# Kernel optimization log

Measured on AMD Instinct MI355X. Metric: run time of the kernel, lower is better.

Reference implementation:

```python
"""One inference step of a YOCO-style hybrid decoder trunk (DEPTH layers) for a prompt group and a sample group sharing the same weights.

Layer pattern: the first DEPTH//2 layers use a gated DeltaNet token mixer (mixer A). After the last A layer, including its channel mixer, ONE shared set of native-sparse-attention keys/values is projected from the residual stream. Every later layer uses native sparse attention (mixer B: compressed-block, selected-block top-k and sliding-window branches, merged by sigmoid gates). B layers read that shared K/V through their own query/gate projections. Every layer ends with a PEER product-key expert-retrieval channel mixer. There is a pre-RMSNorm before each sub-layer, and QK-norm plus ALiBi inside NSA.

Inputs:
  x_prompt   (BATCH, SEQ, D_MODEL)          positions 0..SEQ-1 of new sequences
  x_sample   (DEC_BATCH, DEC_SEQ, D_MODEL)  positions PAST_LEN..PAST_LEN+DEC_SEQ-1
  cache_kv   (N_POOL, PAGE_SIZE, 4, NSA_KV_HEADS, NSA_DH)  paged shared NSA rows
             slots: [raw compression key, raw compression value, QK-normed selection key, selection value]
  cache_win  (DEC_BATCH, min(WINDOW, PAST_LEN), 2, NSA_KV_HEADS, NSA_DH)  last window rows
             slots: [QK-normed window key, window value]
  state_gdn  (N_A_LAYERS, DEC_BATCH, GDN_HEADS, GDN_DK, GDN_DV)  delta-rule matrices
  state_conv (N_A_LAYERS, DEC_BATCH, CONV_W-1, GDN_CONV_DIM)     last pre-conv q|k|v rows
  page_table (DEC_BATCH, PAST_LEN // PAGE_SIZE) int32 logical -> physical page
  followed by the weights.
Output tuple:
  y_prompt       (BATCH, SEQ, D_MODEL)
  y_sample       (DEC_BATCH, DEC_SEQ, D_MODEL)
  kv_rows_prompt (BATCH, SEQ, 4, NSA_KV_HEADS, NSA_DH)
  win_prompt     (BATCH, min(WINDOW, SEQ), 2, NSA_KV_HEADS, NSA_DH)
  gdn_prompt     (N_A_LAYERS, BATCH, GDN_HEADS, GDN_DK, GDN_DV)
  conv_prompt    (N_A_LAYERS, BATCH, CONV_W-1, GDN_CONV_DIM)
  kv_rows_sample (DEC_BATCH, DEC_SEQ, 4, NSA_KV_HEADS, NSA_DH)
  win_sample     (DEC_BATCH, min(WINDOW, PAST_LEN), 2, NSA_KV_HEADS, NSA_DH)
  gdn_sample     (N_A_LAYERS, DEC_BATCH, GDN_HEADS, GDN_DK, GDN_DV)
  conv_sample    (N_A_LAYERS, DEC_BATCH, CONV_W-1, GDN_CONV_DIM)
"""
import jax, jax.numpy as jnp
from jax import lax

D_MODEL = 1024
BATCH = 2
SEQ = 8192
DEPTH = 2
DEC_BATCH = 32
DEC_SEQ = 4
PAST_LEN = 8192
PAGE_SIZE = 128

N_A_LAYERS = DEPTH // 2
N_B_LAYERS = DEPTH - N_A_LAYERS
GDN_HEADS = 8
GDN_DK = 128
GDN_DV = 128
GDN_QK_DIM = GDN_HEADS * GDN_DK
GDN_V_DIM = GDN_HEADS * GDN_DV
GDN_CONV_DIM = 2 * GDN_QK_DIM + GDN_V_DIM
GDN_PROJ = GDN_CONV_DIM + GDN_V_DIM + 2 * GDN_HEADS
CONV_W = 4
GDN_CHUNK = 64
NSA_HEADS = 16
NSA_KV_HEADS = 4
NSA_HPG = NSA_HEADS // NSA_KV_HEADS
NSA_DH = D_MODEL // NSA_HEADS
CMP_BLOCK = 32
CMP_STRIDE = 16
CMP_HIDDEN = NSA_DH
SEL_BLOCK = 64
N_SEL = 16
WINDOW = 512
Q_BLOCK = 128
NSA_QG = NSA_HEADS * NSA_DH + 3 * NSA_HEADS
NSA_KV_PROJ = 6 * NSA_KV_HEADS * NSA_DH
PEER_HEADS = 8
PEER_DQ = 256
PEER_HALF = PEER_DQ // 2
N_KEYS = 128
N_EXPERTS = N_KEYS * N_KEYS
PEER_TOPK = 16
PEER_TOKEN_BLOCK = 128
EPS = 1e-6
NEG = -1e30
BIG = 1e30


def rmsnorm(x, gain):
    xf = x.astype(jnp.float32)
    y = xf * lax.rsqrt(jnp.mean(xf * xf, axis=-1, keepdims=True) + EPS)
    return (y * gain.astype(jnp.float32)).astype(x.dtype)


def l2norm(x):
    xf = x.astype(jnp.float32)
    return xf * lax.rsqrt(jnp.sum(xf * xf, axis=-1, keepdims=True) + EPS)


def masked_softmax(s, mask):
    s = jnp.where(mask, s, NEG)
    m = jnp.max(s, axis=-1, keepdims=True)
    p = jnp.exp(s - m) * mask
    return p / jnp.maximum(jnp.sum(p, axis=-1, keepdims=True), 1e-30)


def alibi_slopes():
    h = jnp.arange(1, NSA_HEADS + 1, dtype=jnp.float32)
    return jnp.exp2(-8.0 * h / NSA_HEADS).reshape(NSA_KV_HEADS, NSA_HPG)


def short_conv(u, buf0, w):
    L = u.shape[1]
    buf = jnp.concatenate([buf0.astype(u.dtype), u], axis=1)
    y = sum(buf[:, i:i + L] * w[i] for i in range(CONV_W))
    return jax.nn.silu(y), buf[:, L:]


def gated_delta_rule(q, k, v, g, beta, s0):
    Bsz, L, H, DK = q.shape
    C = GDN_CHUNK if L % GDN_CHUNK == 0 else L
    n = L // C

    def chunks(t):
        t = t.reshape((Bsz, n, C, H) + t.shape[3:])
        return jnp.moveaxis(t, (1, 3), (0, 2))

    qc, kc, vc, gc, bc = chunks(q), chunks(k), chunks(v), chunks(g), chunks(beta)
    gcum = jnp.cumsum(gc, axis=-1)
    idx = jnp.arange(C)
    lower = idx[:, None] >= idx[None, :]
    strict = idx[:, None] > idx[None, :]
    diff = gcum[..., :, None] - gcum[..., None, :]
    decay = jnp.where(lower, jnp.exp(jnp.where(lower, diff, 0.0)), 0.0)
    kb = kc * bc[..., None]
    a_mat = jnp.where(strict, jnp.einsum('nbhik,nbhjk->nbhij', kb, kc) * decay, 0.0)
    eye = jnp.eye(C, dtype=jnp.float32)
    t_mat = lax.linalg.triangular_solve(eye + a_mat, jnp.broadcast_to(eye, a_mat.shape),
                                        left_side=True, lower=True, unit_diagonal=True)
    u = t_mat @ (vc * bc[..., None])
    w = t_mat @ (kb * jnp.exp(gcum)[..., None])
    qk = jnp.where(lower, jnp.einsum('nbhik,nbhjk->nbhij', qc, kc) * decay, 0.0)

    def step(S, xs):
        q_i, k_i, u_i, w_i, g_i, qk_i = xs
        v_new = u_i - w_i @ S
        o = (q_i * jnp.exp(g_i)[..., None]) @ S + qk_i @ v_new
        g_last = g_i[..., -1]
        k_dec = k_i * jnp.exp(g_last[..., None] - g_i)[..., None]
        S = S * jnp.exp(g_last)[..., None, None] + jnp.einsum('bhck,bhcv->bhkv', k_dec, v_new)
        return S, o

    S, o = lax.scan(step, s0, (qc, kc, u, w, gcum, qk))
    o = jnp.moveaxis(o, (0, 2), (1, 3)).reshape(Bsz, L, H, v.shape[-1])
    return o, S


def gdn_mixer(h, s0, conv0, w_in, conv_w, a_log, dt_bias, o_gain, w_out):
    B, L, _ = h.shape
    proj = h @ w_in
    qkv, conv_state = short_conv(proj[..., :GDN_CONV_DIM], conv0, conv_w)
    z = proj[..., GDN_CONV_DIM:GDN_CONV_DIM + GDN_V_DIM].reshape(B, L, GDN_HEADS, GDN_DV)
    a = proj[..., GDN_CONV_DIM + GDN_V_DIM:GDN_CONV_DIM + GDN_V_DIM + GDN_HEADS].astype(jnp.float32)
    b = proj[..., GDN_CONV_DIM + GDN_V_DIM + GDN_HEADS:].astype(jnp.float32)
    q = l2norm(qkv[..., :GDN_QK_DIM].reshape(B, L, GDN_HEADS, GDN_DK)) * (GDN_DK ** -0.5)
    k = l2norm(qkv[..., GDN_QK_DIM:2 * GDN_QK_DIM].reshape(B, L, GDN_HEADS, GDN_DK))
    v = qkv[..., 2 * GDN_QK_DIM:].reshape(B, L, GDN_HEADS, GDN_DV).astype(jnp.float32)
    g = -jnp.exp(a_log.astype(jnp.float32)) * jax.nn.softplus(a + dt_bias.astype(jnp.float32))
    beta = jax.nn.sigmoid(b)
    o, s_new = gated_delta_rule(q, k, v, g, beta, s0.astype(jnp.float32))
    o = rmsnorm(o, o_gain) * jax.nn.silu(z.astype(jnp.float32))
    return o.reshape(B, L, GDN_V_DIM).astype(h.dtype) @ w_out, s_new, conv_state


def peer(h, w_q, sub_keys, u, v):
    shape = h.shape
    flat = h.reshape(-1, D_MODEL)
    n = flat.shape[0]
    blk = PEER_TOKEN_BLOCK
    nb = -(-n // blk)
    flat = jnp.pad(flat, ((0, nb * blk - n), (0, 0))).reshape(nb, blk, D_MODEL)

    def block(hb):
        q = (hb @ w_q).reshape(blk, PEER_HEADS, 2, PEER_HALF)
        s = jnp.einsum('thpd,hpkd->thpk', q, sub_keys, preferred_element_type=jnp.float32)
        s1, i1 = lax.top_k(s[:, :, 0], PEER_TOPK)
        s2, i2 = lax.top_k(s[:, :, 1], PEER_TOPK)
        cand = (s1[..., :, None] + s2[..., None, :]).reshape(blk, PEER_HEADS, PEER_TOPK * PEER_TOPK)
        cidx = (i1[..., :, None] * N_KEYS + i2[..., None, :]).reshape(blk, PEER_HEADS, PEER_TOPK * PEER_TOPK)
        top_s, pos = lax.top_k(cand, PEER_TOPK)
        eidx = jnp.take_along_axis(cidx, pos, axis=-1)
        gate = jax.nn.softmax(top_s, axis=-1)
        ue = u[eidx]
        ve = v[eidx]
        act = jax.nn.gelu(jnp.einsum('td,thkd->thk', hb, ue, preferred_element_type=jnp.float32))
        return jnp.einsum('thk,thkd->td', (gate * act).astype(ve.dtype), ve,
                          preferred_element_type=jnp.float32)

    out = lax.map(block, flat).reshape(nb * blk, D_MODEL)[:n]
    return out.reshape(shape).astype(h.dtype)


def shared_kv_rows(x, kv_ln, kv_w, k_gain):
    B, L, _ = x.shape
    kv = (rmsnorm(x, kv_ln) @ kv_w).reshape(B, L, 6, NSA_KV_HEADS, NSA_DH)
    k_sel = rmsnorm(kv[:, :, 2], k_gain[1])
    k_win = rmsnorm(kv[:, :, 4], k_gain[2])
    rows = jnp.stack([kv[:, :, 0], kv[:, :, 1], k_sel, kv[:, :, 3]], axis=2)
    win = jnp.stack([k_win, kv[:, :, 5]], axis=2)
    return rows, win


def compress(seq, w1, pe, w2):
    B, T, G, Dh = seq.shape
    n_chunk = T // CMP_STRIDE
    c = seq[:, :n_chunk * CMP_STRIDE].reshape(B, n_chunk, CMP_STRIDE, G, Dh)
    first = jnp.einsum('bcrgd,rdh->bcgh', c, w1[:CMP_STRIDE])
    second = jnp.einsum('bcrgd,rdh->bcgh', c, w1[CMP_STRIDE:])
    pe_term = jnp.einsum('rd,rdh->h', pe, w1)
    hid = jax.nn.gelu(first[:, :-1] + second[:, 1:] + pe_term)
    return jnp.einsum('bcgh,hd->bcgd', hid, w2)


def nsa_context(rows, win_all, win_pos0, q_block, band_len, k_gain, phi_w1, phi_pe, phi_w2):
    B, T = rows.shape[:2]
    k_cmp = rmsnorm(compress(rows[:, :, 0], phi_w1[0], phi_pe[0], phi_w2[0]), k_gain[0])
    v_cmp = compress(rows[:, :, 1], phi_w1[1], phi_pe[1], phi_w2[1])
    n_cmp = k_cmp.shape[1]
    cmp_start = jnp.arange(n_cmp, dtype=jnp.int32) * CMP_STRIDE
    cmp_end = cmp_start + CMP_BLOCK - 1
    n_sel = -(-T // SEL_BLOCK)
    sel = jnp.pad(rows[:, :, 2:], ((0, 0), (0, n_sel * SEL_BLOCK - T), (0, 0), (0, 0), (0, 0)))
    sel = sel.reshape(B, n_sel, SEL_BLOCK, 2, NSA_KV_HEADS, NSA_DH).transpose(3, 0, 4, 1, 2, 5)
    sel_start = jnp.arange(n_sel, dtype=jnp.int32) * SEL_BLOCK
    overlap = ((cmp_start[:, None] < sel_start[None, :] + SEL_BLOCK)
               & (cmp_end[:, None] >= sel_start[None, :])).astype(jnp.float32)
    return (k_cmp, v_cmp, cmp_end, sel[0], sel[1], overlap,
            win_all[:, :, 0], win_all[:, :, 1], win_pos0, q_block, band_len)


def nsa_mixer(h, pos0, ctx, w_qg, q_gain, w_out):
    k_cmp, v_cmp, cmp_end, k_sel, v_sel, overlap, k_win, v_win, win_pos0, q_block, band_len = ctx
    B, L, _ = h.shape
    G, HPG, DH = NSA_KV_HEADS, NSA_HPG, NSA_DH
    nb = L // q_block
    proj = h @ w_qg
    q = rmsnorm(proj[..., :NSA_HEADS * DH].reshape(B, L, G, HPG, DH), q_gain)
    gates = jax.nn.sigmoid(proj[..., NSA_HEADS * DH:].astype(jnp.float32)).reshape(B, L, 3, G, HPG)
    q_b = q.reshape(B, nb, q_block, G, HPG, DH).swapaxes(0, 1)
    g_b = gates.reshape(B, nb, q_block, 3, G, HPG).swapaxes(0, 1)
    t_b = (pos0 + jnp.arange(L, dtype=jnp.int32)).reshape(nb, q_block)
    starts = jnp.arange(nb, dtype=jnp.int32) * q_block
    slopes = alibi_slopes()[None, None, :, :, None]
    n_sel = k_sel.shape[2]
    k_top = min(N_SEL, n_sel)
    blk_ids = jnp.arange(n_sel, dtype=jnp.int32)
    bi = jnp.arange(B)[:, None, None, None]
    gi = jnp.arange(G)[None, None, :, None]
    scale = NSA_DH ** -0.5

    def block(args):
        qq, gg, tt, st = args
        dist_c = (tt[:, None] - cmp_end[None, :]).astype(jnp.float32)
        s_c = jnp.einsum('bqgnd,bcgd->bqgnc', qq, k_cmp, preferred_element_type=jnp.float32) * scale
        s_c = s_c - slopes * dist_c[None, :, None, None, :]
        p_c = masked_softmax(s_c, (dist_c >= 0)[None, :, None, None, :])
        o_c = jnp.einsum('bqgnc,bcgd->bqgnd', p_c.astype(v_cmp.dtype), v_cmp,
                         preferred_element_type=jnp.float32)
        imp = jnp.einsum('bqgnc,cj->bqgj', p_c, overlap)
        cur = tt // SEL_BLOCK
        forced = ((blk_ids[None] == 0) | (blk_ids[None] == cur[:, None])
                  | (blk_ids[None] == cur[:, None] - 1))
        visible = blk_ids[None] * SEL_BLOCK <= tt[:, None]
        score = jnp.where(forced[None, :, None], BIG, jnp.where(visible[None, :, None], imp, NEG))
        _, idx = lax.top_k(score, k_top)
        qb = tt.shape[0]
        ks = k_sel[bi, gi, idx].reshape(B, qb, G, k_top * SEL_BLOCK, DH)
        vs = v_sel[bi, gi, idx].reshape(B, qb, G, k_top * SEL_BLOCK, DH)
        spos = (idx[..., None] * SEL_BLOCK + jnp.arange(SEL_BLOCK, dtype=jnp.int32)).reshape(
            B, qb, G, k_top * SEL_BLOCK)
        dist_s = (tt[None, :, None, None] - spos).astype(jnp.float32)
        s_s = jnp.einsum('bqgnd,bqgkd->bqgnk', qq, ks, preferred_element_type=jnp.float32) * scale
        s_s = s_s - slopes * dist_s[:, :, :, None]
        p_s = masked_softmax(s_s, (dist_s >= 0)[:, :, :, None])
        o_s = jnp.einsum('bqgnk,bqgkd->bqgnd', p_s.astype(vs.dtype), vs,
                         preferred_element_type=jnp.float32)
        kw = lax.dynamic_slice_in_dim(k_win, st, band_len, axis=1)
        vw = lax.dynamic_slice_in_dim(v_win, st, band_len, axis=1)
        wpos = win_pos0 + st + jnp.arange(band_len, dtype=jnp.int32)
        dist_w = tt[:, None] - wpos[None, :]
        mask_w = (wpos[None, :] >= 0) & (dist_w >= 0) & (dist_w < WINDOW)
        s_w = jnp.einsum('bqgnd,blgd->bqgnl', qq, kw, preferred_element_type=jnp.float32) * scale
        s_w = s_w - slopes * dist_w.astype(jnp.float32)[None, :, None, None, :]
        p_w = masked_softmax(s_w, mask_w[None, :, None, None, :])
        o_w = jnp.einsum('bqgnl,blgd->bqgnd', p_w.astype(vw.dtype), vw,
                         preferred_element_type=jnp.float32)
        return (gg[:, :, 0, ..., None] * o_c + gg[:, :, 1, ..., None] * o_s
                + gg[:, :, 2, ..., None] * o_w)

    o = lax.map(block, (q_b, g_b, t_b, starts))
    o = o.swapaxes(0, 1).reshape(B, L, NSA_HEADS * DH).astype(h.dtype)
    return o @ w_out


def setup_inputs(seed: int = 0) -> dict:
    key = jax.random.key(seed)
    ks = jax.random.split(key, 32)
    f32 = jnp.float32

    def nrm(k, shape, scale):
        return jax.random.normal(k, shape, f32) * scale

    def gain(k, shape):
        return 1.0 + 0.05 * jax.random.normal(k, shape, f32)

    n_pages = PAST_LEN // PAGE_SIZE
    n_used = DEC_BATCH * n_pages
    n_pool = n_used + max(1, n_used // 4)
    win_buf = min(WINDOW, PAST_LEN)
    perm = jax.random.permutation(ks[6], n_pool)
    page_table = perm[:n_used].reshape(DEC_BATCH, n_pages).astype(jnp.int32)
    return {
        'x_prompt': nrm(ks[0], (BATCH, SEQ, D_MODEL), 1.0),
        'x_sample': nrm(ks[1], (DEC_BATCH, DEC_SEQ, D_MODEL), 1.0),
        'cache_kv': nrm(ks[2], (n_pool, PAGE_SIZE, 4, NSA_KV_HEADS, NSA_DH), 1.0),
        'cache_win': nrm(ks[3], (DEC_BATCH, win_buf, 2, NSA_KV_HEADS, NSA_DH), 1.0),
        'state_gdn': nrm(ks[4], (N_A_LAYERS, DEC_BATCH, GDN_HEADS, GDN_DK, GDN_DV), 0.1),
        'state_conv': nrm(ks[5], (N_A_LAYERS, DEC_BATCH, CONV_W - 1, GDN_CONV_DIM), 1.0),
        'page_table': page_table,
        'a_ln': gain(ks[7], (N_A_LAYERS, D_MODEL)),
        'a_w_in': nrm(ks[8], (N_A_LAYERS, D_MODEL, GDN_PROJ), D_MODEL ** -0.5),
        'a_conv_w': nrm(ks[9], (N_A_LAYERS, CONV_W, GDN_CONV_DIM), 0.5),
        'a_a_log': jnp.log(jax.random.uniform(ks[10], (N_A_LAYERS, GDN_HEADS), f32, 1.0, 16.0)),
        'a_dt_bias': jax.random.uniform(ks[11], (N_A_LAYERS, GDN_HEADS), f32, -4.0, -2.0),
        'a_o_gain': gain(ks[12], (N_A_LAYERS, GDN_DV)),
        'a_w_out': nrm(ks[13], (N_A_LAYERS, GDN_V_DIM, D_MODEL), GDN_V_DIM ** -0.5),
        'kv_ln': gain(ks[14], (D_MODEL,)),
        'kv_w': nrm(ks[15], (D_MODEL, NSA_KV_PROJ), D_MODEL ** -0.5),
        'kv_k_gain': gain(ks[16], (3, NSA_DH)),
        'phi_w1': nrm(ks[17], (2, CMP_BLOCK, NSA_DH, CMP_HIDDEN), (CMP_BLOCK * NSA_DH) ** -0.5),
        'phi_pe': nrm(ks[18], (2, CMP_BLOCK, NSA_DH), 0.1),
        'phi_w2': nrm(ks[19], (2, CMP_HIDDEN, NSA_DH), CMP_HIDDEN ** -0.5),
        'b_ln': gain(ks[20], (N_B_LAYERS, D_MODEL)),
        'b_w_qg': nrm(ks[21], (N_B_LAYERS, D_MODEL, NSA_QG), D_MODEL ** -0.5),
        'b_q_gain': gain(ks[22], (N_B_LAYERS, NSA_DH)),
        'b_w_out': nrm(ks[23], (N_B_LAYERS, NSA_HEADS * NSA_DH, D_MODEL), (NSA_HEADS * NSA_DH) ** -0.5),
        'p_ln': gain(ks[24], (DEPTH, D_MODEL)),
        'p_w_q': nrm(ks[25], (DEPTH, D_MODEL, PEER_HEADS * PEER_DQ), D_MODEL ** -0.5),
        'p_sub_keys': nrm(ks[26], (DEPTH, PEER_HEADS, 2, N_KEYS, PEER_HALF), PEER_HALF ** -0.5),
        'p_u': nrm(ks[27], (DEPTH, N_EXPERTS, D_MODEL), D_MODEL ** -0.5),
        'p_v': nrm(ks[28], (DEPTH, N_EXPERTS, D_MODEL), (PEER_HEADS * PEER_TOPK) ** -0.5),
    }


def reference(x_prompt, x_sample, cache_kv, cache_win, state_gdn, state_conv, page_table,
              a_ln, a_w_in, a_conv_w, a_a_log, a_dt_bias, a_o_gain, a_w_out,
              kv_ln, kv_w, kv_k_gain, phi_w1, phi_pe, phi_w2,
              b_ln, b_w_qg, b_q_gain, b_w_out,
              p_ln, p_w_q, p_sub_keys, p_u, p_v):
    xp, xs = x_prompt, x_sample
    bp, lp = xp.shape[0], xp.shape[1]
    bs, ls = xs.shape[0], xs.shape[1]
    past_len = page_table.shape[1] * cache_kv.shape[1]
    win_buf = cache_win.shape[1]
    q_block_p = Q_BLOCK if lp % Q_BLOCK == 0 else lp
    s_p, c_p, s_s, c_s = [], [], [], []
    for layer in range(DEPTH):
        if layer < N_A_LAYERS:
            i = layer
            zs = jnp.zeros((bp, GDN_HEADS, GDN_DK, GDN_DV), jnp.float32)
            zc = jnp.zeros((bp, CONV_W - 1, GDN_CONV_DIM), xp.dtype)
            yp, sp, cp = gdn_mixer(rmsnorm(xp, a_ln[i]), zs, zc, a_w_in[i], a_conv_w[i],
                                   a_a_log[i], a_dt_bias[i], a_o_gain[i], a_w_out[i])
            ys, ss, cs = gdn_mixer(rmsnorm(xs, a_ln[i]), state_gdn[i], state_conv[i], a_w_in[i],
                                   a_conv_w[i], a_a_log[i], a_dt_bias[i], a_o_gain[i], a_w_out[i])
            xp = xp + yp
            xs = xs + ys
            s_p.append(sp)
            c_p.append(cp)
            s_s.append(ss)
            c_s.append(cs)
        else:
            j = layer - N_A_LAYERS
            xp = xp + nsa_mixer(rmsnorm(xp, b_ln[j]), 0, ctx_p, b_w_qg[j], b_q_gain[j], b_w_out[j])
            xs = xs + nsa_mixer(rmsnorm(xs, b_ln[j]), past_len, ctx_s, b_w_qg[j], b_q_gain[j], b_w_out[j])
        xp = xp + peer(rmsnorm(xp, p_ln[layer]), p_w_q[layer], p_sub_keys[layer], p_u[layer], p_v[layer])
        xs = xs + peer(rmsnorm(xs, p_ln[layer]), p_w_q[layer], p_sub_keys[layer], p_u[layer], p_v[layer])
        if layer == N_A_LAYERS - 1:
            rows_p, win_p = shared_kv_rows(xp, kv_ln, kv_w, kv_k_gain)
            rows_s, win_s = shared_kv_rows(xs, kv_ln, kv_w, kv_k_gain)
            win_pad_p = jnp.pad(win_p, ((0, 0), (WINDOW, 0), (0, 0), (0, 0), (0, 0)))
            ctx_p = nsa_context(rows_p, win_pad_p, -WINDOW, q_block_p, WINDOW + q_block_p,
                                kv_k_gain, phi_w1, phi_pe, phi_w2)
            past = cache_kv[page_table].reshape((bs, past_len) + cache_kv.shape[2:])
            full_s = jnp.concatenate([past.astype(rows_s.dtype), rows_s], axis=1)
            win_all_s = jnp.concatenate([cache_win.astype(win_s.dtype), win_s], axis=1)
            ctx_s = nsa_context(full_s, win_all_s, past_len - win_buf, ls, win_buf + ls,
                                kv_k_gain, phi_w1, phi_pe, phi_w2)
            win_prompt = win_p[:, lp - min(WINDOW, lp):]
            win_sample = win_all_s[:, ls:]
    return (xp, xs, rows_p, win_prompt, jnp.stack(s_p), jnp.stack(c_p),
            rows_s, win_sample, jnp.stack(s_s), jnp.stack(c_s))
```

## Files before the change

### kernel.hip

```cpp
#include <hip/hip_runtime.h>
#include <cstdio>
#include <cstdint>

constexpr int DM = 1024, PB = 2, PT = 8192, SB = 32, SL = 4, PAST = 8192, PAGE = 128;
constexpr int MP = PB * PT;
constexpr int MS = SB * SL;
constexpr int MTOK = MP + MS;
constexpr int GH = 8, GDK = 128, GDV = 128, GCONV = 3072, GPROJ = 4112, CHUNK = 64, NCH = PT / CHUNK;
constexpr int NH = 16, NG = 4, HPG = 4, DH = 64, NQG = 1072, NKV = 1536, NKVQ = 2816, NKVQ_REAL = 2608;
constexpr int WINDOW = 512, NSELP = 128, NSELS = 129, NCMP = 511;
constexpr int PEH = 8, PEDQ = 256, PEHALF = 128, NKEYS = 128, NEXP = 16384, PETOP = 16;
constexpr int NPAGES = PAST / PAGE;
constexpr float EPS = 1e-6f;

constexpr size_t O_YP = 0;
constexpr size_t O_YS = O_YP + (size_t)MP * DM;
constexpr size_t O_KVP = O_YS + (size_t)MS * DM;
constexpr size_t O_WINP = O_KVP + (size_t)MP * 1024;
constexpr size_t O_GDNP = O_WINP + (size_t)PB * 512 * 512;
constexpr size_t O_CONVP = O_GDNP + (size_t)PB * GH * 128 * 128;
constexpr size_t O_KVS = O_CONVP + (size_t)PB * 3 * GCONV;
constexpr size_t O_WINS = O_KVS + (size_t)MS * 1024;
constexpr size_t O_GDNS = O_WINS + (size_t)SB * 512 * 512;
constexpr size_t O_CONVS = O_GDNS + (size_t)SB * GH * 128 * 128;
// ... 93 lines not shown
__device__ __forceinline__ float x32_max(float x) { unsigned a = __builtin_bit_cast(unsigned, x), b = a; PSWAP32(a, b); return fmaxf(__builtin_bit_cast(float, a), __builtin_bit_cast(float, b)); }
__device__ __forceinline__ unsigned x16_umax(unsigned u) { unsigned a = u, b = u; PSWAP16(a, b); return a > b ? a : b; }
__device__ __forceinline__ unsigned x32_umax(unsigned u) { unsigned a = u, b = u; PSWAP32(a, b); return a > b ? a : b; }
#else
__device__ __forceinline__ float x16_sum(float x) { return x + __shfl_xor(x, 16); }
__device__ __forceinline__ float x32_sum(float x) { return x + __shfl_xor(x, 32); }
__device__ __forceinline__ float x16_max(float x) { return fmaxf(x, __shfl_xor(x, 16)); }
__device__ __forceinline__ float x32_max(float x) { return fmaxf(x, __shfl_xor(x, 32)); }
__device__ __forceinline__ unsigned x16_umax(unsigned u) { const unsigned o = __shfl_xor(u, 16); return u > o ? u : o; }
__device__ __forceinline__ unsigned x32_umax(unsigned u) { const unsigned o = __shfl_xor(u, 32); return u > o ? u : o; }
#endif
__device__ __forceinline__ float row_sum16(float x) { x += dpp_f<DPP_XOR1>(x); x += dpp_f<DPP_XOR2>(x); x += dpp_f<DPP_HMIR>(x); x += dpp_f<DPP_MIR>(x); return x; }
__device__ __forceinline__ float wave_sum(float v) { return x32_sum(x16_sum(row_sum16(v))); }
__device__ __forceinline__ float frcp(float x) { return __builtin_amdgcn_rcpf(x); }
__device__ __forceinline__ float frsq(float x) { return __builtin_amdgcn_rsqf(x); }
__device__ __forceinline__ float silu_f(float x) { return x * frcp(1.f + __expf(-x)); }
__device__ __forceinline__ float sigmoid_f(float x) { return frcp(1.f + __expf(-x)); }
__device__ __forceinline__ float gelu_tanh(float x) {
    const float u = 0.7978845608028654f * (x + 0.044715f * x * x * x);
    const float e = __expf(2.f * u);
    const float th = 1.f - 2.f * frcp(e + 1.f);
    return 0.5f * x * (1.f + th);
}
__device__ __forceinline__ bf16x8 ld8(const bf16* p) { return *(const bf16x8*)p; }
__device__ __forceinline__ bf16x8 ld8l(const LAS bf16* p) { return *(const LAS bf16x8*)p; }
#define MFMA16(a, b, c) __builtin_amdgcn_mfma_f32_16x16x32_bf16((a), (b), (c), 0, 0, 0)
__device__ __forceinline__ bf16x8 cvt8(f32x4 a, f32x4 b) {
    v4u r; r.x = pk2(a.x, a.y); r.y = pk2(a.z, a.w); r.z = pk2(b.x, b.y); r.w = pk2(b.z, b.w); return __builtin_bit_cast(bf16x8, r);
}

struct Frame {
    LAS unsigned char* lds;
    int tid, lane, wave, G, bid;
    const __attribute__((address_space(4))) char* ka;
    float* out;
    unsigned char* ws;
};
#define WSP(T, off) ((T*)(F.ws + (off)))
__device__ __forceinline__ const float* fin_(const __attribute__((address_space(4))) char* ka, int i) {
    const __attribute__((address_space(4))) char* p = ka; asm volatile("" : "+s"(p));
    return *(const float* const __attribute__((address_space(4)))*)(p + 8 * i);
}
#define FIN(i) fin_(F.ka, (i))
namespace pg8 {
#define PG8_LAS __attribute__((address_space(3)))
typedef unsigned short bf16_t;
typedef short bf16x8 __attribute__((ext_vector_type(8)));
typedef float f32x4 __attribute__((ext_vector_type(4)));
typedef unsigned u32x4 __attribute__((ext_vector_type(4)));
constexpr int BM = 256, BK = 64, HALF = 128, HTB = HALF * BK * 2  , STAGE_BYTES = 8 * HTB, NXCD = 8, WGM = 8;

__host__ __device__ __forceinline__ int lds_byte(int r, int c) { const int st = (r >> 4) * 2 + (c >> 5), rr = r & 15, cc = c & 31, ob = rr * 64 + cc * 2; return st * 1024 + (ob ^ (((ob >> 9) & 1) << 5)); }
__host__ __device__ __forceinline__ void stage_rc(int b, int& R, int& C) { const int st = b / 1024, sb = b % 1024, swz = sb ^ (((sb >> 9) & 1) << 5); R = (st >> 1) * 16 + swz / 64; C = (st & 1) * 32 + (swz % 64) / 2; }
__host__ __device__ __forceinline__ int perm32(int rho) { const int n = rho >> 4, i = rho & 15; return 8 * (i >> 2) + 4 * n + (i & 3); }

struct Unit { int pm, pn; };
struct Gemm { const bf16_t* A; const bf16_t* Bt; int M, N, K; };

struct StaticOrder {
    int nM, nN, nwg, G, c;
    __host__ __device__ void init(int M, int N, int G_, int c_) { nM = M / BM; nN = N / BM; nwg = nM * nN; G = G_; c = c_; }
    __host__ __device__ bool next(int i, Unit& u) const {
        const long L = (long)i * G + c; if (L >= nwg) return false;
        int wgid = (int)L; { const int q = nwg / NXCD, r = nwg % NXCD, xcd = wgid % NXCD, off = wgid / NXCD; wgid = (xcd < r ? xcd * (q + 1) : r * (q + 1) + (xcd - r) * q) + off; }
        const int nig = WGM * nN, gid = wgid / nig, fm = gid * WGM, gsz = (nM - fm) < WGM ? (nM - fm) : WGM;
        u.pm = fm + ((wgid % nig) % gsz); u.pn = (wgid % nig) / gsz; return true;
    }
    __device__ __forceinline__ void a_ready(const Unit&) const {}
    __device__ __forceinline__ void done(const Unit&) const {}
};
template <class Epi, class Sched, bool ALIGN_EPI = false, bool SP2 = false>
__device__ __forceinline__ void gemm_phase(PG8_LAS unsigned char* lds, const Gemm g, const Sched& S, const Epi& E) {
    const int tid = threadIdx.x, wid = __builtin_amdgcn_readfirstlane(tid >> 6), lane = tid & 63, wr = wid >> 2, wc = wid & 3, fr = lane & 15, fq = lane >> 4;
    const int K = g.K, nt = K / BK;
    unsigned voffA[2], voffB[2];
#pragma unroll
    for (int i = 0; i < 2; ++i) { int R, C; stage_rc(tid * 16 + i * 8192, R, C); const int Rb = Epi::PERM ? ((R & ~31) + perm32(R & 31)) : R;
        voffA[i] = (unsigned)(R * K + C) * 2u; voffB[i] = (unsigned)(Rb * K + C) * 2u; }
    const size_t kstep = (size_t)(BK * 2);
    const size_t hstep = (size_t)HALF * K * 2;
    const size_t tstep = 2 * hstep;
    const unsigned ldsw = (unsigned)wid * 1024u;
    const int aoff = lds_byte(wr * 64 + fr, fq * 8), boff = lds_byte(wc * 32 + fr, fq * 8);
#define PG8_SA(b, h) (((b) * 2 + (h)) * HTB)
#define PG8_SB(b, h) ((4 + (b) * 2 + (h)) * HTB)
#define PG8_STAGE(bufoff, gbase, voff) do { _Pragma("unroll") for (int _i = 0; _i < 2; ++_i) \
        __builtin_amdgcn_global_load_lds((const unsigned*)((const char*)(gbase) + (voff)[_i]), (PG8_LAS unsigned*)(lds + (bufoff) + ldsw + _i * 8192), 16, 0, 0); } while (0)
#define PG8_LDA(dst, b, h) do { _Pragma("unroll") for (int m = 0; m < 4; ++m) _Pragma("unroll") for (int k = 0; k < 2; ++k) dst[m][k] = *(const PG8_LAS bf16x8*)(lds + PG8_SA(b, h) + aoff + m * 2048 + k * 1024); } while (0)
#define PG8_LDB(dst, b, h) do { _Pragma("unroll") for (int n = 0; n < 2; ++n) _Pragma("unroll") for (int k = 0; k < 2; ++k) dst[n][k] = *(const PG8_LAS bf16x8*)(lds + PG8_SB(b, h) + boff + n * 2048 + k * 1024); } while (0)
#define PG8_MMA(ai, bj, At, Bt) do { __builtin_amdgcn_s_setprio(1); _Pragma("unroll") for (int m = 0; m < 4; ++m) _Pragma("unroll") for (int n = 0; n < 2; ++n) _Pragma("unroll") for (int k = 0; k < 2; ++k) \
        acc[ai][bj][m][n] = __builtin_amdgcn_mfma_f32_16x16x32_bf16(Bt[n][k], At[m][k], acc[ai][bj][m][n], 0, 0, 0); __builtin_amdgcn_s_setprio(0); } while (0)
#define PG8_WAIT_V(n) asm volatile("s_waitcnt vmcnt(" #n ")" ::: "memory")
#define PG8_WAIT_L(n) asm volatile("s_waitcnt lgkmcnt(" #n ")" ::: "memory")
#define PG8_BAR __builtin_amdgcn_s_barrier()
#define PG8_SCHED __builtin_amdgcn_sched_barrier(0)
    Unit cur, nxt; int ui = 0;
    if (!S.next(0, cur)) return;
    f32x4 acc[2][2][4][2];
#pragma unroll
    for (int a = 0; a < 2; ++a)
#pragma unroll
        for (int b = 0; b < 2; ++b)
#pragma unroll
            for (int m = 0; m < 4; ++m)
#pragma unroll
                for (int n = 0; n < 2; ++n) acc[a][b][m][n] = (f32x4){0.f, 0.f, 0.f, 0.f};
    bf16x8 At[4][2], B0[2][2], B1[2][2];
    const char* cA = (const char*)g.A + (size_t)cur.pm * tstep; const char* cB = (const char*)g.Bt + (size_t)cur.pn * tstep;
    S.a_ready(cur);
    if constexpr (SP2) {
        PG8_STAGE(PG8_SB(0, 0), cB, voffB); PG8_STAGE(PG8_SB(0, 1), cB + hstep, voffB); PG8_STAGE(PG8_SA(0, 0), cA, voffA); PG8_STAGE(PG8_SA(0, 1), cA + hstep, voffA);
        if (wr == 1) PG8_BAR;
        PG8_WAIT_V(2); PG8_BAR;
        PG8_STAGE(PG8_SB(1, 0), cB + kstep, voffB); PG8_STAGE(PG8_SA(1, 0), cA + kstep, voffA); PG8_STAGE(PG8_SB(1, 1), cB + hstep + kstep, voffB);
        PG8_WAIT_V(6); PG8_BAR;
    } else {
        PG8_STAGE(PG8_SB(0, 0), cB, voffB); PG8_STAGE(PG8_SA(0, 0), cA, voffA); PG8_STAGE(PG8_SB(0, 1), cB + hstep, voffB); PG8_STAGE(PG8_SA(0, 1), cA + hstep, voffA);
        if (wr == 1) PG8_BAR;
        PG8_WAIT_V(4); PG8_BAR;
        PG8_STAGE(PG8_SB(1, 0), cB + kstep, voffB); PG8_STAGE(PG8_SA(1, 0), cA + kstep, voffA); PG8_STAGE(PG8_SB(1, 1), cB + hstep + kstep, voffB);
        PG8_WAIT_V(6); PG8_BAR;
    }
    for (;;) {
        const bool has_next = S.next(ui + 1, nxt);
        const char* nA = has_next ? (const char*)g.A + (size_t)nxt.pm * tstep : cA; const char* nB = has_next ? (const char*)g.Bt + (size_t)nxt.pn * tstep : cB;
        for (int t = 0; t < nt; t += 2) {
            const bool last = (t == nt - 2);
            const char* a1 = cA + (size_t)(t + 1) * kstep;
            const char* a2 = last ? nA : cA + (size_t)(t + 2) * kstep; const char* b2 = last ? nB : cB + (size_t)(t + 2) * kstep;
            const char* a3 = a2 + kstep; const char* b3 = b2 + kstep;
            if (last && has_next) S.a_ready(nxt);
            if constexpr (SP2) {
            PG8_LDB(B0, 0, 0); PG8_LDB(B1, 0, 1); PG8_SCHED; PG8_LDA(At, 0, 0); PG8_STAGE(PG8_SA(1, 1), a1 + hstep, voffA);
            PG8_WAIT_V(8); PG8_WAIT_L(0); PG8_BAR; PG8_MMA(0, 0, At, B0); PG8_MMA(0, 1, At, B1); PG8_BAR; PG8_SCHED;
            PG8_LDA(At, 0, 1); PG8_STAGE(PG8_SB(0, 0), b2, voffB); PG8_STAGE(PG8_SB(0, 1), b2 + hstep, voffB); PG8_STAGE(PG8_SA(0, 0), a2, voffA);
            PG8_WAIT_V(8); PG8_WAIT_L(0); PG8_BAR; PG8_MMA(1, 0, At, B0); PG8_MMA(1, 1, At, B1); PG8_BAR; PG8_SCHED;
            PG8_LDB(B0, 1, 0); PG8_LDB(B1, 1, 1); PG8_SCHED; PG8_LDA(At, 1, 0); PG8_STAGE(PG8_SA(0, 1), a2 + hstep, voffA);
            PG8_WAIT_V(8); PG8_WAIT_L(0); PG8_BAR; PG8_MMA(0, 0, At, B0); PG8_MMA(0, 1, At, B1); PG8_BAR; PG8_SCHED;
            PG8_LDA(At, 1, 1); PG8_STAGE(PG8_SB(1, 0), b3, voffB); PG8_STAGE(PG8_SB(1, 1), b3 + hstep, voffB); PG8_STAGE(PG8_SA(1, 0), a3, voffA);
            PG8_WAIT_V(8); PG8_WAIT_L(0); PG8_BAR; PG8_MMA(1, 0, At, B0); PG8_MMA(1, 1, At, B1); PG8_BAR; PG8_SCHED;
            } else {
            PG8_LDB(B0, 0, 0); PG8_SCHED; PG8_LDA(At, 0, 0); PG8_STAGE(PG8_SA(1, 1), a1 + hstep, voffA);
            PG8_WAIT_L(8); PG8_BAR; PG8_WAIT_L(0); PG8_MMA(0, 0, At, B0); PG8_BAR; PG8_SCHED;
            PG8_LDB(B1, 0, 1); PG8_STAGE(PG8_SB(0, 0), b2, voffB);
            PG8_BAR; PG8_WAIT_L(0); PG8_MMA(0, 1, At, B1); PG8_BAR;
            PG8_LDA(At, 0, 1); PG8_STAGE(PG8_SA(0, 0), a2, voffA);
            PG8_BAR; PG8_WAIT_L(0); PG8_MMA(1, 0, At, B0); PG8_BAR; PG8_SCHED;
            PG8_STAGE(PG8_SB(0, 1), b2 + hstep, voffB);
            PG8_WAIT_V(6); PG8_BAR; PG8_MMA(1, 1, At, B1); PG8_BAR;
            PG8_LDB(B0, 1, 0); PG8_SCHED; PG8_LDA(At, 1, 0); PG8_STAGE(PG8_SA(0, 1), a2 + hstep, voffA);
            PG8_WAIT_L(8); PG8_BAR; PG8_WAIT_L(0); PG8_MMA(0, 0, At, B0); PG8_BAR; PG8_SCHED;
            PG8_LDB(B1, 1, 1); PG8_STAGE(PG8_SB(1, 0), b3, voffB);
            PG8_BAR; PG8_WAIT_L(0); PG8_MMA(0, 1, At, B1); PG8_BAR;
            PG8_LDA(At, 1, 1); PG8_STAGE(PG8_SA(1, 0), a3, voffA);
            PG8_BAR; PG8_WAIT_L(0); PG8_MMA(1, 0, At, B0); PG8_BAR; PG8_SCHED;
            PG8_STAGE(PG8_SB(1, 1), b3 + hstep, voffB);
            PG8_WAIT_V(6); PG8_BAR; PG8_MMA(1, 1, At, B1); PG8_BAR;
            }
        }
        if constexpr (ALIGN_EPI) { if (wr == 0) PG8_BAR; }
        if constexpr (!Epi::AFTER_DRAIN) { E(acc, cur, wr, wc, fr, fq); S.done(cur); }
        if (!has_next) break;
#pragma unroll
        for (int a = 0; a < 2; ++a)
#pragma unroll
            for (int b = 0; b < 2; ++b)
#pragma unroll
                for (int m = 0; m < 4; ++m)
#pragma unroll
                    for (int n = 0; n < 2; ++n) acc[a][b][m][n] = (f32x4){0.f, 0.f, 0.f, 0.f};
        cur = nxt; cA = nA; cB = nB; ++ui;
        if constexpr (ALIGN_EPI) { if (wr == 1) PG8_BAR; }
    }
    PG8_WAIT_V(0);
    if constexpr (!ALIGN_EPI) { if (wr == 0) PG8_BAR; }
    PG8_BAR;
    if constexpr (Epi::AFTER_DRAIN) { E.fused(acc, cur, wr, wc, fr, fq, lds, wid, lane); S.done(cur); }
#undef PG8_SA
#undef PG8_SB
#undef PG8_STAGE
#undef PG8_LDA
#undef PG8_LDB
#undef PG8_MMA
#undef PG8_WAIT_V
#undef PG8_WAIT_L
#undef PG8_BAR
#undef PG8_SCHED
}
}
#define XB_TMO      128
#define XB_XCNT(j)  (256  + 64 * (j))
#define XB_XSUB(j)  (1280 + 64 * (j))
#define XB_XGEN(j)  (2304 + 64 * (j))
#define XB_TOP      3328
#define XB_TOPGEN   3392
#define XCD_BAR_WORDS 3456
#define XB_SPIN_CAP (1u << 18)

__device__ __forceinline__ unsigned xb_ld(unsigned* p)              { return __hip_atomic_load(p, __ATOMIC_RELAXED, __HIP_MEMORY_SCOPE_AGENT); }
__device__ __forceinline__ unsigned xb_add(unsigned* p, unsigned v) { return __hip_atomic_fetch_add(p, v, __ATOMIC_RELAXED, __HIP_MEMORY_SCOPE_AGENT); }
__device__ __forceinline__ unsigned xb_xcc_id() { return (unsigned)__builtin_amdgcn_s_getreg((3 << 11) | 20) & 0xFu; }
#define XB_SPIN(cond, bar) do { unsigned _sp = 0; while (cond) { __builtin_amdgcn_s_sleep(1); \
    if ((++_sp & 255u) == 0u) { if (xb_ld(&(bar)[XB_TMO])) break; if (_sp > XB_SPIN_CAP) { atomicAdd(&(bar)[XB_TMO], 1u); break; } } } } while (0)

struct XcdBarrier {
    unsigned* bar; unsigned x;
    volatile LAS unsigned* st;
};

__device__ __forceinline__ XcdBarrier xcd_barrier_post(unsigned* bar, volatile LAS unsigned* st) {
    XcdBarrier b; b.bar = bar; b.x = xb_xcc_id(); b.st = st;
    if (threadIdx.x == 0) { st[2] = xb_add(&bar[XB_XCNT(b.x)], 1u); st[3] = 1u; }
    return b;
}
__device__ __forceinline__ void xcd_barrier_complete(unsigned* bar, unsigned x, unsigned& nloc, unsigned& nx) {
    const unsigned G = gridDim.x * gridDim.y * gridDim.z;
    unsigned sum, cnt, mine, sp = 0u;
    for (;;) {
        sum = 0u; cnt = 0u; mine = 0u;
#pragma unroll
        for (unsigned j = 0; j < 16; ++j) { const unsigned c = xb_ld(&bar[XB_XCNT(j)]); sum += c; cnt += (c > 0u) ? 1u : 0u; mine = (j == x) ? c : mine; }
        if (sum == G) break;
        __builtin_amdgcn_s_sleep(1);
        if ((++sp & 255u) == 0u) { if (xb_ld(&bar[XB_TMO])) break; if (sp > XB_SPIN_CAP) { atomicAdd(&bar[XB_TMO], 1u); break; } }
    }
    nloc = mine > 0u ? mine : 1u; nx = cnt > 0u ? cnt : 1u;
}

__device__ __forceinline__ void xcd_barrier(const XcdBarrier& b) {
    asm volatile("s_waitcnt vmcnt(0)" ::: "memory");
    __syncthreads();
    if (threadIdx.x == 0) {
        unsigned* bar = b.bar;
        __builtin_amdgcn_s_waitcnt(0);
        unsigned nloc = b.st[0], nx = b.st[1];
        if (nloc == 0u) { xcd_barrier_complete(bar, b.x, nloc, nx); b.st[0] = nloc; b.st[1] = nx; }
        const unsigned old = xb_add(&bar[XB_XSUB(b.x)], 1u);
        const unsigned gen = old / nloc;
        if (old + 1u == (gen + 1u) * nloc) {
            __builtin_amdgcn_fence(__ATOMIC_RELEASE, "agent");
            asm volatile("s_waitcnt vmcnt(0)" ::: "memory");
            const unsigned og = xb_add(&bar[XB_TOP], 1u);
            const unsigned tg = og / nx;
            if (og + 1u == (tg + 1u) * nx) xb_add(&bar[XB_TOPGEN], 1u);
            else XB_SPIN(xb_ld(&bar[XB_TOPGEN]) == tg, bar);
            __builtin_amdgcn_fence(__ATOMIC_ACQUIRE, "agent");
            xb_add(&bar[XB_XGEN(b.x)], 1u);
            asm volatile("s_waitcnt vmcnt(0)" ::: "memory");
        } else {
            XB_SPIN(xb_ld(&bar[XB_XGEN(b.x)]) == gen, bar);
            __builtin_amdgcn_fence(__ATOMIC_ACQUIRE, "agent");
            asm volatile("s_waitcnt vmcnt(0)" ::: "memory");
        }
    }
    __syncthreads();
}

namespace pg8 {
template <class Fn> struct EpiFn {
    static constexpr bool PERM = true, AFTER_DRAIN = false;
    Fn f;
    __device__ __forceinline__ void operator()(const f32x4 (&acc)[2][2][4][2], const Unit& u, int wr, int wc, int fr, int fq) const {
        const int row0 = u.pm * BM + wr * 64 + fr, col0 = u.pn * BM + wc * 32 + 8 * fq;
#pragma unroll
        for (int ai = 0; ai < 2; ++ai)
#pragma unroll
            for (int m = 0; m < 4; ++m)
#pragma unroll
                for (int bj = 0; bj < 2; ++bj) f.e8(row0 + ai * HALF + m * 16, col0 + bj * HALF, acc[ai][bj][m][0], acc[ai][bj][m][1]);
    }
};
}

struct FnBf16 {
    bf16* O; int ld;
    __device__ __forceinline__ void e8(int row, int col, f32x4 a, f32x4 b) const {
        v4u w; w.x = pk2(a.x, a.y); w.y = pk2(a.z, a.w); w.z = pk2(b.x, b.y); w.w = pk2(b.z, b.w);
        *(v4u*)(O + (size_t)row * ld + col) = w;
    }
    __device__ __forceinline__ void e4(int row, int col, f32x4 a) const {
        v2u w; w.x = pk2(a.x, a.y); w.y = pk2(a.z, a.w);
        *(v2u*)(O + (size_t)row * ld + col) = w;
    }
};
struct FnResid {
    float* XS; const float* baseP; const float* baseS;
    __device__ __forceinline__ const float* brow(int row) const { return row < MP ? baseP + (size_t)row * DM : baseS + (size_t)(row - MP) * DM; }
    __device__ __forceinline__ void e8(int row, int col, f32x4 a, f32x4 b) const {
        const float* br = brow(row) + col; float* o = XS + (size_t)row * DM + col;
        const f32x4 x0 = *(const f32x4*)br, x1 = *(const f32x4*)(br + 4);
        *(f32x4*)o = x0 + a; *(f32x4*)(o + 4) = x1 + b;
    }
    __device__ __forceinline__ void e4(int row, int col, f32x4 a) const {
        const float* br = brow(row) + col; float* o = XS + (size_t)row * DM + col;
        *(f32x4*)o = *(const f32x4*)br + a;
    }
};
struct FnF32 {
    float* O; int ld;
    __device__ __forceinline__ void e8(int row, int col, f32x4 a, f32x4 b) const { float* o = O + (size_t)row * ld + col; *(f32x4*)o = a; *(f32x4*)(o + 4) = b; }
    __device__ __forceinline__ void e4(int row, int col, f32x4 a) const { *(f32x4*)(O + (size_t)row * ld + col) = a; }
};
struct FnKvq {
    float* O; const float* ssq;
    __device__ __forceinline__ float rstd(int row) const { const f32x4 s0 = *(const f32x4*)(ssq + (size_t)row * 8), s1 = *(const f32x4*)(ssq + (size_t)row * 8 + 4);
        return frsq((((s0.x + s0.y) + (s0.z + s0.w)) + ((s1.x + s1.y) + (s1.z + s1.w))) * (1.f / DM) + EPS); }
    __device__ __forceinline__ void e8(int row, int col, f32x4 a, f32x4 b) const {
        if (col < NKVQ_REAL) { const float rs = rstd(row); float* o = O + (size_t)row * NKVQ + col; *(f32x4*)o = a * rs; *(f32x4*)(o + 4) = b * rs; }
    }
    __device__ __forceinline__ void e4(int row, int col, f32x4 a) const {
        if (col < NKVQ_REAL) *(f32x4*)(O + (size_t)row * NKVQ + col) = a * rstd(row);
    }
};

template <class Fn>
__device__ __forceinline__ void skinny_gemm(Frame& F, const bf16* A, const bf16* Bt, int N, int row_base, const Fn& fn) {
    const int fr = F.lane & 15, fq = F.lane >> 4;
    const int nun = N / 16;
    for (int u = F.bid; u < nun; u += F.G) {
        const bf16* ap = Bt + (size_t)(u * 16 + fr) * DM + fq * 8;
        const bf16* bp = A + (size_t)(F.wave * 16 + fr) * DM + fq * 8;
        f32x4 acc = {0.f, 0.f, 0.f, 0.f};
#pragma unroll 8
        for (int ks = 0; ks < 32; ++ks) acc = MFMA16(ld8(ap + ks * 32), ld8(bp + ks * 32), acc);
        fn.e4(row_base + F.wave * 16 + fr, u * 16 + 4 * fq, acc);
    }
}

template <class Fn>
__device__ __forceinline__ void gemm_all(Frame& F, const bf16* A, const bf16* Bt, int N, const Fn& fn) {
    pg8::Gemm g{A, Bt, MP, N, DM}; pg8::StaticOrder S; S.init(MP, N, F.G, F.bid);
    pg8::EpiFn<Fn> E{fn};
    pg8::gemm_phase<pg8::EpiFn<Fn>, pg8::StaticOrder, true, true>(F.lds, g, S, E);
    skinny_gemm(F, A + (size_t)MP * DM, Bt, N, MP, fn);
}

__device__ __forceinline__ void p0_transpose_item(const float* W, int N, bf16* WT, int row_off, const float* gain, LAS float* scr, int item, int lane) {
    const int nblk = (N + 31) / 32, kb = item / nblk, nb = item % nblk, k0 = 64 * kb, n0 = 32 * nb;
#pragma unroll 8
    for (int i = 0; i < 32; ++i) { const int kk = 2 * i + (lane >> 5); const int n = n0 + (lane & 31);
        float v = 0.f; if (n < N) { v = W[(size_t)(k0 + kk) * N + n]; if (gain) v *= gain[k0 + kk]; }
        scr[kk * 33 + (lane & 31)] = v; }
    LDS_WAIT(); asm volatile("" ::: "memory");
    const int c = lane & 7;
#pragma unroll
    for (int j = 0; j < 4; ++j) { const int n = (lane >> 3) + 8 * j; const LAS float* s = scr + (8 * c) * 33 + n;
        v4u o; o.x = pk2(s[0 * 33], s[1 * 33]); o.y = pk2(s[2 * 33], s[3 * 33]); o.z = pk2(s[4 * 33], s[5 * 33]); o.w = pk2(s[6 * 33], s[7 * 33]);
        if (n0 + n < N) *(v4u*)(WT + (size_t)(row_off + n0 + n) * DM + k0 + 8 * c) = o; }
    LDS_WAIT(); asm volatile("" ::: "memory");
}
__device__ __forceinline__ void rms_row_to_bf16(const float* xrow, bf16* orow, int lane) {
    const f32x4* xr = (const f32x4*)xrow + lane;
    f32x4 v[4]; float s = 0.f;
#pragma unroll
    for (int j = 0; j < 4; ++j) { v[j] = xr[64 * j]; s += (v[j].x * v[j].x + v[j].y * v[j].y) + (v[j].z * v[j].z + v[j].w * v[j].w); }
    const float rstd = frsq(wave_sum(s) * (1.f / DM) + EPS);
    v2u* o8 = (v2u*)orow + lane;
#pragma unroll
    for (int j = 0; j < 4; ++j) { v2u w; w.x = pk2(v[j].x * rstd, v[j].y * rstd); w.y = pk2(v[j].z * rstd, v[j].w * rstd); o8[64 * j] = w; }
}
__device__ __forceinline__ const float* xin_row(Frame& F, int row) { return row < MP ? FIN(0) + (size_t)row * DM : FIN(1) + (size_t)(row - MP) * DM; }

__device__ __forceinline__ void peer_tables_to_fp8(Frame& F, size_t thr, size_t nthr, size_t lo = 0, size_t hi = (size_t)2 * NEXP * DM / 8) {
    const size_t gt = thr, NGT = nthr;
        for (int t = 0; t < 2; ++t) { const f32x4* src = (const f32x4*)FIN(27 + t); v2u* dst = (v2u*)WSP(unsigned char, t == 0 ? WS_PU : WS_PV); const float* pln = FIN(24);
            for (size_t i0 = lo + gt; i0 < hi; i0 += (size_t)4 * NGT) {
                f32x4 a[4], b[4];
#pragma unroll
                for (int u = 0; u < 4; ++u) { const size_t i = i0 + (size_t)u * NGT; if (i < hi) { a[u] = src[2 * i]; b[u] = src[2 * i + 1]; } }
#pragma unroll
                for (int u = 0; u < 4; ++u) { const size_t i = i0 + (size_t)u * NGT; if (i < hi) {
                    if (t == 0) { const float* gp = pln + ((i >> 21) << 10) + ((i & 127) << 3); a[u] = a[u] * *(const f32x4*)gp * 32.f; b[u] = b[u] * *(const f32x4*)(gp + 4) * 32.f; }
                    else { a[u] = a[u] * 16.f; b[u] = b[u] * 16.f; }
                    int w0 = __builtin_amdgcn_cvt_pk_fp8_f32(a[u].x, a[u].y, 0, false); w0 = __builtin_amdgcn_cvt_pk_fp8_f32(a[u].z, a[u].w, w0, true);
                    int w1 = __builtin_amdgcn_cvt_pk_fp8_f32(b[u].x, b[u].y, 0, false); w1 = __builtin_amdgcn_cvt_pk_fp8_f32(b[u].z, b[u].w, w1, true);
                    dst[((((i >> 21) * 8 + ((i & 127) >> 4)) * (size_t)NEXP + ((i >> 7) & (NEXP - 1))) << 4) + (i & 15)] = (v2u){(unsigned)w0, (unsigned)w1}; } } } }
}

constexpr int FD_BUF = 16384;
__device__ __forceinline__ void fs_direct_task(Frame& F, int task) {
    int lane_ = F.lane; asm volatile("" : "+v"(lane_));
    const int lane = lane_, w = F.wave, fr = lane & 15, fq = lane >> 4, kv = w >> 2, g = w & 3, bs = task >> 4, c0 = (task & 15) * 32;
    LAS unsigned char* L = F.lds; asm volatile("" : "+v"(L));
    const float* cache = FIN(2); const int* pt = (const int*)FIN(6) + bs * NPAGES;
    const float* base[2];
#pragma unroll
    for (int nt = 0; nt < 2; ++nt) { const int t0 = 16 * (c0 + 16 * nt + fr); base[nt] = cache + ((size_t)pt[t0 >> 7] * PAGE + (t0 & 127)) * 1024 + kv * 256 + g * 64 + 8 * fq; }
    const bf16* wsrc[2]; int wdst[2];
#pragma unroll
    for (int q = 0; q < 2; ++q) { const int item = F.tid + 512 * q, kvw = item >> 9, n = (item >> 2) & 127, kq = item & 3;
        wsrc[q] = WSP(bf16, WS_W1BD) + (size_t)(kvw * 128 + n) * 2048 + kvw * 1024 + 8 * kq; wdst[q] = ((kvw * 8 + (n >> 4)) * 64 + kq * 16 + (n & 15)) * 16; }
    f32x4 acc[2][8];
#pragma unroll
    for (int nt = 0; nt < 2; ++nt)
#pragma unroll
        for (int mt = 0; mt < 8; ++mt) acc[nt][mt] = (f32x4){0.f, 0.f, 0.f, 0.f};
    f32x4 S0[2][4], S1[2][4]; v4u wr[2];
#define FD_DATA(S, r) do { const int r_ = (r) < 16 ? (r) : 15; _Pragma("unroll") for (int nt_ = 0; nt_ < 2; ++nt_) { const float* p_ = base[nt_] + r_ * 1024; \
        S[nt_][0] = *(const f32x4*)p_; S[nt_][1] = *(const f32x4*)(p_ + 4); S[nt_][2] = *(const f32x4*)(p_ + 32); S[nt_][3] = *(const f32x4*)(p_ + 36); } } while (0)
#define FD_WLOAD(ks) do { const int ks_ = (ks) < 32 ? (ks) : 31; wr[0] = *(const v4u*)(wsrc[0] + 32 * ks_); wr[1] = *(const v4u*)(wsrc[1] + 32 * ks_); } while (0)
#define FD_WSTORE(buf) do { *(LAS v4u*)(L + (buf) * FD_BUF + wdst[0]) = wr[0]; *(LAS v4u*)(L + (buf) * FD_BUF + wdst[1]) = wr[1]; } while (0)
#define FD_KSTEP(bq, ks, buf) do { \
        _Pragma("unroll") for (int mt_ = 0; mt_ < 8; ++mt_) { const bf16x8 a_ = *(const LAS bf16x8*)(L + (buf) * FD_BUF + ((kv * 8 + mt_) * 64 + lane) * 16); \
            acc[0][mt_] = MFMA16(a_, bq[0], acc[0][mt_]); acc[1][mt_] = MFMA16(a_, bq[1], acc[1][mt_]); } \
        FD_WSTORE((buf) ^ 1); FD_WLOAD((ks) + 2); \
        __syncthreads(); } while (0)
#define FD_ROW(S, r) do { bf16x8 b0_[2], b1_[2]; _Pragma("unroll") for (int nt_ = 0; nt_ < 2; ++nt_) { b0_[nt_] = cvt8(S[nt_][0], S[nt_][1]); b1_[nt_] = cvt8(S[nt_][2], S[nt_][3]); } \
        FD_DATA(S, (r) + 2); \
        FD_KSTEP(b0_, 2 * (r), 0); FD_KSTEP(b1_, 2 * (r) + 1, 1); } while (0)
    FD_WLOAD(0); FD_WSTORE(0); FD_WLOAD(1); FD_DATA(S0, 0); FD_DATA(S1, 1);
    __syncthreads();
#pragma unroll 1
    for (int r = 0; r < 16; r += 2) { FD_ROW(S0, r); FD_ROW(S1, r + 1); }
#undef FD_KSTEP
#undef FD_ROW
#undef FD_DATA
#undef FD_WLOAD
#undef FD_WSTORE
    float* fs = WSP(float, WS_FS) + ((size_t)(bs * 4 + g) * 512 + c0 + fr) * 256 + kv * 128 + 4 * fq;
#pragma unroll
    for (int nt = 0; nt < 2; ++nt)
#pragma unroll
        for (int mt = 0; mt < 8; ++mt) *(f32x4*)(fs + (size_t)nt * 16 * 256 + 16 * mt) = acc[nt][mt];
    __syncthreads();
}

__device__ __forceinline__ void p0_prologue(Frame& F) {
    LAS float* scr = (LAS float*)(F.lds + F.wave * 16384);
    const int gw = F.bid * 8 + F.wave, NGW = F.G * 8;
    const int gt = F.bid * 512 + F.tid, NGT = F.G * 512;
    {
        constexpr int I_IN = 128 * 16, I_OA = 32 * 16, I_KV = 48 * 16, I_QG = 34 * 16, I_OB = 32 * 16, I_PQ = 64 * 16;
        constexpr int NITEMS = I_IN + I_OA + I_KV + I_QG + I_OB + 2 * I_PQ;
        for (int it = gw; it < NITEMS; it += NGW) {
            int r = it;
            if (r < I_IN) {
                const int kb = r / 128, nb = r % 128, k0 = 64 * kb, n0 = 32 * nb; const float* W = FIN(8); const float* gain = FIN(7);
#pragma unroll 8
                for (int i = 0; i < 32; ++i) { const int kk = 2 * i + (F.lane >> 5); scr[kk * 33 + (F.lane & 31)] = W[(size_t)(k0 + kk) * GPROJ + n0 + (F.lane & 31)] * gain[k0 + kk]; }
                LDS_WAIT(); asm volatile("" ::: "memory");
                const int c = F.lane & 7;
#pragma unroll
                for (int j = 0; j < 4; ++j) { const int n = (F.lane >> 3) + 8 * j; const LAS float* s = scr + (8 * c) * 33 + n;
                    v4u o; o.x = pk2(s[0 * 33], s[1 * 33]); o.y = pk2(s[2 * 33], s[3 * 33]); o.z = pk2(s[4 * 33], s[5 * 33]); o.w = pk2(s[6 * 33], s[7 * 33]);
                    *(v4u*)(WSP(bf16, WS_WIN_T) + (size_t)(n0 + n) * DM + k0 + 8 * c) = o; }
                LDS_WAIT(); asm volatile("" ::: "memory");
                continue; }
            r -= I_IN;
            if (r < I_OA) { p0_transpose_item(FIN(13), 1024, WSP(bf16, WS_WOA_T), 0, nullptr, scr, r, F.lane); continue; } r -= I_OA;
            if (r < I_KV) { p0_transpose_item(FIN(15), NKV, WSP(bf16, WS_WKVQ_T), 0, FIN(14), scr, r, F.lane); continue; } r -= I_KV;
            if (r < I_QG) { p0_transpose_item(FIN(21), NQG, WSP(bf16, WS_WKVQ_T), NKV, FIN(20), scr, r, F.lane); continue; } r -= I_QG;
            if (r < I_OB) { p0_transpose_item(FIN(23), 1024, WSP(bf16, WS_WOB_T), 0, nullptr, scr, r, F.lane); continue; } r -= I_OB;
            if (r < I_PQ) { p0_transpose_item(FIN(25), 2048, WSP(bf16, WS_WPQ_T), 0, FIN(24), scr, r, F.lane); continue; } r -= I_PQ;
            p0_transpose_item(FIN(25) + (size_t)1024 * 2048, 2048, WSP(bf16, WS_WPQ_T) + (size_t)2048 * 1024, 0, FIN(24) + 1024, scr, r, F.lane);
        }
        for (int i = gt; i < (NKVQ - NKVQ_REAL) * DM / 8; i += NGT) ((v4u*)(WSP(bf16, WS_WKVQ_T) + (size_t)NKVQ_REAL * DM))[i] = (v4u){0u, 0u, 0u, 0u};
        for (int i = gt; i < 16 * 1024; i += NGT) { const int j = i >> 10, k = i & 1023; WSP(float, WS_WAB)[i] = FIN(7)[k] * FIN(8)[(size_t)k * GPROJ + 4096 + j]; }
    }
    for (int m = gw; m < MTOK; m += NGW) rms_row_to_bf16(xin_row(F, m), WSP(bf16, WS_XNA) + (size_t)m * DM, F.lane);
    {
        if (F.G != 256) peer_tables_to_fp8(F, (size_t)gt, (size_t)NGT);
        const f32x4* sk = (const f32x4*)FIN(26); v4u* dk = (v4u*)WSP(bf16, WS_SUBK);
        for (int i = gt; i < 2 * 8 * 2 * 128 * 128 / 8; i += NGT) { const f32x4 a = sk[2 * i], b = sk[2 * i + 1]; v4u w; w.x = pk2(a.x, a.y); w.y = pk2(a.z, a.w); w.z = pk2(b.x, b.y); w.w = pk2(b.z, b.w); dk[i] = w; }
    }
    for (int i = gt; i < 2 * 64 * 2048; i += NGT) { const int kv = i >> 17, hh = (i >> 11) & 63, k = i & 2047;
        WSP(bf16, WS_W1T)[i] = (bf16)f2bf(FIN(17)[((size_t)kv * 2048 + k) * 64 + hh]); }
    for (int it = gw; it < 128; it += NGW) { const int kv = it >> 6, h = it & 63; float s = 0.f;
        for (int k = F.lane; k < 2048; k += 64) s += FIN(18)[(size_t)kv * 2048 + k] * FIN(17)[((size_t)kv * 2048 + k) * 64 + h];
        s = wave_sum(s); if (F.lane == 0) WSP(float, WS_PETERM)[it] = s; }
    {
        bf16* wbd = WSP(bf16, WS_W1BD);
        for (int i = gt; i < 256 * 2048; i += NGT) { const int n = i >> 11, col = i & 2047, kv = n >> 7, sec = (n >> 6) & 1, hh = n & 63;
            float v = 0.f; if ((col >> 10) == kv) { const int k = col & 1023, r = (k >> 6) + 16 * sec, d = k & 63; v = FIN(17)[(((size_t)kv * 32 + r) * 64 + d) * 64 + hh]; }
            wbd[i] = (bf16)f2bf(v); }
    }
    {
        const f32x4* src = (const f32x4*)FIN(3); f32x4* dst = (f32x4*)(F.out + O_WINS);
        const int per_b = 508 * 512 / 4;
        for (int i = gt; i < SB * per_b; i += NGT) { const int b = i / per_b, r = i % per_b; dst[(size_t)b * (512 * 512 / 4) + r] = src[(size_t)b * (512 * 512 / 4) + 4 * 512 / 4 + r]; }
    }
    for (int i = gt; i < SB * NG * 544 * 64; i += NGT) {
        const int d = i & 63, r = (i >> 6) % 544, bg = (i >> 6) / 544, g = bg & 3, b = bg >> 2;
        if (r < 512) { const float* cw = FIN(3) + (((size_t)b * 512 + r) * 2) * 256 + g * 64 + d;
            WSP(bf16, WS_SKWIN)[i] = (bf16)f2bf(cw[0]);
            WSP(bf16, WS_SVWINT)[((size_t)bg * 64 + d) * 544 + r] = (bf16)f2bf(cw[256]); }
        else if (r >= 516) { WSP(bf16, WS_SKWIN)[i] = 0; WSP(bf16, WS_SVWINT)[((size_t)bg * 64 + d) * 544 + r] = 0; }
    }
}

constexpr int P2_QS = 0, P2_KS = 17408, P2_KBGT = 34816, P2_VBT = 53248, P2_AM = 71680, P2_TB = 89088, P2_G = 98304, P2_TF = 99328, P2_XF = 116736;
constexpr int QS_LD = 136, KT_LD = 72, AM_LD = 68, TB_LD = 72;

__device__ __forceinline__ float softplus_f(float x) { return fmaxf(x, 0.f) + __logf(1.f + __expf(-fabsf(x))); }

__device__ __forceinline__ void p2_chunk(Frame& F, int unit) {
    const int c = unit & 127, h = (unit >> 7) & 7, b = unit >> 10;
    const int t0 = c * CHUNK, lane = F.lane, w = F.wave, fr = lane & 15, fq = lane >> 4;
    LAS unsigned char* L = F.lds; asm volatile("" : "+v"(L));
    LAS bf16* qs = (LAS bf16*)(L + P2_QS); LAS bf16* ks = (LAS bf16*)(L + P2_KS);
    LAS bf16* kbgT = (LAS bf16*)(L + P2_KBGT); LAS bf16* vbT = (LAS bf16*)(L + P2_VBT);
    LAS float* Am = (LAS float*)(L + P2_AM); LAS bf16* Tb = (LAS bf16*)(L + P2_TB);
    LAS float* Gs = (LAS float*)(L + P2_G);
    const bf16* PROJ = WSP(bf16, WS_PROJ); const bf16* XNA = WSP(bf16, WS_XNA); const float* WAB = WSP(float, WS_WAB);
    const size_t rowb = (size_t)b * PT;
    float beta_r[8];
    {
        f32x4 wa[4], wb[4];
        const float* pa = WAB + (size_t)h * DM + 8 * lane; const float* pb = WAB + (size_t)(8 + h) * DM + 8 * lane;
        wa[0] = *(const f32x4*)pa; wa[1] = *(const f32x4*)(pa + 4); wa[2] = *(const f32x4*)(pa + 512); wa[3] = *(const f32x4*)(pa + 516);
        wb[0] = *(const f32x4*)pb; wb[1] = *(const f32x4*)(pb + 4); wb[2] = *(const f32x4*)(pb + 512); wb[3] = *(const f32x4*)(pb + 516);
        const float Aneg = -expf(FIN(10)[h]), dtb = FIN(11)[h];
#pragma unroll
        for (int tk = 0; tk < 8; ++tk) {
            const int tok = 8 * w + tk; const bf16* xr = XNA + (rowb + t0 + tok) * DM + 8 * lane;
            const v4u x0 = *(const v4u*)xr, x1 = *(const v4u*)(xr + 512);
            float sa = 0.f, sb = 0.f;
#define ACC2(xw, wv0, wv1, i0) { const float lo = bflo(xw), hi = bfhi(xw); sa += lo * wv0[i0] + hi * wv0[i0 + 1]; sb += lo * wv1[i0] + hi * wv1[i0 + 1]; }
            ACC2(x0.x, wa[0], wb[0], 0) ACC2(x0.y, wa[0], wb[0], 2) ACC2(x0.z, wa[1], wb[1], 0) ACC2(x0.w, wa[1], wb[1], 2)
            ACC2(x1.x, wa[2], wb[2], 0) ACC2(x1.y, wa[2], wb[2], 2) ACC2(x1.z, wa[3], wb[3], 0) ACC2(x1.w, wa[3], wb[3], 2)
#undef ACC2
            sa = wave_sum(sa); sb = wave_sum(sb);
            const float g = Aneg * softplus_f(sa + dtb), be = sigmoid_f(sb);
            beta_r[tk] = be;
            if (lane == 0) { Gs[tok] = g; Gs[64 + tok] = be; }
        }
    }
#pragma unroll
    for (int p = 0; p < 3; ++p) {
        const int col0 = p * 1024 + h * 128 + 2 * lane;
        float cw0[4], cw1[4];
#pragma unroll
        for (int i = 0; i < 4; ++i) { const f32x2 cv = *(const f32x2*)(FIN(9) + (size_t)i * GCONV + col0); cw0[i] = cv.x; cw1[i] = cv.y; }
        unsigned xw[11];
#pragma unroll
        for (int rr = 0; rr < 11; ++rr) { const int t = t0 + 8 * w - 3 + rr; xw[rr] = (t >= 0) ? *(const unsigned*)(PROJ + (rowb + t) * 4096 + col0) : 0u; }
        if (c == 127 && w == 7) {
#pragma unroll
            for (int r = 0; r < 3; ++r) { float* o = F.out + O_CONVP + ((size_t)b * 3 + r) * GCONV + col0; o[0] = bflo(xw[8 + r]); o[1] = bfhi(xw[8 + r]); }
        }
#pragma unroll
        for (int tk = 0; tk < 8; ++tk) {
            const int tok = 8 * w + tk;
            float y0 = 0.f, y1 = 0.f;
#pragma unroll
            for (int i = 0; i < 4; ++i) { y0 += cw0[i] * bflo(xw[tk + i]); y1 += cw1[i] * bfhi(xw[tk + i]); }
            y0 = silu_f(y0); y1 = silu_f(y1);
            if (p < 2) {
                const float ss = wave_sum(y0 * y0 + y1 * y1);
                const float rs = (frsq(ss + EPS)) * (p == 0 ? 0.08838834764831845f : 1.f);
                *(LAS unsigned*)((p == 0 ? qs : ks) + tok * QS_LD + 2 * lane) = pk2(y0 * rs, y1 * rs);
            } else {
                vbT[(2 * lane) * KT_LD + tok] = (bf16)f2bf(y0 * beta_r[tk]); vbT[(2 * lane + 1) * KT_LD + tok] = (bf16)f2bf(y1 * beta_r[tk]);
            }
        }
    }
    __syncthreads();
    if (w == 0) { float g = Gs[lane];
#pragma unroll
        for (int o = 1; o < 64; o <<= 1) { const float up = __shfl_up(g, o); if (lane >= o) g += up; }
        Gs[128 + lane] = g; }
    __syncthreads();
    const float glast = Gs[128 + 63];
    const size_t chunk = (size_t)unit;
    if (w < 4) {
        const int mt = w;
        bf16x8 a[4];
#pragma unroll
        for (int kk = 0; kk < 4; ++kk) a[kk] = ld8l(ks + (16 * mt + fr) * QS_LD + 32 * kk + 8 * fq);
#pragma unroll
        for (int nt = 0; nt < 4; ++nt) {
            f32x4 acc = {0.f, 0.f, 0.f, 0.f};
            if (nt <= mt) {
#pragma unroll
                for (int kk = 0; kk < 4; ++kk) acc = MFMA16(a[kk], ld8l(ks + (16 * nt + fr) * QS_LD + 32 * kk + 8 * fq), acc);
            }
            const int j = 16 * nt + fr; const float gj = Gs[128 + j];
#pragma unroll
            for (int r = 0; r < 4; ++r) { const int i = 16 * mt + 4 * fq + r;
                Am[i * AM_LD + j] = (i > j) ? Gs[64 + i] * acc[r] * __expf(Gs[128 + i] - gj) : 0.f; }
        }
    } else {
        const int nt = w - 4;
        bf16x8 bq[4];
#pragma unroll
        for (int kk = 0; kk < 4; ++kk) bq[kk] = ld8l(qs + (16 * nt + fr) * QS_LD + 32 * kk + 8 * fq);
        const int i = 16 * nt + fr; const float gi = Gs[128 + i];
        bf16* gqk = WSP(bf16, WS_GQK) + chunk * 4096;
#pragma unroll
        for (int mt = 0; mt < 4; ++mt) {
            f32x4 acc = {0.f, 0.f, 0.f, 0.f};
            if (mt <= nt) {
#pragma unroll
                for (int kk = 0; kk < 4; ++kk) acc = MFMA16(ld8l(ks + (16 * mt + fr) * QS_LD + 32 * kk + 8 * fq), bq[kk], acc);
            }
            float v[4];
#pragma unroll
            for (int r = 0; r < 4; ++r) { const int j = 16 * mt + 4 * fq + r; v[r] = (i >= j) ? acc[r] * __expf(gi - Gs[128 + j]) : 0.f; }
            v2u o; o.x = pk2(v[0], v[1]); o.y = pk2(v[2], v[3]);
            *(v2u*)(gqk + (((nt * 2 + (mt >> 1)) * 64 + (2 * (mt & 1) + (fq >> 1)) * 16 + fr) * 8 + 4 * (fq & 1))) = o;
        }
    }
    {
        const int tok = F.tid >> 3, d0 = (F.tid & 7) * 16; const float e = __expf(Gs[128 + tok]);
        bf16* gq = WSP(bf16, WS_GQ) + chunk * 8192;
#pragma unroll
        for (int hh = 0; hh < 2; ++hh) { const v4u q = *(const LAS v4u*)(qs + tok * QS_LD + d0 + 8 * hh); v4u o;
            o.x = pk2(bflo(q.x) * e, bfhi(q.x) * e); o.y = pk2(bflo(q.y) * e, bfhi(q.y) * e); o.z = pk2(bflo(q.z) * e, bfhi(q.z) * e); o.w = pk2(bflo(q.w) * e, bfhi(q.w) * e);
            *(v4u*)(gq + ((((tok >> 4) * 4 + ((F.tid & 7) >> 1)) * 64 + (2 * (F.tid & 1) + hh) * 16 + (tok & 15)) * 8)) = o; }
    }
    {
        const int dk = F.tid & 127, tg = F.tid >> 7;
        unsigned o1[8], o2[8];
#pragma unroll
        for (int i = 0; i < 8; ++i) {
            const int ta = 16 * tg + 2 * i, tb2 = ta + 1;
            const float ka = bf2f(ks[ta * QS_LD + dk]), kb = bf2f(ks[tb2 * QS_LD + dk]);
            const float ga = Gs[128 + ta], gb = Gs[128 + tb2];
            o1[i] = pk2(ka * Gs[64 + ta] * __expf(ga), kb * Gs[64 + tb2] * __expf(gb));
            o2[i] = pk2(ka * __expf(glast - ga), kb * __expf(glast - gb));
        }
        LAS v4u* d1 = (LAS v4u*)(kbgT + dk * KT_LD + 16 * tg); d1[0] = (v4u){o1[0], o1[1], o1[2], o1[3]}; d1[1] = (v4u){o1[4], o1[5], o1[6], o1[7]};
        bf16* d2 = WSP(bf16, WS_GKT) + chunk * 8192 + ((((dk >> 4) * 2 + (tg >> 1)) * 64 + (2 * (tg & 1)) * 16 + (dk & 15)) * 8);
        *(v4u*)d2 = (v4u){o2[0], o2[1], o2[2], o2[3]}; *(v4u*)(d2 + 16 * 8) = (v4u){o2[4], o2[5], o2[6], o2[7]};
    }
    if (F.tid == 0) WSP(float, WS_GDEC)[chunk] = __expf(glast);
    __syncthreads();
    LAS float* Tf = (LAS float*)(L + P2_TF); LAS float* Xf = (LAS float*)(L + P2_XF);
    if (w == 0) {
        const int blk = lane >> 5, cc = lane & 31; const LAS float* Ab = Am + (32 * blk) * AM_LD + 32 * blk;
        float t[32];
#pragma unroll
        for (int i = 0; i < 32; ++i) {
            float acc0 = (i == cc) ? 1.f : 0.f, acc1 = 0.f;
#pragma unroll
            for (int j4 = 0; j4 < (i + 3) / 4; ++j4) {
                const f32x4 a = *(const LAS f32x4*)(Ab + i * AM_LD + 4 * j4);
                if (4 * j4 + 0 < i) acc0 = __builtin_fmaf(-a.x, t[4 * j4 + 0], acc0);
                if (4 * j4 + 1 < i) acc1 = __builtin_fmaf(-a.y, t[4 * j4 + 1], acc1);
                if (4 * j4 + 2 < i) acc0 = __builtin_fmaf(-a.z, t[4 * j4 + 2], acc0);
                if (4 * j4 + 3 < i) acc1 = __builtin_fmaf(-a.w, t[4 * j4 + 3], acc1);
            }
            t[i] = acc0 + acc1;
            asm volatile("" : "+v"(t[i]));
            __builtin_amdgcn_sched_barrier(0);
        }
#pragma unroll
        for (int i = 0; i < 32; ++i) { Tf[(32 * blk + i) * AM_LD + 32 * blk + cc] = t[i]; if (blk == 0) Tf[i * AM_LD + 32 + cc] = 0.f; }
    }
    __syncthreads();
    {
        const int i = F.tid >> 4, c0 = (F.tid & 15) * 2; float x0 = 0.f, x1 = 0.f;
#pragma unroll 8
        for (int k = 0; k < 32; ++k) { const float a = Am[(32 + i) * AM_LD + k]; x0 = __builtin_fmaf(a, Tf[k * AM_LD + c0], x0); x1 = __builtin_fmaf(a, Tf[k * AM_LD + c0 + 1], x1); }
        Xf[i * 34 + c0] = x0; Xf[i * 34 + c0 + 1] = x1;
    }
    __syncthreads();
    {
        const int i = F.tid >> 4, c0 = (F.tid & 15) * 2; float x0 = 0.f, x1 = 0.f;
#pragma unroll 8
        for (int k = 0; k < 32; ++k) { const float a = Tf[(32 + i) * AM_LD + 32 + k]; x0 = __builtin_fmaf(a, Xf[k * 34 + c0], x0); x1 = __builtin_fmaf(a, Xf[k * 34 + c0 + 1], x1); }
        Tf[(32 + i) * AM_LD + c0] = -x0; Tf[(32 + i) * AM_LD + c0 + 1] = -x1;
    }
    __syncthreads();
    {
        const int i = F.tid >> 3, c0 = (F.tid & 7) * 8; const f32x4 a = *(const LAS f32x4*)(Tf + i * AM_LD + c0), b2 = *(const LAS f32x4*)(Tf + i * AM_LD + c0 + 4);
        *(LAS v4u*)(Tb + i * TB_LD + c0) = (v4u){pk2(a.x, a.y), pk2(a.z, a.w), pk2(b2.x, b2.y), pk2(b2.z, b2.w)};
    }
    __syncthreads();
    {
        bf16x8 tb[4][2];
#pragma unroll
        for (int x = 0; x < 4; ++x)
#pragma unroll
            for (int s = 0; s < 2; ++s) tb[x][s] = ld8l(Tb + (16 * x + fr) * TB_LD + 32 * s + 8 * fq);
        const bf16x8 bv0 = ld8l(vbT + (16 * w + fr) * KT_LD + 8 * fq), bv1 = ld8l(vbT + (16 * w + fr) * KT_LD + 32 + 8 * fq);
        f32x4* gu = (f32x4*)(WSP(float, WS_GU) + chunk * 8192) + (size_t)w * 256 + lane;
#pragma unroll
        for (int mt = 0; mt < 4; ++mt) { f32x4 acc = {0.f, 0.f, 0.f, 0.f}; acc = MFMA16(tb[mt][0], bv0, acc); acc = MFMA16(tb[mt][1], bv1, acc); gu[mt * 64] = acc; }
        const bf16x8 ak0 = ld8l(kbgT + (16 * w + fr) * KT_LD + 8 * fq), ak1 = ld8l(kbgT + (16 * w + fr) * KT_LD + 32 + 8 * fq);
        bf16* gw = WSP(bf16, WS_GW) + chunk * 8192;
#pragma unroll
        for (int nt = 0; nt < 4; ++nt) { f32x4 acc = {0.f, 0.f, 0.f, 0.f}; acc = MFMA16(ak0, tb[nt][0], acc); acc = MFMA16(ak1, tb[nt][1], acc);
            v2u o; o.x = pk2(acc[0], acc[1]); o.y = pk2(acc[2], acc[3]);
            *(v2u*)(gw + (((nt * 4 + (w >> 1)) * 64 + (2 * (w & 1) + (fq >> 1)) * 16 + fr) * 8 + 4 * (fq & 1))) = o; }
    }
    __syncthreads();
}

constexpr int S2_Y = 0;
constexpr int S2_AB = 6144;
constexpr int S2_DOT = 6400;
constexpr int S2_U = 6656;
constexpr int S2_W = 8704;
constexpr int S2_VN = 10752;
__device__ __forceinline__ void p2_sample(Frame& F, int unit) {
    const int h = unit & 7, bs = unit >> 3, tid = F.tid, lane = F.lane, w = F.wave;
    LAS unsigned char* L = F.lds; asm volatile("" : "+v"(L));
    LAS float* Y = (LAS float*)(L + S2_Y); LAS float* AB = (LAS float*)(L + S2_AB); LAS float* DOT = (LAS float*)(L + S2_DOT);
    LAS float* U = (LAS float*)(L + S2_U); LAS float* W = (LAS float*)(L + S2_W); LAS float* VN = (LAS float*)(L + S2_VN);
    const bf16* PROJ = WSP(bf16, WS_PROJ); const bf16* XNA = WSP(bf16, WS_XNA); const float* WAB = WSP(float, WS_WAB);
    const size_t row0 = (size_t)MP + bs * 4;
    if (tid < 384) {
        const int part = tid >> 7, cc = tid & 127, col = part * 1024 + h * 128 + cc;
        float buf[7];
#pragma unroll
        for (int r = 0; r < 3; ++r) buf[r] = FIN(5)[((size_t)bs * 3 + r) * GCONV + col];
#pragma unroll
        for (int i = 0; i < 4; ++i) buf[3 + i] = bf2f(PROJ[(row0 + i) * 4096 + col]);
#pragma unroll
        for (int r = 0; r < 3; ++r) F.out[O_CONVS + ((size_t)bs * 3 + r) * GCONV + col] = buf[4 + r];
        float cw[4];
#pragma unroll
        for (int i = 0; i < 4; ++i) cw[i] = FIN(9)[(size_t)i * GCONV + col];
#pragma unroll
        for (int i = 0; i < 4; ++i) { float y = 0.f;
#pragma unroll
            for (int k = 0; k < 4; ++k) y += cw[k] * buf[i + k];
            Y[(part * 4 + i) * 128 + cc] = silu_f(y); }
    }
    {
        const int i = w >> 1, which = w & 1; const bf16* xr = XNA + (row0 + i) * DM; const float* wr = WAB + (size_t)(which * 8 + h) * DM; float s = 0.f;
        for (int k = lane; k < DM; k += 64) s += bf2f(xr[k]) * wr[k];
        s = wave_sum(s); if (lane == 0) AB[which * 4 + i] = s;
    }
    __syncthreads();
    {
        const int part = w >> 2, i = w & 3; LAS float* y = Y + (part * 4 + i) * 128; const float a = y[lane], bq = y[64 + lane];
        const float ss = wave_sum(a * a + bq * bq); const float rs = (frsq(ss + EPS)) * (part == 0 ? 0.08838834764831845f : 1.f);
        y[lane] = a * rs; y[64 + lane] = bq * rs;
    }
    if (tid == 0) { const float Aneg = -expf(FIN(10)[h]), dtb = FIN(11)[h]; float gc = 0.f;
        for (int i = 0; i < 4; ++i) { const float g = Aneg * softplus_f(AB[i] + dtb); gc += g; AB[8 + i] = g; AB[12 + i] = 1.f / (1.f + expf(-AB[4 + i])); AB[16 + i] = gc; } }
    __syncthreads();
    {
#pragma unroll
        for (int pp = 0; pp < 4; ++pp) { const int pr = 4 * w + pp, which = pr >> 4, i = (pr >> 2) & 3, j = pr & 3;
            const LAS float* x = Y + ((which == 0 ? 1 : 0) * 4 + i) * 128; const LAS float* y = Y + (1 * 4 + j) * 128;
            float s = x[lane] * y[lane] + x[64 + lane] * y[64 + lane]; s = wave_sum(s); if (lane == 0) DOT[pr] = s; }
    }
    __syncthreads();
    float g_[4], be[4], gc[4];
#pragma unroll
    for (int i = 0; i < 4; ++i) { g_[i] = AB[8 + i]; be[i] = AB[12 + i]; gc[i] = AB[16 + i]; }
    float Tm[4][4];
    {
        float A[4][4];
#pragma unroll
        for (int i = 0; i < 4; ++i)
#pragma unroll
            for (int j = 0; j < 4; ++j) A[i][j] = (i > j) ? be[i] * DOT[i * 4 + j] * expf(gc[i] - gc[j]) : 0.f;
#pragma unroll
        for (int cc = 0; cc < 4; ++cc)
#pragma unroll
            for (int i = 0; i < 4; ++i) { float acc = (i == cc) ? 1.f : 0.f;
#pragma unroll
                for (int j = 0; j < 4; ++j) if (j < i) acc -= A[i][j] * Tm[j][cc];
                Tm[i][cc] = acc; }
    }
    {
        const int i = tid >> 7, x = tid & 127; float su = 0.f, sw = 0.f;
#pragma unroll
        for (int j = 0; j < 4; ++j) { su += Tm[i][j] * Y[(2 * 4 + j) * 128 + x] * be[j]; sw += Tm[i][j] * Y[(1 * 4 + j) * 128 + x] * be[j] * expf(gc[j]); }
        U[i * 128 + x] = su; W[i * 128 + x] = sw;
    }
    __syncthreads();
    const float* S0 = FIN(4) + ((size_t)bs * GH + h) * 128 * 128;
    float qs_acc;
    {
        const int i = tid >> 7, dv = tid & 127; float p = 0.f, qq = 0.f;
        const LAS float* wr = W + i * 128; const LAS float* qr = Y + (0 * 4 + i) * 128;
#pragma unroll 16
        for (int dk = 0; dk < 128; ++dk) { const float s = S0[(size_t)dk * 128 + dv]; p += wr[dk] * s; qq += qr[dk] * s; }
        VN[i * 128 + dv] = U[i * 128 + dv] - p; qs_acc = qq * expf(gc[i]);
    }
    __syncthreads();
    {
        const int i = tid >> 7, dv = tid & 127; float o = qs_acc;
#pragma unroll
        for (int j = 0; j < 4; ++j) if (j <= i) o += DOT[16 + i * 4 + j] * expf(gc[i] - gc[j]) * VN[j * 128 + dv];
        WSP(float, WS_OGDN)[(row0 + i) * DM + h * 128 + dv] = o;
    }
    {
        const int dv = tid & 127, dg = tid >> 7; const float el = expf(gc[3]);
        float kd[4], vn[4];
#pragma unroll
        for (int j = 0; j < 4; ++j) { kd[j] = expf(gc[3] - gc[j]); vn[j] = VN[j * 128 + dv]; }
        float* So = F.out + O_GDNS + ((size_t)bs * GH + h) * 128 * 128;
#pragma unroll 8
        for (int dk = dg * 32; dk < dg * 32 + 32; ++dk) { float s = S0[(size_t)dk * 128 + dv] * el;
#pragma unroll
            for (int j = 0; j < 4; ++j) s += Y[(1 * 4 + j) * 128 + dk] * kd[j] * vn[j];
            So[(size_t)dk * 128 + dv] = s; }
    }
    (void)g_;
    __syncthreads();
}

constexpr int P3_S = 0;
constexpr int P3_VN = 16384;
__device__ __forceinline__ void p3_scan(Frame& F, int bh, int s) {
    const int lane = F.lane, w = F.wave, fr = lane & 15, fq = lane >> 4;
    const int b = bh >> 3, h = bh & 7;
    LAS bf16* Sl = (LAS bf16*)(F.lds + P3_S); LAS bf16* Vl = (LAS bf16*)(F.lds + P3_VN);
    const bf16* GW = WSP(bf16, WS_GW); const bf16* GQ = WSP(bf16, WS_GQ); const bf16* GKT = WSP(bf16, WS_GKT); const bf16* GQK = WSP(bf16, WS_GQK);
    const float* GU = WSP(float, WS_GU); const float* GDEC = WSP(float, WS_GDEC);
    float* OG = WSP(float, WS_OGDN);
    f32x4 Sacc[2];
#pragma unroll
    for (int n = 0; n < 2; ++n) { Sacc[n] = (f32x4){0.f, 0.f, 0.f, 0.f}; v2u z = {0u, 0u}; *(LAS v2u*)(Sl + (n * 16 + fr) * 136 + 16 * w + 4 * fq) = z; }
    __syncthreads();
    const int m = w & 3;
    struct P3Ops { bf16x8 a1[4], ak0, ak1; v4u x0, x1; float dec; };
    P3Ops R0, R1, R2;
#define P3_FETCH(R, cc) do { const size_t ch_ = (size_t)bh * NCH + (cc); \
        const bf16* p1_ = (w < 4 ? GW : GQ) + ch_ * 8192 + (size_t)(m * 4 * 64 + lane) * 8;        \
        _Pragma("unroll") for (int k_ = 0; k_ < 4; ++k_) R.a1[k_] = ld8(p1_ + 512 * k_); \
        const bf16* pk_ = GKT + ch_ * 8192 + (size_t)(w * 2 * 64 + lane) * 8; R.ak0 = ld8(pk_); R.ak1 = ld8(pk_ + 512); \
        const unsigned char* px_ = w < 4 ? (const unsigned char*)(GU + ch_ * 8192 + ((size_t)(2 * s) * 256 + m * 64 + lane) * 4) : (const unsigned char*)(GQK + ch_ * 4096 + (size_t)(m * 2 * 64 + lane) * 8); \
        R.x0 = *(const v4u*)px_; R.x1 = *(const v4u*)(px_ + (w < 4 ? 4096 : 1024));        \
        R.dec = GDEC[ch_]; } while (0)
#define P3_STEP(R, c) do { \
        f32x4 acc[2]; \
        _Pragma("unroll") for (int n = 0; n < 2; ++n) { acc[n] = (f32x4){0.f, 0.f, 0.f, 0.f}; \
            _Pragma("unroll") for (int k = 0; k < 4; ++k) acc[n] = MFMA16(R.a1[k], ld8l(Sl + (n * 16 + fr) * 136 + 32 * k + 8 * fq), acc[n]); } \
        if (w < 4) { _Pragma("unroll") for (int n = 0; n < 2; ++n) { const f32x4 vn = __builtin_bit_cast(f32x4, n == 0 ? R.x0 : R.x1) - acc[n]; v2u o; o.x = pk2(vn[0], vn[1]); o.y = pk2(vn[2], vn[3]); \
            *(LAS v2u*)(Vl + (n * 16 + fr) * 72 + 16 * m + 4 * fq) = o; } } \
        asm volatile("s_waitcnt lgkmcnt(0)\n\ts_barrier" ::: "memory"); \
        bf16x8 v0[2], v1[2]; \
        _Pragma("unroll") for (int n = 0; n < 2; ++n) { v0[n] = ld8l(Vl + (n * 16 + fr) * 72 + 8 * fq); v1[n] = ld8l(Vl + (n * 16 + fr) * 72 + 32 + 8 * fq); } \
        if (w >= 4) { _Pragma("unroll") for (int n = 0; n < 2; ++n) { acc[n] = MFMA16(__builtin_bit_cast(bf16x8, R.x0), v0[n], acc[n]); acc[n] = MFMA16(__builtin_bit_cast(bf16x8, R.x1), v1[n], acc[n]); \
            float* o = OG + ((size_t)b * PT + (c) * CHUNK + 16 * m + 4 * fq) * DM + h * 128 + 32 * s + 16 * n + fr; \
            _Pragma("unroll") for (int r = 0; r < 4; ++r) o[(size_t)r * DM] = acc[n][r]; } } \
        { float d_ = R.dec;        \
          _Pragma("unroll") for (int n = 0; n < 2; ++n) asm volatile("v_mul_f32 %0, %0, %4\n\tv_mul_f32 %1, %1, %4\n\tv_mul_f32 %2, %2, %4\n\tv_mul_f32 %3, %3, %4" : "+v"(Sacc[n][0]), "+v"(Sacc[n][1]), "+v"(Sacc[n][2]), "+v"(Sacc[n][3]) : "v"(d_)); } \
        _Pragma("unroll") for (int n = 0; n < 2; ++n) { Sacc[n] = MFMA16(R.ak0, v0[n], Sacc[n]); Sacc[n] = MFMA16(R.ak1, v1[n], Sacc[n]); \
            v2u o; o.x = pk2(Sacc[n][0], Sacc[n][1]); o.y = pk2(Sacc[n][2], Sacc[n][3]); *(LAS v2u*)(Sl + (n * 16 + fr) * 136 + 16 * w + 4 * fq) = o; } \
        asm volatile("s_waitcnt lgkmcnt(0)\n\ts_barrier" ::: "memory"); } while (0)
    P3_FETCH(R0, 0); __builtin_amdgcn_sched_barrier(0); P3_FETCH(R1, 1); __builtin_amdgcn_sched_barrier(0); P3_FETCH(R2, 2); __builtin_amdgcn_sched_barrier(0);
    static_assert(NCH % 3 == 2, "ring schedule below assumes NCH = 3k + 2");
#pragma unroll 1
    for (int c = 0; c + 3 <= NCH; c += 3) {
        P3_STEP(R0, c);     P3_FETCH(R0, (c + 3 < NCH ? c + 3 : NCH - 1));
        P3_STEP(R1, c + 1); P3_FETCH(R1, (c + 4 < NCH ? c + 4 : NCH - 1));
        P3_STEP(R2, c + 2); P3_FETCH(R2, (c + 5 < NCH ? c + 5 : NCH - 1));
    }
    P3_STEP(R0, NCH - 2); P3_STEP(R1, NCH - 1);
#undef P3_FETCH
#undef P3_STEP
    float* So = F.out + O_GDNP + ((size_t)bh * 128) * 128;
#pragma unroll
    for (int n = 0; n < 2; ++n)
#pragma unroll
        for (int r = 0; r < 4; ++r) So[(size_t)(16 * w + 4 * fq + r) * 128 + 32 * s + 16 * n + fr] = Sacc[n][r];
}

__device__ __forceinline__ void p4_row(Frame& F, int row) {
    const int lane = F.lane;
    const float* o = WSP(float, WS_OGDN) + (size_t)row * DM + 16 * lane;
    const bf16* z = WSP(bf16, WS_PROJ) + (size_t)row * 4096 + 3072 + 16 * lane;
    f32x4 v[4]; float ss = 0.f;
#pragma unroll
    for (int j = 0; j < 4; ++j) { v[j] = *(const f32x4*)(o + 4 * j); ss += (v[j].x * v[j].x + v[j].y * v[j].y) + (v[j].z * v[j].z + v[j].w * v[j].w); }
    ss += dpp_f<DPP_XOR1>(ss); ss += dpp_f<DPP_XOR2>(ss); ss += dpp_f<DPP_HMIR>(ss);
    const float rstd = frsq(ss * (1.f / 128.f) + EPS);
    const v4u z0 = *(const v4u*)z, z1 = *(const v4u*)(z + 8);
    const float* gn = FIN(12) + (16 * lane & 127);
    float zz[16] = {bflo(z0.x), bfhi(z0.x), bflo(z0.y), bfhi(z0.y), bflo(z0.z), bfhi(z0.z), bflo(z0.w), bfhi(z0.w),
                    bflo(z1.x), bfhi(z1.x), bflo(z1.y), bfhi(z1.y), bflo(z1.z), bfhi(z1.z), bflo(z1.w), bfhi(z1.w)};
    unsigned ow[8];
#pragma unroll
    for (int j = 0; j < 8; ++j) { const float a = v[j >> 1][(2 * j) & 3] * rstd * gn[2 * j] * silu_f(zz[2 * j]), bq = v[j >> 1][(2 * j + 1) & 3] * rstd * gn[2 * j + 1] * silu_f(zz[2 * j + 1]); ow[j] = pk2(a, bq); }
    v4u* dst = (v4u*)(WSP(bf16, WS_OG) + (size_t)row * DM + 16 * lane);
    dst[0] = (v4u){ow[0], ow[1], ow[2], ow[3]}; dst[1] = (v4u){ow[4], ow[5], ow[6], ow[7]};
}

typedef __bf16 bf16x2_t __attribute__((ext_vector_type(2)));
__device__ __forceinline__ float dot2_bf16(unsigned w, unsigned x, float acc) { return __builtin_amdgcn_fdot2_f32_bf16(__builtin_bit_cast(bf16x2_t, w), __builtin_bit_cast(bf16x2_t, x), acc, false); }
__device__ __forceinline__ float u2f(unsigned u) { return __builtin_bit_cast(float, u); }
__device__ __forceinline__ unsigned f2u(float f) { return __builtin_bit_cast(unsigned, f); }

constexpr int P8_MAXU = 4;
constexpr int P8_WAVE = P8_MAXU * 2048 + 1024;
constexpr int P8_TOP = 0;
constexpr int P8_TAB = 8 * P8_WAVE;
__device__ __forceinline__ void p8_init_tab(Frame& F) {
    LAS unsigned char* tab = F.lds + P8_TAB;
    if (F.tid < 64) { const int k = F.tid; int i = 0, j = 0;
        if (k < 16) { i = 0; j = k; } else if (k < 24) { i = 1; j = k - 16; } else if (k < 29) { i = 2; j = k - 24; } else if (k < 33) { i = 3; j = k - 29; }
        else if (k < 36) { i = 4; j = k - 33; } else if (k < 38) { i = 5; j = k - 36; } else if (k < 40) { i = 6; j = k - 38; } else if (k < 42) { i = 7; j = k - 40; } else if (k < 50) { i = k - 34; j = 0; }
        tab[k] = (unsigned char)i; tab[64 + k] = (unsigned char)j; }
    __syncthreads();
}
__device__ __forceinline__ int fkey(float x) { const int b = __builtin_bit_cast(int, x); return b ^ ((b >> 31) & 0x7fffffff); }
__device__ __forceinline__ float fkey_inv(int k) { return __builtin_bit_cast(float, k ^ ((k >> 31) & 0x7fffffff)); }
template <int CTRL> __device__ __forceinline__ int dpp_i(int x) { return __builtin_amdgcn_update_dpp(0, x, CTRL, 0xF, 0xF, true); }
__device__ __forceinline__ int imax(int a, int b) { return a > b ? a : b; }
__device__ __forceinline__ int imin(int a, int b) { return a < b ? a : b; }
__device__ __forceinline__ int row_imax16(int x) {
    x = imax(x, dpp_i<0xB1>(x)); x = imax(x, dpp_i<0x4E>(x)); x = imax(x, dpp_i<0x141>(x)); x = imax(x, dpp_i<0x140>(x)); return x;
}
#define ICSWAP(a, b) { const int hi_ = imax(a, b), lo_ = imin(a, b); a = hi_; b = lo_; }
constexpr int IKEY_MIN = (int)0x80000000;
template <int NR>
__device__ __forceinline__ void p8_run(Frame& F, int layer, int w, int rq, int u0, int ustride, int nu) {
    int lane_ = F.lane; asm volatile("" : "+v"(lane_));
    const int lane = lane_, fr = lane & 15, fq = lane >> 4;
    LAS unsigned char* L = F.lds; asm volatile("" : "+v"(L));
    LAS int* toplw = (LAS int*)(L + P8_TOP + F.wave * P8_WAVE);
    LAS float* wins = (LAS float*)(L + P8_TOP + F.wave * P8_WAVE + P8_MAXU * 2048);
    const LAS unsigned char* tab = L + P8_TAB;
    const bf16* Qb = WSP(bf16, WS_QPEER) + (size_t)fr * 2048 + w * 256 + 8 * fq;
    const bf16* SK = WSP(bf16, WS_SUBK) + (size_t)((layer * 8 + w) * 2) * 16384 + (size_t)fr * 128 + 8 * fq;
#pragma unroll 1
    for (int p = 0; p < 2; ++p) {
        bf16x8 bk[32], aq[4];
#pragma unroll
        for (int i = 0; i < 32; ++i) bk[i] = ld8(SK + (size_t)p * 16384 + (size_t)(i >> 2) * 2048 + 32 * (i & 3));
#pragma unroll
        for (int ks = 0; ks < 4; ++ks) aq[ks] = ld8(Qb + (size_t)u0 * 16 * 2048 + p * 128 + 32 * ks);
#pragma unroll 1
        for (int k = 0; k < nu; ++k) {
            LAS int* topl = toplw + k * 512;
            int s[NR][8];
#pragma unroll
            for (int nt = 0; nt < 8; ++nt) { f32x4 acc = {0.f, 0.f, 0.f, 0.f};
#pragma unroll
                for (int ks = 0; ks < 4; ++ks) acc = MFMA16(aq[ks], bk[nt * 4 + ks], acc);
                if (NR == 4) {
#pragma unroll
                    for (int r = 0; r < NR; ++r) s[r][nt] = fkey(u2f((f2u(acc[r]) & ~127u) | (unsigned)(16 * nt + fr)));
                } else { const float av = rq == 0 ? acc[0] : rq == 1 ? acc[1] : rq == 2 ? acc[2] : acc[3]; s[0][nt] = fkey(u2f((f2u(av) & ~127u) | (unsigned)(16 * nt + fr))); } }
            { const int un = u0 + (k + 1 < nu ? k + 1 : k) * ustride;
#pragma unroll
              for (int ks = 0; ks < 4; ++ks) aq[ks] = ld8(Qb + (size_t)un * 16 * 2048 + p * 128 + 32 * ks); }
#pragma unroll
            for (int r = 0; r < NR; ++r) {
                ICSWAP(s[r][0], s[r][1]) ICSWAP(s[r][2], s[r][3]) ICSWAP(s[r][4], s[r][5]) ICSWAP(s[r][6], s[r][7])
                ICSWAP(s[r][0], s[r][2]) ICSWAP(s[r][1], s[r][3]) ICSWAP(s[r][4], s[r][6]) ICSWAP(s[r][5], s[r][7])
                ICSWAP(s[r][1], s[r][2]) ICSWAP(s[r][5], s[r][6]) ICSWAP(s[r][0], s[r][4]) ICSWAP(s[r][3], s[r][7])
                ICSWAP(s[r][1], s[r][5]) ICSWAP(s[r][2], s[r][6]) ICSWAP(s[r][1], s[r][4]) ICSWAP(s[r][3], s[r][6])
                ICSWAP(s[r][2], s[r][4]) ICSWAP(s[r][3], s[r][5]) ICSWAP(s[r][3], s[r][4]) }
            int mine[NR];
#pragma unroll
            for (int r = 0; r < NR; ++r) mine[r] = IKEY_MIN;
#pragma unroll 1
            for (int rd = 0; rd < 16; ++rd) {
                const bool me = fr == rd;
#pragma unroll
                for (int r = 0; r < NR; ++r) {
                    const int mx = row_imax16(s[r][0]);
                    const bool pop = s[r][0] == mx;
#pragma unroll
                    for (int i = 0; i < 7; ++i) s[r][i] = pop ? s[r][i + 1] : s[r][i];
                    s[r][7] = pop ? IKEY_MIN : s[r][7];
                    mine[r] = me ? mx : mine[r];
                }
            }
#pragma unroll
            for (int r = 0; r < NR; ++r) topl[((4 * fq + (NR == 4 ? r : rq)) * 2 + p) * 16 + fr] = mine[r];
        }
    }
    LDS_WAIT();
#pragma unroll 1
    for (int k = 0; k < nu; ++k) {
    LAS int* topl = toplw + k * 512;
    const int r0 = (u0 + k * ustride) * 16;
    int c[NR][4];
#pragma unroll
    for (int r = 0; r < NR; ++r) { const int tk = 4 * fq + (NR == 4 ? r : rq);
#pragma unroll
        for (int m = 0; m < 4; ++m) { const int kc = fr + 16 * m; int cv = IKEY_MIN;
            if (kc < 50) { const int i = tab[kc], j = tab[64 + kc]; const float s1 = u2f(f2u(fkey_inv(topl[(tk * 2 + 0) * 16 + i])) & ~127u), s2 = u2f(f2u(fkey_inv(topl[(tk * 2 + 1) * 16 + j])) & ~127u);
                cv = fkey(u2f((f2u(s1 + s2) & ~63u) | (unsigned)kc)); }
            c[r][m] = cv; }
        ICSWAP(c[r][0], c[r][1]) ICSWAP(c[r][2], c[r][3]) ICSWAP(c[r][0], c[r][2]) ICSWAP(c[r][1], c[r][3]) ICSWAP(c[r][1], c[r][2]) }
    int minec[NR];
#pragma unroll
    for (int r = 0; r < NR; ++r) minec[r] = IKEY_MIN;
#pragma unroll 1
    for (int rd = 0; rd < 16; ++rd) {
        const bool me = fr == rd;
#pragma unroll
        for (int r = 0; r < NR; ++r) {
            const int mx = row_imax16(c[r][0]);
            const bool pop = c[r][0] == mx;
            c[r][0] = pop ? c[r][1] : c[r][0]; c[r][1] = pop ? c[r][2] : c[r][1]; c[r][2] = pop ? c[r][3] : c[r][2]; c[r][3] = pop ? IKEY_MIN : c[r][3];
            minec[r] = me ? mx : minec[r];
        }
    }
#pragma unroll
    for (int r = 0; r < NR; ++r) wins[(4 * fq + (NR == 4 ? r : rq)) * 16 + fr] = fkey_inv(minec[r]);
    LDS_WAIT();
    if (NR == 4 || (fr >> 2) == rq) {
        const int tk = 4 * fq + (fr >> 2), q4 = fr & 3;
        const float w0 = wins[tk * 16]; float den = 0.f;
#pragma unroll
        for (int rd = 0; rd < 16; ++rd) den += __expf(wins[tk * 16 + rd] - w0);
        const float inv = 1.f / den;
        int e[4]; float g[4];
#pragma unroll
        for (int x = 0; x < 4; ++x) { const float wv = wins[tk * 16 + 4 * q4 + x]; const int kc = (int)(f2u(wv) & 63u); const int i = tab[kc], j = tab[64 + kc];
            e[x] = (int)(f2u(fkey_inv(topl[(tk * 2 + 0) * 16 + i])) & 127u) * 128 + (int)(f2u(fkey_inv(topl[(tk * 2 + 1) * 16 + j])) & 127u); g[x] = __expf(wv - w0) * inv; }
        unsigned short* pei = WSP(unsigned short, WS_PEI) + (size_t)(r0 + tk) * 128 + w * 16 + 4 * q4; float* peg = WSP(float, WS_PEG) + (size_t)(r0 + tk) * 128 + w * 16 + 4 * q4;
        *(v2u*)pei = (v2u){(unsigned)e[0] | ((unsigned)e[1] << 16), (unsigned)e[2] | ((unsigned)e[3] << 16)};
        *(f32x4*)peg = (f32x4){g[0], g[1], g[2], g[3]};
    }
    LDS_WAIT();
    }
}
__device__ __forceinline__ void p8_phase(Frame& F, int layer) {
    p8_init_tab(F);
    for (int ub = F.bid; ub < MP / 16; ub += F.G * P8_MAXU) { const int left = (MP / 16 - ub + F.G - 1) / F.G; p8_run<4>(F, layer, F.wave, 0, ub, F.G, left < P8_MAXU ? left : P8_MAXU); }
    for (int qu = F.bid * 8 + F.wave; qu < (MS / 16) * 8 * 4 * 8; qu += F.G * 8) { if ((qu & 7) == 0) { const int x = qu >> 3; p8_run<1>(F, layer, (x >> 2) & 7, x & 3, MP / 16 + (x >> 5), 0, 1); } }
}

constexpr size_t PE_SLICE_BYTES = (size_t)NEXP * 128;
__device__ __forceinline__ f32x2 p9_cvt(unsigned w, bool hi) { return hi ? __builtin_amdgcn_cvt_pk_f32_fp8((int)w, true) : __builtin_amdgcn_cvt_pk_f32_fp8((int)w, false); }
__device__ __forceinline__ f32x2 fma2(f32x2 a, f32x2 b, f32x2 c) { return __builtin_elementwise_fma(a, b, c); }
__device__ __forceinline__ float p9_dot16(const v4u u, const f32x2 (&h)[8]) {
    f32x2 a = {0.f, 0.f}, b = {0.f, 0.f};
    a = fma2(p9_cvt(u.x, false), h[0], a); b = fma2(p9_cvt(u.x, true), h[1], b); a = fma2(p9_cvt(u.y, false), h[2], a); b = fma2(p9_cvt(u.y, true), h[3], b);
    a = fma2(p9_cvt(u.z, false), h[4], a); b = fma2(p9_cvt(u.z, true), h[5], b); a = fma2(p9_cvt(u.w, false), h[6], a); b = fma2(p9_cvt(u.w, true), h[7], b);
    a = a + b; return a.x + a.y;
}
__device__ __forceinline__ void p9_axpy16(const v4u v, float c, f32x2 (&o)[8]) {
    const f32x2 cc = {c, c};
    o[0] = fma2(p9_cvt(v.x, false), cc, o[0]); o[1] = fma2(p9_cvt(v.x, true), cc, o[1]); o[2] = fma2(p9_cvt(v.y, false), cc, o[2]); o[3] = fma2(p9_cvt(v.y, true), cc, o[3]);
    o[4] = fma2(p9_cvt(v.z, false), cc, o[4]); o[5] = fma2(p9_cvt(v.z, true), cc, o[5]); o[6] = fma2(p9_cvt(v.w, false), cc, o[6]); o[7] = fma2(p9_cvt(v.w, true), cc, o[7]);
}
#define P9_GATHER(S, iw) do { _Pragma("unroll") for (int j_ = 0; j_ < 8; ++j_) { const unsigned w_ = (iw)[j_ >> 1]; const unsigned id_ = (j_ & 1) ? (w_ >> 16) : (w_ & 0xffffu); \
        S[j_] = *(const v4u*)(tab + ((id_ << 7) + sub16)); } } while (0)
__device__ __forceinline__ float swapsum16(float x, float y) { unsigned a = __builtin_bit_cast(unsigned, x), b = __builtin_bit_cast(unsigned, y); PSWAP16(a, b); return __builtin_bit_cast(float, a) + __builtin_bit_cast(float, b); }
__device__ __forceinline__ float swapsum32(float x, float y) { unsigned a = __builtin_bit_cast(unsigned, x), b = __builtin_bit_cast(unsigned, y); PSWAP32(a, b); return __builtin_bit_cast(float, a) + __builtin_bit_cast(float, b); }

__device__ __forceinline__ void p9u_wave(Frame& F, int layer, int slice, int first, int stride) {
    int lane_ = F.lane; asm volatile("" : "+v"(lane_));
    const int lane = lane_, gi = lane >> 3, sub = lane & 7;
    const unsigned char* tab = WSP(unsigned char, WS_PU) + (size_t)(layer * 8 + slice) * PE_SLICE_BYTES;
    const unsigned sub16 = (unsigned)sub * 16u;
    const unsigned char* hbase = (const unsigned char*)(WSP(bf16, WS_XNB) + slice * 128 + sub * 16);
    const unsigned char* ibase = (const unsigned char*)(WSP(unsigned short, WS_PEI) + gi * 16);
    unsigned* pa = WSP(unsigned, WS_PA) + slice * 64 + lane;
    int t = first; if (t >= MTOK) return;
    v4u ia, ib, ha, hb, nia, nib, nha, nhb, A[8], B[8];
#define P9U_META(tt, xa, xb, ya, yb) do { const v4u* ip_ = (const v4u*)(ibase + (size_t)(tt) * 256); xa = ip_[0]; xb = ip_[1]; const v4u* hp_ = (const v4u*)(hbase + (size_t)(tt) * 2048); ya = hp_[0]; yb = hp_[1]; } while (0)
    P9U_META(t, ia, ib, ha, hb);
    P9_GATHER(A, ia);
    const bool b0 = sub & 1, b1 = sub & 2, b2 = sub & 4;
#pragma unroll 1
    for (;;) {
        const int tn = t + stride; const bool more = tn < MTOK; const int tl = more ? tn : t;
        P9U_META(tl, nia, nib, nha, nhb);
        P9_GATHER(B, ib);
        f32x2 h[8];
#pragma unroll
        for (int k = 0; k < 4; ++k) { h[k] = (f32x2){bflo(ha[k]), bfhi(ha[k])}; h[4 + k] = (f32x2){bflo(hb[k]), bfhi(hb[k])}; }
        float p[16];
#pragma unroll
        for (int j = 0; j < 8; ++j) p[j] = p9_dot16(A[j], h);
        P9_GATHER(A, nia);
#pragma unroll
        for (int j = 0; j < 8; ++j) p[8 + j] = p9_dot16(B[j], h);
        float q[8], r[4], sv[2];
#pragma unroll
        for (int i = 0; i < 8; ++i) { const float keep = b2 ? p[8 + i] : p[i], send = b2 ? p[i] : p[8 + i]; q[i] = keep + dpp_f<DPP_HMIR>(send); }
#pragma unroll
        for (int i = 0; i < 4; ++i) { const float keep = b0 ? q[2 * i + 1] : q[2 * i], send = b0 ? q[2 * i] : q[2 * i + 1]; r[i] = keep + dpp_f<DPP_XOR1>(send); }
#pragma unroll
        for (int i = 0; i < 2; ++i) { const float keep = b1 ? r[2 * i + 1] : r[2 * i], send = b1 ? r[2 * i] : r[2 * i + 1]; sv[i] = keep + dpp_f<DPP_XOR2>(send); }
        pa[(size_t)t * 512] = pk2(sv[0], sv[1]);
        if (!more) break;
        t = tn; ia = nia; ib = nib; ha = nha; hb = nhb;
    }
#undef P9U_META
}

__device__ __forceinline__ void p9v_wave(Frame& F, int layer, int slice, int first, int stride, int mode) {
    int lane_ = F.lane; asm volatile("" : "+v"(lane_));
    const int lane = lane_, gi = lane >> 3, sub = lane & 7, j0 = 8 * (sub >> 2) + (sub & 3);
    const unsigned char* tab = WSP(unsigned char, WS_PV) + (size_t)(layer * 8 + slice) * PE_SLICE_BYTES;
    const unsigned sub16 = (unsigned)sub * 16u;
    const unsigned char* ibase = (const unsigned char*)(WSP(unsigned short, WS_PEI) + gi * 16);
    const unsigned* pab = WSP(unsigned, WS_PA) + lane;
    const float* pegb = WSP(float, WS_PEG) + gi * 16 + j0;
    const int eoff = slice * 128 + sub * 16 + gi;
    float* xsb = WSP(float, WS_XS) + eoff;
    int t = first; if (t >= MTOK) return;
    v4u ia, ib, nia, nib, A[8], B[8];
    unsigned pw[8], npw[8]; float g0, g1, ng0, ng1, x0, x1, nx0, nx1;
#define P9V_META(tt, xa, xb, pp, ga, gb, ya, yb) do { const v4u* ip_ = (const v4u*)(ibase + (size_t)(tt) * 256); xa = ip_[0]; xb = ip_[1]; \
        _Pragma("unroll") for (int x_ = 0; x_ < 8; ++x_) pp[x_] = pab[(size_t)(tt) * 512 + x_ * 64]; \
        ga = pegb[(size_t)(tt) * 128]; gb = pegb[(size_t)(tt) * 128 + 4]; ya = xsb[(size_t)(tt) * DM]; yb = xsb[(size_t)(tt) * DM + 8]; } while (0)
    P9V_META(t, ia, ib, pw, g0, g1, x0, x1);
    P9_GATHER(A, ia);
#pragma unroll 1
    for (;;) {
        const int tn = t + stride; const bool more = tn < MTOK; const int tl = more ? tn : t;
        P9V_META(tl, nia, nib, npw, ng0, ng1, nx0, nx1);
        P9_GATHER(B, ib);
        float alo = 0.f, ahi = 0.f;
#pragma unroll
        for (int x = 0; x < 8; ++x) { alo += bflo(pw[x]); ahi += bfhi(pw[x]); }
        const float c0 = gelu_tanh(alo * 0.03125f) * g0 * 0.0625f, c1 = gelu_tanh(ahi * 0.03125f) * g1 * 0.0625f;
        f32x2 o[8];
#pragma unroll
        for (int i = 0; i < 8; ++i) o[i] = (f32x2){0.f, 0.f};
#define P9V_C(j) __builtin_bit_cast(float, __builtin_amdgcn_ds_swizzle(__builtin_bit_cast(int, (((j) >> 2) & 1) ? c1 : c0), ((4 * ((j) >> 3) + ((j) & 3)) << 5) | 0x18))
        { const float cj[8] = {P9V_C(0), P9V_C(1), P9V_C(2), P9V_C(3), P9V_C(4), P9V_C(5), P9V_C(6), P9V_C(7)};
#pragma unroll
          for (int j = 0; j < 8; ++j) p9_axpy16(A[j], cj[j], o); }
        P9_GATHER(A, nia);
        { const float cj[8] = {P9V_C(8), P9V_C(9), P9V_C(10), P9V_C(11), P9V_C(12), P9V_C(13), P9V_C(14), P9V_C(15)};
#pragma unroll
          for (int j = 0; j < 8; ++j) p9_axpy16(B[j], cj[j], o); }
#undef P9V_C
        const bool g0b = lane & 8;
        float q[8], r[4], sv[2];
#pragma unroll
        for (int i = 0; i < 8; ++i) { const float keep = g0b ? o[i].y : o[i].x, send = g0b ? o[i].x : o[i].y; q[i] = keep + dpp_f<DPP_ROR8>(send); }
#pragma unroll
        for (int i = 0; i < 4; ++i) r[i] = swapsum16(q[2 * i], q[2 * i + 1]);
#pragma unroll
        for (int i = 0; i < 2; ++i) sv[i] = swapsum32(r[2 * i], r[2 * i + 1]);
        const float y0 = x0 + sv[0], y1 = x1 + sv[1];
        if (mode == 0) {
            float* xs = xsb + (size_t)t * DM; xs[0] = y0; xs[8] = y1;
            bf16* xn = WSP(bf16, WS_XNA) + (size_t)t * DM + eoff; xn[0] = (bf16)f2bf(y0); xn[8] = (bf16)f2bf(y1);
            const float ss = wave_sum(y0 * y0 + y1 * y1);
            if (lane == 0) WSP(float, WS_SSQ)[(size_t)t * 8 + slice] = ss;
        } else {
            float* y = (t < MP ? F.out + O_YP + (size_t)t * DM : F.out + O_YS + (size_t)(t - MP) * DM) + eoff;
            y[0] = y0; y[8] = y1;
        }
        if (!more) break;
        t = tn; ia = nia; ib = nib; g0 = ng0; g1 = ng1; x0 = nx0; x1 = nx1;
#pragma unroll
        for (int x = 0; x < 8; ++x) pw[x] = npw[x];
    }
#undef P9V_META
}
#undef P9_GATHER

constexpr float QSCALE = 0.125f * 1.4426950408889634f;
constexpr int PP_VT = 0;
__device__ __forceinline__ float rms64(float v) { return frsq(wave_sum(v * v) * (1.f / 64.f) + EPS); }

__device__ __forceinline__ void pp_q_row(Frame& F, int row, const float* kvq, const float qg) {
    const int lane = F.lane;
    bf16* qn = WSP(bf16, WS_QN) + (size_t)row * 1024;
#pragma unroll 4
    for (int hd = 0; hd < 16; ++hd) { const float v = kvq[NKV + hd * 64 + lane]; qn[hd * 64 + lane] = (bf16)f2bf(v * rms64(v) * qg); }
    if (lane < 48) WSP(float, WS_GATES)[(size_t)row * 48 + lane] = sigmoid_f(kvq[NKV + 1024 + lane]);
}
__device__ __forceinline__ f32x4 rms64x4(f32x4 v) { const float ss = row_sum16((v.x * v.x + v.y * v.y) + (v.z * v.z + v.w * v.w)); return v * (frsq(ss * (1.f / 64.f) + EPS)); }
__device__ __forceinline__ v2u pk4(f32x4 v) { return (v2u){pk2(v.x, v.y), pk2(v.z, v.w)}; }
__device__ __forceinline__ void pp_prompt_tile(Frame& F, int unit) {
    const int lane = F.lane, w = F.wave, b = unit >> 7, t0 = (unit & 127) * 64, g = lane >> 4, d4 = (lane & 15) * 4;
    LAS unsigned char* L = F.lds; asm volatile("" : "+v"(L));
    LAS bf16* vt = (LAS bf16*)(L + PP_VT);
    const f32x4 kg1 = *(const f32x4*)(FIN(16) + 64 + d4), kg2 = *(const f32x4*)(FIN(16) + 128 + d4), qg = *(const f32x4*)(FIN(22) + d4) * QSCALE;
#pragma unroll 1
    for (int rr = 0; rr < 8; ++rr) {
        const int tl = 8 * w + rr, t = t0 + tl, row = b * PT + t;
        const f32x4* kvq = (const f32x4*)(WSP(float, WS_KVQ) + (size_t)row * NKVQ) + lane;
        f32x4 v[6], q[4], gl = {0.f, 0.f, 0.f, 0.f};
#pragma unroll
        for (int sidx = 0; sidx < 6; ++sidx) v[sidx] = kvq[64 * sidx];
#pragma unroll
        for (int i = 0; i < 4; ++i) q[i] = kvq[64 * (6 + i)];
        if (lane < 12) gl = kvq[640];
        const f32x4 ks = rms64x4(v[2]) * kg1, kw = rms64x4(v[4]) * kg2;
        f32x4* okv = (f32x4*)(F.out + O_KVP + (size_t)row * 1024) + lane;
        okv[0] = v[0]; okv[64] = v[1]; okv[128] = ks; okv[192] = v[3];
        if (t >= PT - WINDOW) { f32x4* owin = (f32x4*)(F.out + O_WINP + ((size_t)b * 512 + (t - (PT - WINDOW))) * 512) + lane; owin[0] = kw; owin[64] = v[5]; }
        const size_t kidx = (((size_t)b * NG + g) * PT + t) * 64 + d4;
        *(v2u*)(WSP(bf16, WS_KSEL) + kidx) = pk4(ks); *(v2u*)(WSP(bf16, WS_KWIN) + kidx) = pk4(kw);
#pragma unroll
        for (int j = 0; j < 4; ++j) { vt[((0 * 4 + g) * 64 + d4 + j) * 72 + tl] = (bf16)f2bf(v[3][j]); vt[((1 * 4 + g) * 64 + d4 + j) * 72 + tl] = (bf16)f2bf(v[5][j]); }
        bf16* qn = WSP(bf16, WS_QN) + (size_t)row * 1024 + g * 64 + d4;
#pragma unroll
        for (int i = 0; i < 4; ++i) *(v2u*)(qn + i * 256) = pk4(rms64x4(q[i]) * qg);
        if (lane < 12) *(f32x4*)(WSP(float, WS_GATES) + (size_t)row * 48 + 4 * lane) = (f32x4){sigmoid_f(gl.x), sigmoid_f(gl.y), sigmoid_f(gl.z), sigmoid_f(gl.w)};
    }
    __syncthreads();
    {
        const int which = F.tid >> 8, gd = F.tid & 255;
        bf16* dst = WSP(bf16, which == 0 ? WS_VSELT : WS_VWINT) + (((size_t)b * NG * 64 + gd) * PT + t0);
        const LAS bf16* src = vt + ((which * 256 + gd) * 72);
#pragma unroll
        for (int i = 0; i < 8; ++i) *(v4u*)(dst + 8 * i) = *(const LAS v4u*)(src + 8 * i);
    }
    __syncthreads();
}
__device__ __forceinline__ void pp_sample_row(Frame& F, int sr) {
    const int lane = F.lane, bs = sr >> 2, i = sr & 3, row = MP + sr;
    const float kg1 = FIN(16)[64 + lane], kg2 = FIN(16)[128 + lane], qg = FIN(22)[lane] * QSCALE;
    const float* kvq = WSP(float, WS_KVQ) + (size_t)row * NKVQ;
    float* okv = F.out + O_KVS + (size_t)sr * 1024;
    float* owin = F.out + O_WINS + ((size_t)bs * 512 + 508 + i) * 512;
#pragma unroll
    for (int g = 0; g < 4; ++g) {
        const float v0 = kvq[0 * 256 + g * 64 + lane], v1 = kvq[1 * 256 + g * 64 + lane], v2 = kvq[2 * 256 + g * 64 + lane];
        const float v3 = kvq[3 * 256 + g * 64 + lane], v4 = kvq[4 * 256 + g * 64 + lane], v5 = kvq[5 * 256 + g * 64 + lane];
        const float ks = v2 * rms64(v2) * kg1, kw = v4 * rms64(v4) * kg2;
        okv[0 * 256 + g * 64 + lane] = v0; okv[1 * 256 + g * 64 + lane] = v1; okv[2 * 256 + g * 64 + lane] = ks; okv[3 * 256 + g * 64 + lane] = v3;
        owin[g * 64 + lane] = kw; owin[256 + g * 64 + lane] = v5;
        const size_t bg = (size_t)bs * NG + g;
        WSP(bf16, WS_SKWIN)[(bg * 544 + 512 + i) * 64 + lane] = (bf16)f2bf(kw);
        WSP(bf16, WS_SVWINT)[(bg * 64 + lane) * 544 + 512 + i] = (bf16)f2bf(v5);
        float* sn = WSP(float, WS_SNEW) + (((size_t)bs * 4 + i) * 2) * 256 + g * 64 + lane;
        sn[0] = ks; sn[256] = v3;
    }
    pp_q_row(F, row, kvq, qg);
}

__device__ __forceinline__ void compress_finish(Frame& F, const f32x4 (&acc)[4], int kv, int blk, bf16* KC, bf16* VCT) {
    const int lane = F.lane, fr = lane & 15, fq = lane >> 4;
    const float* pet = WSP(float, WS_PETERM) + kv * 64;
    bf16x8 hb[2];
#pragma unroll
    for (int s = 0; s < 2; ++s) { f32x4 h0, h1;
#pragma unroll
        for (int r = 0; r < 4; ++r) { h0[r] = gelu_tanh(acc[2 * s][r] + pet[16 * (2 * s) + 4 * fq + r]); h1[r] = gelu_tanh(acc[2 * s + 1][r] + pet[16 * (2 * s + 1) + 4 * fq + r]); }
        hb[s] = cvt8(h0, h1); }
    const float* w2 = FIN(19) + (size_t)kv * 64 * 64;
    f32x4 o[4];
#pragma unroll
    for (int dt = 0; dt < 4; ++dt) { o[dt] = (f32x4){0.f, 0.f, 0.f, 0.f};
#pragma unroll
        for (int s = 0; s < 2; ++s) { f32x4 a0, a1;
#pragma unroll
            for (int jj = 0; jj < 4; ++jj) { a0[jj] = w2[(size_t)(16 * (2 * s) + 4 * fq + jj) * 64 + 16 * dt + fr]; a1[jj] = w2[(size_t)(16 * (2 * s + 1) + 4 * fq + jj) * 64 + 16 * dt + fr]; }
            o[dt] = MFMA16(cvt8(a0, a1), hb[s], o[dt]); } }
    if (kv == 0) {
        float ss = 0.f;
#pragma unroll
        for (int dt = 0; dt < 4; ++dt) ss += (o[dt][0] * o[dt][0] + o[dt][1] * o[dt][1]) + (o[dt][2] * o[dt][2] + o[dt][3] * o[dt][3]);
        ss = x32_sum(x16_sum(ss));
        const float rstd = frsq(ss * (1.f / 64.f) + EPS);
        const float* kg0 = FIN(16);
        if (blk < NCMP) {
#pragma unroll
            for (int dt = 0; dt < 4; ++dt) { const int d = 16 * dt + 4 * fq; v2u ov; ov.x = pk2(o[dt][0] * rstd * kg0[d], o[dt][1] * rstd * kg0[d + 1]); ov.y = pk2(o[dt][2] * rstd * kg0[d + 2], o[dt][3] * rstd * kg0[d + 3]);
                *(v2u*)(KC + (size_t)blk * 64 + d) = ov; }
        } else {
#pragma unroll
            for (int dt = 0; dt < 4; ++dt) *(v2u*)(KC + (size_t)blk * 64 + 16 * dt + 4 * fq) = (v2u){0u, 0u};
        }
    } else {
#pragma unroll
        for (int dt = 0; dt < 4; ++dt)
#pragma unroll
            for (int r = 0; r < 4; ++r) VCT[(size_t)(16 * dt + 4 * fq + r) * 512 + blk] = (blk < NCMP) ? (bf16)f2bf(o[dt][r]) : (bf16)0;
    }
}

template <class RowP>
__device__ __forceinline__ void compress_part(Frame& F, const RowP& rowp, int kv, int j, int r_lo, int r_hi, f32x4 (&acc)[4]) {
    const int lane = F.lane, fr = lane & 15, fq = lane >> 4;
    const bf16* W1 = WSP(bf16, WS_W1T) + (size_t)kv * 64 * 2048 + (size_t)fr * 2048 + 8 * fq;
    const int blk = 16 * j + fr;
#pragma unroll
    for (int mt = 0; mt < 4; ++mt) acc[mt] = (f32x4){0.f, 0.f, 0.f, 0.f};
#pragma unroll 2
    for (int r = r_lo; r < r_hi; ++r) {
        int t = 16 * blk + r; t = t < PAST ? t : PAST - 1;
        const float* rp = rowp(t) + 8 * fq;
#pragma unroll
        for (int hf = 0; hf < 2; ++hf) {
            const f32x4 x0 = *(const f32x4*)(rp + 32 * hf), x1 = *(const f32x4*)(rp + 32 * hf + 4);
            const bf16x8 bfrag = cvt8(x0, x1);
            const int ks = 2 * r + hf;
#pragma unroll
            for (int mt = 0; mt < 4; ++mt) acc[mt] = MFMA16(ld8(W1 + (size_t)mt * 16 * 2048 + 32 * ks), bfrag, acc[mt]);
        }
    }
}
template <class RowP>
__device__ __forceinline__ void compress_tile(Frame& F, const RowP& rowp, int kv, int j, bf16* KC, bf16* VCT) {
    const int lane = F.lane, fr = lane & 15, fq = lane >> 4;
    const bf16* W1 = WSP(bf16, WS_W1T) + (size_t)kv * 64 * 2048 + (size_t)fr * 2048 + 8 * fq;
    const int blk = 16 * j + fr;
    f32x4 acc[4];
#pragma unroll
    for (int mt = 0; mt < 4; ++mt) acc[mt] = (f32x4){0.f, 0.f, 0.f, 0.f};
#pragma unroll 2
    for (int r = 0; r < 32; ++r) {
        int t = 16 * blk + r; t = t < PAST ? t : PAST - 1;
        const float* rp = rowp(t) + 8 * fq;
#pragma unroll
        for (int hf = 0; hf < 2; ++hf) {
            const f32x4 x0 = *(const f32x4*)(rp + 32 * hf), x1 = *(const f32x4*)(rp + 32 * hf + 4);
            const bf16x8 bfrag = cvt8(x0, x1);
            const int ks = 2 * r + hf;
#pragma unroll
            for (int mt = 0; mt < 4; ++mt) acc[mt] = MFMA16(ld8(W1 + (size_t)mt * 16 * 2048 + 32 * ks), bfrag, acc[mt]);
        }
    }
    compress_finish(F, acc, kv, blk, KC, VCT);
}
struct RowPPrompt { const float* base; __device__ __forceinline__ const float* operator()(int t) const { return base + (size_t)t * NKVQ; } };
struct RowPSample { const float* cache; const int* pt; __device__ __forceinline__ const float* operator()(int t) const { return cache + ((size_t)pt[t >> 7] * PAGE + (t & 127)) * 1024; } };

__device__ __forceinline__ void compress_prompt(Frame& F, int id) {
    const int kv = id & 1, j = (id >> 1) & 31, bg = id >> 6, b = bg >> 2, g = bg & 3;
    RowPPrompt rp{WSP(float, WS_KVQ) + (size_t)b * PT * NKVQ + kv * 256 + g * 64};
    compress_tile(F, rp, kv, j, WSP(bf16, WS_KCMP) + (size_t)bg * 512 * 64, WSP(bf16, WS_VCMPT) + (size_t)bg * 64 * 512);
}
constexpr int CP_PART = 81920;
__device__ __forceinline__ void compress_prompt_split(Frame& F, int id) {
    const int kv = id & 1, j = (id >> 1) & 31, bg = id >> 6, b = bg >> 2, g = bg & 3, q = F.wave & 3, lane = F.lane;
    RowPPrompt rp{WSP(float, WS_KVQ) + (size_t)b * PT * NKVQ + kv * 256 + g * 64};
    f32x4 acc[4];
    compress_part(F, rp, kv, j, 8 * q, 8 * q + 8, acc);
    LAS f32x4* part = (LAS f32x4*)(F.lds + CP_PART) + (F.wave >> 2) * 1024;
#pragma unroll
    for (int mt = 0; mt < 4; ++mt) part[(q * 4 + mt) * 64 + lane] = acc[mt];
    __syncthreads();
    if (q == 0) {
#pragma unroll
        for (int mt = 0; mt < 4; ++mt) acc[mt] = (part[(0 * 4 + mt) * 64 + lane] + part[(1 * 4 + mt) * 64 + lane]) + (part[(2 * 4 + mt) * 64 + lane] + part[(3 * 4 + mt) * 64 + lane]);
        compress_finish(F, acc, kv, 16 * j + (lane & 15), WSP(bf16, WS_KCMP) + (size_t)bg * 512 * 64, WSP(bf16, WS_VCMPT) + (size_t)bg * 64 * 512);
    }
    __syncthreads();
}
__device__ __forceinline__ void compress_sample(Frame& F, int id) {
    const int kv = id & 1, j = (id >> 1) & 31, bg = id >> 6, lane = F.lane, fr = lane & 15, fq = lane >> 4;
    const int blk = 16 * j + fr, nb = blk < 511 ? blk + 1 : 511;
    const float* f1 = WSP(float, WS_FS) + ((size_t)bg * 512 + blk) * 256 + kv * 128 + 4 * fq;
    const float* f2 = WSP(float, WS_FS) + ((size_t)bg * 512 + nb) * 256 + kv * 128 + 64 + 4 * fq;
    f32x4 acc[4];
#pragma unroll
    for (int mt = 0; mt < 4; ++mt) acc[mt] = *(const f32x4*)(f1 + 16 * mt) + *(const f32x4*)(f2 + 16 * mt);
    compress_finish(F, acc, kv, blk, WSP(bf16, WS_SKCMP) + (size_t)bg * 512 * 64, WSP(bf16, WS_SVCMPT) + (size_t)bg * 64 * 512);
}

constexpr int NSA_IMP = 0;
constexpr int NSA_Q = 67584;
constexpr int NSA_QLD = 68;
constexpr float LOG2E = 1.4426950408889634f;
#ifndef NSA_SUBUNITS
#define NSA_SUBUNITS 0
#endif
__device__ __forceinline__ float ex2(float x) { return __builtin_amdgcn_exp2f(x); }

struct KvBf16 {
    const bf16* K; const bf16* VT; int ld;
    __device__ __forceinline__ void lane_offsets(int fr, int fq, unsigned& ko, unsigned& vo) const {
        ko = (unsigned)(((8 * (fr >> 2) + (fr & 3)) * 64 + 8 * fq) * 2); vo = (unsigned)((fr * ld + 8 * fq) * 2);
        asm volatile("" : "+v"(ko), "+v"(vo));
    }
    __device__ __forceinline__ bf16x8 kf(int key0, int mt, int ks, unsigned ko) const {
        return *(const bf16x8*)((const char*)K + (size_t)key0 * 128 + (ko + (unsigned)((4 * mt * 64 + 32 * ks) * 2))); }
    __device__ __forceinline__ bf16x8 vf(int key0, int dt, unsigned vo) const {
        return *(const bf16x8*)((const char*)VT + (size_t)key0 * 2 + (vo + (unsigned)(16 * dt * ld * 2))); }
};
struct KvSampleSel {
    const float* cache; const int* pt; const float* snew; int g;
    __device__ __forceinline__ const float* krow(int pos, int slot) const {
        if (pos < PAST) return cache + ((size_t)pt[pos >> 7] * PAGE + (pos & 127)) * 1024 + slot * 256;
        int i = pos - PAST; i = i < 3 ? i : 3; return snew + (size_t)i * 512 + (slot - 2) * 256; }
    __device__ __forceinline__ void lane_offsets(int fr, int fq, unsigned& ko, unsigned& vo) const { ko = (unsigned)(fr | (fq << 8)); vo = ko; asm volatile("" : "+v"(ko), "+v"(vo)); }
    __device__ __forceinline__ bf16x8 kf(int key0, int mt, int ks, unsigned ko) const { const int fr = ko & 255, fq = ko >> 8;
        const float* p = krow(key0 + 8 * (fr >> 2) + 4 * mt + (fr & 3), 2) + 32 * ks + 8 * fq; return cvt8(*(const f32x4*)p, *(const f32x4*)(p + 4)); }
    __device__ __forceinline__ bf16x8 vf(int key0, int dt, unsigned vo) const { const int fr = vo & 255, fq = vo >> 8; f32x4 a, b;
#pragma unroll
        for (int j = 0; j < 4; ++j) { a[j] = krow(key0 + 8 * fq + j, 3)[16 * dt + fr]; b[j] = krow(key0 + 8 * fq + 4 + j, 3)[16 * dt + fr]; }
        return cvt8(a, b); }
};
struct KvFrags { bf16x8 k[2][2]; bf16x8 v[4]; };
template <bool WITHV, class KV>
__device__ __forceinline__ void nsa_load(const KV& kv, int key0, int fr, int fq, KvFrags& f) {
    unsigned ko, vo; kv.lane_offsets(fr, fq, ko, vo);
#pragma unroll
    for (int mt = 0; mt < 2; ++mt)
#pragma unroll
        for (int ks = 0; ks < 2; ++ks) f.k[mt][ks] = kv.kf(key0, mt, ks, ko);
    if (WITHV) {
#pragma unroll
        for (int dt = 0; dt < 4; ++dt) f.v[dt] = kv.vf(key0, dt, vo);
    }
}

template <int NT, int MODE, bool QREG = false>
__device__ __forceinline__ void nsa_core(const KvFrags& f, int key0, const LAS bf16* qrow, int qnt, f32x4 (&O)[NT][4], float (&m)[NT], float (&l)[NT], const float (&invl)[NT], const float (&slope)[NT],
                                         int t, int pmul, int padd, int wlim, bool selok, LAS float* improw, int fq, const bf16x8* qreg = nullptr) {
    float dist[2][4]; bool val[2][4];
#pragma unroll
    for (int mt = 0; mt < 2; ++mt)
#pragma unroll
        for (int r = 0; r < 4; ++r) { const int kk = key0 + 8 * fq + 4 * mt + r; const int dd = t - (pmul * kk + padd); val[mt][r] = selok && dd >= 0 && dd < wlim; dist[mt][r] = val[mt][r] ? (float)dd : 1e6f; }
    float imp_main[2] = {0.f, 0.f}, imp_spill[2] = {0.f, 0.f};
    f32x4 sc[NT][2]; bf16x8 pfr[NT];
#pragma unroll
    for (int nt = 0; nt < NT; ++nt) {
        bf16x8 q0, q1; if (QREG) { q0 = qreg[nt * 2]; q1 = qreg[nt * 2 + 1]; } else { q0 = ld8l(qrow + nt * qnt + 8 * fq); q1 = ld8l(qrow + nt * qnt + 32 + 8 * fq); }
#pragma unroll
        for (int mt = 0; mt < 2; ++mt) { sc[nt][mt] = (f32x4){0.f, 0.f, 0.f, 0.f}; sc[nt][mt] = MFMA16(f.k[mt][0], q0, sc[nt][mt]); sc[nt][mt] = MFMA16(f.k[mt][1], q1, sc[nt][mt]); }
    }
#pragma unroll
    for (int nt = 0; nt < NT; ++nt) {
        f32x4 p[2]; float ps = 0.f;
#pragma unroll
        for (int mt = 0; mt < 2; ++mt)
#pragma unroll
            for (int r = 0; r < 4; ++r) { float pv = ex2(sc[nt][mt][r] - slope[nt] * dist[mt][r]); if (MODE == 2) pv *= invl[nt]; p[mt][r] = pv; ps += pv; }
        if (MODE != 2) l[nt] += ps;
        if (MODE == 2) {
#pragma unroll
            for (int mt = 0; mt < 2; ++mt) { imp_main[mt] += (p[mt][0] + p[mt][1]) + (p[mt][2] + p[mt][3]); imp_spill[mt] += p[mt][3]; }
        }
        if (MODE != 1) pfr[nt] = cvt8(p[0], p[1]);
    }
    if (MODE != 1) {
#pragma unroll
        for (int nt = 0; nt < NT; ++nt)
#pragma unroll
            for (int dt = 0; dt < 4; ++dt) O[nt][dt] = MFMA16(f.v[dt], pfr[nt], O[nt][dt]);
    }
    if (MODE == 2) {
#pragma unroll
        for (int mt = 0; mt < 2; ++mt) { const int j = key0 / 4 + 2 * fq + mt;
            __hip_atomic_fetch_add(improw + j, imp_main[mt], __ATOMIC_RELAXED, __HIP_MEMORY_SCOPE_WORKGROUP);
            __hip_atomic_fetch_add(improw + j + 1, imp_spill[mt], __ATOMIC_RELAXED, __HIP_MEMORY_SCOPE_WORKGROUP); }
    }
}
template <int NT, int MODE, class KV>
__device__ __forceinline__ void nsa_tile(const KV& kv, int key0, const LAS bf16* qrow, int qnt, f32x4 (&O)[NT][4], float (&m)[NT], float (&l)[NT], const float (&invl)[NT], const float (&slope)[NT],
                                         int t, int pmul, int padd, int wlim, bool selok, LAS float* improw, int fr, int fq) {
    KvFrags f; nsa_load<MODE != 1>(kv, key0, fr, fq, f);
    nsa_core<NT, MODE>(f, key0, qrow, qnt, O, m, l, invl, slope, t, pmul, padd, wlim, selok, improw, fq);
}

template <int NT>
__device__ __forceinline__ void nsa_zero(f32x4 (&O)[NT][4], float (&m)[NT], float (&l)[NT]) {
#pragma unroll
    for (int nt = 0; nt < NT; ++nt) { m[nt] = -1e30f; l[nt] = 0.f;
#pragma unroll
        for (int dt = 0; dt < 4; ++dt) O[nt][dt] = (f32x4){0.f, 0.f, 0.f, 0.f}; }
}

template <bool SAMPLE>
__device__ __forceinline__ void nsa_unit(Frame& F, int id) {
    constexpr int NT = SAMPLE ? 1 : 4;
    int lane_ = F.lane; asm volatile("" : "+v"(lane_));
    const int lane = lane_, fr = lane & 15, fq = lane >> 4;
    LAS unsigned char* L = F.lds; asm volatile("" : "+v"(L));
    LAS float* imp = (LAS float*)(L + NSA_IMP + F.wave * 8448);
    LAS bf16* qw = (LAS bf16*)(L + NSA_Q + F.wave * 8704);
    int bg, g, t, row, trow, tmax, row0;
    if (SAMPLE) { bg = id; g = id & 3; t = PAST + (fr >> 2); row0 = MP + (id >> 2) * 4; row = row0 + (fr >> 2); trow = fr >> 2; tmax = PAST + 3; }
    else { bg = id >> 9; g = bg & 3; const int tt = id & 511; t = 16 * tt + fr; row0 = (bg >> 2) * PT + 16 * tt; row = row0 + fr; trow = fr; tmax = 16 * tt + 15; }
    {
        const int nrow = SAMPLE ? 16 : 64;
        for (int i = lane; i < nrow * 8; i += 64) { const int rr = i >> 3, c8 = i & 7;
            *(LAS v4u*)(qw + rr * NSA_QLD + 8 * c8) = *(const v4u*)(WSP(bf16, WS_QN) + (size_t)(row0 + (rr >> 2)) * 1024 + (g * 4 + (rr & 3)) * 64 + 8 * c8); }
    }
    float slope[NT]; int hd[NT];
#pragma unroll
    for (int nt = 0; nt < NT; ++nt) { hd[nt] = g * 4 + (SAMPLE ? (fr & 3) : nt); slope[nt] = ex2(-0.5f * (float)(hd[nt] + 1)) * LOG2E; }
    const LAS bf16* qrow = qw + (SAMPLE ? fr : fr * 4) * NSA_QLD; const int qnt = SAMPLE ? 0 : NSA_QLD;
    const float* gates = WSP(float, WS_GATES) + (size_t)row * 48;
    float* oacc = WSP(float, WS_OACC) + (size_t)row * 1024;
    for (int i = lane; i < 16 * 132; i += 64) imp[i] = 0.f;
    LDS_WAIT();
    f32x4 O[NT][4]; float m[NT], l[NT], invl[NT];
    {
        KvBf16 kv{WSP(bf16, SAMPLE ? WS_SKCMP : WS_KCMP) + (size_t)bg * 512 * 64, WSP(bf16, SAMPLE ? WS_SVCMPT : WS_VCMPT) + (size_t)bg * 64 * 512, 512};
        const int cmax = (tmax - 31) >> 4;
        const int ntile = (tmax >= 31) ? ((cmax < 510 ? cmax : 510) / 32 + 1) : 0;
#pragma unroll
        for (int nt = 0; nt < NT; ++nt) invl[nt] = 0.f;
        nsa_zero<NT>(O, m, l);
        { KvFrags fa, fb; if (ntile > 0) nsa_load<false>(kv, 0, fr, fq, fa);
#pragma unroll 1
          for (int tl = 0; tl < ntile; ++tl) { if (tl + 1 < ntile) nsa_load<false>(kv, 32 * (tl + 1), fr, fq, fb);
            nsa_core<NT, 1>(fa, 32 * tl, qrow, qnt, O, m, l, invl, slope, t, 16, 31, 1 << 30, true, imp + trow * 132, fq); fa = fb; } }
#pragma unroll
        for (int nt = 0; nt < NT; ++nt) { float lt = l[nt]; lt = x32_sum(x16_sum(lt)); invl[nt] = lt > 0.f ? 1.f / lt : 0.f; }
        { KvFrags fa, fb; if (ntile > 0) nsa_load<true>(kv, 0, fr, fq, fa);
#pragma unroll 1
          for (int tl = 0; tl < ntile; ++tl) { if (tl + 1 < ntile) nsa_load<true>(kv, 32 * (tl + 1), fr, fq, fb);
            nsa_core<NT, 2>(fa, 32 * tl, qrow, qnt, O, m, l, invl, slope, t, 16, 31, 1 << 30, true, imp + trow * 132, fq); fa = fb; } }
#pragma unroll
        for (int nt = 0; nt < NT; ++nt) { const float gc = gates[0 * 16 + hd[nt]];
#pragma unroll
            for (int dt = 0; dt < 4; ++dt) *(f32x4*)(oacc + hd[nt] * 64 + 16 * dt + 4 * fq) = O[nt][dt] * gc; }
    }
    LDS_WAIT();
    unsigned selm[4] = {0u, 0u, 0u, 0u};
    {
        const int cur = t >> 6;
        if (!SAMPLE) {
            unsigned v[32];
#pragma unroll
            for (int i = 0; i < 32; ++i) { const int j = 32 * fq + i; const bool forced = (j == 0) | (j == cur) | (j == cur - 1);
                const unsigned key = ((f2u(imp[trow * 132 + j]) & ~127u) | (unsigned)(127 - j)) + 128u;
                v[i] = (!forced && j <= cur) ? key : 0u;
                if (forced) selm[fq] |= 1u << i; }
            unsigned fw = selm[0] | selm[1] | selm[2] | selm[3];
            const unsigned w16 = __shfl_xor(fw, 16), w32 = __shfl_xor(fw, 32), w48 = __shfl_xor(fw, 48);
#pragma unroll
            for (int wd = 0; wd < 4; ++wd) selm[wd] = (fq == wd) ? fw : ((fq ^ 1) == wd) ? w16 : ((fq ^ 2) == wd) ? w32 : w48;
            const int nforced = cur >= 2 ? 3 : cur + 1;
#pragma unroll 1
            for (int rd = 0; rd < 15; ++rd) {
                unsigned mx = v[0];
#pragma unroll
                for (int i = 1; i < 32; ++i) mx = mx > v[i] ? mx : v[i];
                mx = x32_umax(x16_umax(mx));
#pragma unroll
                for (int i = 0; i < 32; ++i) v[i] = (v[i] == mx) ? 0u : v[i];
                if (mx != 0u && rd < 16 - nforced) { const int js = 127 - (int)(mx & 127u);
#pragma unroll
                    for (int wd = 0; wd < 4; ++wd) selm[wd] |= ((js >> 5) == wd) ? (1u << (js & 31)) : 0u; }
            }
        } else {
            const int li = (fr & 3) * 4 + fq;
            unsigned v[8];
#pragma unroll
            for (int i = 0; i < 8; ++i) { const int j = li * 8 + i; v[i] = (j >= 1 && j <= 126) ? (((f2u(imp[trow * 132 + j]) & ~127u) | (unsigned)(127 - j)) + 128u) : 0u; }
            selm[0] = 1u; selm[3] = 1u << 31;
#pragma unroll 1
            for (int rd = 0; rd < 13; ++rd) {
                unsigned mx = v[0];
#pragma unroll
                for (int i = 1; i < 8; ++i) mx = mx > v[i] ? mx : v[i];
                { unsigned o = dpp_u<DPP_XOR1>(mx); mx = mx > o ? mx : o; o = dpp_u<DPP_XOR2>(mx); mx = mx > o ? mx : o; mx = x32_umax(x16_umax(mx)); }
#pragma unroll
                for (int i = 0; i < 8; ++i) v[i] = (v[i] == mx) ? 0u : v[i];
                if (mx != 0u) { const int js = 127 - (int)(mx & 127u);
#pragma unroll
                    for (int wd = 0; wd < 4; ++wd) selm[wd] |= ((js >> 5) == wd) ? (1u << (js & 31)) : 0u; }
            }
        }
    }
    if (SAMPLE || !NSA_SUBUNITS) {
        nsa_zero<NT>(O, m, l);
        unsigned un[4];
#pragma unroll
        for (int wd = 0; wd < 4; ++wd) { unsigned x = selm[wd]; x |= __shfl_xor(x, 1); x |= __shfl_xor(x, 2); x |= __shfl_xor(x, 4); x |= __shfl_xor(x, 8); un[wd] = (unsigned)__builtin_amdgcn_readfirstlane((int)x); }
        KvSampleSel kvs{FIN(2) + g * 64, (const int*)FIN(6) + (SAMPLE ? (id >> 2) : 0) * NPAGES, WSP(float, WS_SNEW) + (size_t)(SAMPLE ? (id >> 2) : 0) * 2048 + g * 64, g};
        KvBf16 kvp{WSP(bf16, WS_KSEL) + (size_t)bg * PT * 64, WSP(bf16, WS_VSELT) + (size_t)bg * 64 * PT, PT};
        if (SAMPLE) {
#pragma unroll 1
        for (int wd = 0; wd < 4; ++wd) {
            unsigned mm = un[wd];
            const unsigned mine = wd == 0 ? selm[0] : wd == 1 ? selm[1] : wd == 2 ? selm[2] : selm[3];
            while (mm) {
                const int bit = __builtin_ctz(mm); mm &= mm - 1u; const int j = 32 * wd + bit;
                const bool ok = (mine >> bit) & 1u;
#pragma unroll 1
                for (int hh = 0; hh < 2; ++hh) { nsa_tile<NT, 0>(kvs, 64 * j + 32 * hh, qrow, qnt, O, m, l, invl, slope, t, 1, 0, 1 << 30, ok, imp, fr, fq); __builtin_amdgcn_sched_barrier(0); }
            }
        }
        } else {
            int wdc = 0; unsigned mmc = un[0];
            while (wdc < 3 && mmc == 0u) { ++wdc; mmc = wdc == 1 ? un[1] : wdc == 2 ? un[2] : un[3]; }
            KvFrags fa, fb; int jc = -1, hc = 0;
            if (mmc) { jc = 32 * wdc + __builtin_ctz(mmc); mmc &= mmc - 1u; nsa_load<true>(kvp, 64 * jc, fr, fq, fa); }
#pragma unroll 1
            while (jc >= 0) {
                int jn = jc, hn = hc + 1;
                if (hn == 2) { hn = 0;
                    while (wdc < 3 && mmc == 0u) { ++wdc; mmc = wdc == 1 ? un[1] : wdc == 2 ? un[2] : un[3]; }
                    if (mmc) { jn = 32 * wdc + __builtin_ctz(mmc); mmc &= mmc - 1u; } else jn = -1; }
                if (jn >= 0) nsa_load<true>(kvp, 64 * jn + 32 * hn, fr, fq, fb);
                const int wj = jc >> 5, bj = jc & 31;
                const unsigned mine = wj == 0 ? selm[0] : wj == 1 ? selm[1] : wj == 2 ? selm[2] : selm[3];
                nsa_core<NT, 0>(fa, 64 * jc + 32 * hc, qrow, qnt, O, m, l, invl, slope, t, 1, 0, 1 << 30, (mine >> bj) & 1u, imp, fq);
                fa = fb; jc = jn; hc = hn;
            }
        }
        if (SAMPLE) nsa_tile<NT, 0>(kvs, 64 * 128, qrow, qnt, O, m, l, invl, slope, t, 1, 0, 1 << 30, true, imp, fr, fq);
#pragma unroll
        for (int nt = 0; nt < NT; ++nt) { float lt = l[nt]; lt = x32_sum(x16_sum(lt)); const float sc = gates[1 * 16 + hd[nt]] / fmaxf(lt, 1e-30f);
#pragma unroll
            for (int dt = 0; dt < 4; ++dt) { f32x4* o = (f32x4*)(oacc + hd[nt] * 64 + 16 * dt + 4 * fq); *o = *o + O[nt][dt] * sc; } }
    } else {
        unsigned ms[4][4];
#pragma unroll
        for (int s = 0; s < 4; ++s)
#pragma unroll
            for (int wd = 0; wd < 4; ++wd) ms[s][wd] = __shfl(selm[wd], 4 * s + (fr >> 2));
        unsigned su[4][4], un[4];
#pragma unroll
        for (int wd = 0; wd < 4; ++wd) { un[wd] = 0u;
#pragma unroll
            for (int s = 0; s < 4; ++s) { unsigned x = ms[s][wd]; x |= __shfl_xor(x, 4); x |= __shfl_xor(x, 8); su[s][wd] = (unsigned)__builtin_amdgcn_readfirstlane((int)x); un[wd] |= su[s][wd]; } }
        const int hds = g * 4 + (fr & 3); float slp[1]; slp[0] = ex2(-0.5f * (float)(hds + 1)) * LOG2E;
        const int tb = (id & 511) * 16 + (fr >> 2);
        f32x4 Os[4][1][4]; float mS[4][1], lS[4][1]; float inv1[1] = {0.f};
#pragma unroll
        for (int s = 0; s < 4; ++s) nsa_zero<1>(Os[s], mS[s], lS[s]);
        KvBf16 kvp{WSP(bf16, WS_KSEL) + (size_t)bg * PT * 64, WSP(bf16, WS_VSELT) + (size_t)bg * 64 * PT, PT};
        int wdc = 0; unsigned mmc = un[0];
        while (wdc < 3 && mmc == 0u) { ++wdc; mmc = wdc == 1 ? un[1] : wdc == 2 ? un[2] : un[3]; }
        KvFrags fa, fb;
        int jc = -1, hc = 0;
        if (mmc) { jc = 32 * wdc + __builtin_ctz(mmc); mmc &= mmc - 1u; nsa_load<true>(kvp, 64 * jc, fr, fq, fa); }
#pragma unroll 1
        while (jc >= 0) {
            int jn = jc, hn = hc + 1;
            if (hn == 2) { hn = 0;
                while (wdc < 3 && mmc == 0u) { ++wdc; mmc = wdc == 1 ? un[1] : wdc == 2 ? un[2] : un[3]; }
                if (mmc) { jn = 32 * wdc + __builtin_ctz(mmc); mmc &= mmc - 1u; } else jn = -1; }
            if (jn >= 0) nsa_load<true>(kvp, 64 * jn + 32 * hn, fr, fq, fb);
            const int wj = jc >> 5, bj = jc & 31;
#pragma unroll
            for (int s = 0; s < 4; ++s) {
                const unsigned suw = wj == 0 ? su[s][0] : wj == 1 ? su[s][1] : wj == 2 ? su[s][2] : su[s][3];
                if ((suw >> bj) & 1u) {
                    const unsigned mw = wj == 0 ? ms[s][0] : wj == 1 ? ms[s][1] : wj == 2 ? ms[s][2] : ms[s][3];
                    nsa_core<1, 0>(fa, 64 * jc + 32 * hc, qw + (16 * s + fr) * NSA_QLD, 0, Os[s], mS[s], lS[s], inv1, slp, tb + 4 * s, 1, 0, 1 << 30, (mw >> bj) & 1u, imp, fq);
                }
            }
            fa = fb; jc = jn; hc = hn;
        }
#pragma unroll
        for (int s = 0; s < 4; ++s) { float lt = lS[s][0]; lt = x32_sum(x16_sum(lt));
            const size_t rs = (size_t)(row0 + 4 * s + (fr >> 2));
            const float sc = WSP(float, WS_GATES)[rs * 48 + 16 + hds] / fmaxf(lt, 1e-30f);
#pragma unroll
            for (int dt = 0; dt < 4; ++dt) { f32x4* o = (f32x4*)(WSP(float, WS_OACC) + rs * 1024 + hds * 64 + 16 * dt + 4 * fq); *o = *o + Os[s][0][dt] * sc; } }
    }
    {
        nsa_zero<NT>(O, m, l);
        KvBf16 kv = SAMPLE ? KvBf16{WSP(bf16, WS_SKWIN) + (size_t)bg * 544 * 64, WSP(bf16, WS_SVWINT) + (size_t)bg * 64 * 544, 544}
                           : KvBf16{WSP(bf16, WS_KWIN) + (size_t)bg * PT * 64, WSP(bf16, WS_VWINT) + (size_t)bg * 64 * PT, PT};
        int k0, k1, padd;
        if (SAMPLE) { k0 = 0; k1 = 544; padd = PAST - WINDOW; }
        else { const int lo = tmax - 15 - (WINDOW - 1); k0 = (lo > 0 ? lo : 0) & ~31; k1 = tmax + 1; padd = 0; }
        { KvFrags fa, fb; nsa_load<true>(kv, k0, fr, fq, fa);
#pragma unroll 1
          for (int kk = k0; kk < k1; kk += 32) { if (kk + 32 < k1) nsa_load<true>(kv, kk + 32, fr, fq, fb);
            nsa_core<NT, 0>(fa, kk, qrow, qnt, O, m, l, invl, slope, t, 1, padd, WINDOW, true, imp, fq); fa = fb; } }
// ... 12 lines not shown
struct NwStage { v4u k, v; };
__device__ __forceinline__ void nw_load(const bf16* K, const bf16* VT, int ld, int key0, int tid, NwStage& s) {
    s.k = *(const v4u*)(K + (size_t)(key0 + (tid >> 3)) * 64 + 8 * (tid & 7));
    s.v = *(const v4u*)(VT + (size_t)(tid >> 3) * ld + key0 + 8 * (tid & 7));
}
__device__ __forceinline__ void nw_store(LAS unsigned char* buf, int tid, const NwStage& s) {
    const int kk = tid >> 3, c8 = tid & 7, k32 = kk & 31;
    const int rho = 32 * (kk >> 5) + 16 * ((k32 >> 2) & 1) + 4 * (k32 >> 3) + (k32 & 3);
    *(LAS v4u*)(buf + rho * 144 + c8 * 16) = s.k;
    *(LAS v4u*)(buf + 9216 + kk * 144 + c8 * 16) = s.v;
}
template <bool WITHV>
__device__ __forceinline__ void nw_frags(const LAS unsigned char* buf, int th, int fr, int fq, KvFrags& f) {
#pragma unroll
    for (int mt = 0; mt < 2; ++mt)
#pragma unroll
        for (int ks = 0; ks < 2; ++ks) f.k[mt][ks] = *(const LAS bf16x8*)(buf + (32 * th + 16 * mt + fr) * 144 + (32 * ks + 8 * fq) * 2);
    if (WITHV) {
#pragma unroll
        for (int dt = 0; dt < 4; ++dt) f.v[dt] = *(const LAS bf16x8*)(buf + 9216 + (16 * dt + fr) * 144 + (32 * th + 8 * fq) * 2);
    }
}
#define NW_PIPE(Kp, VTp, ldv, NB, BLK, BODY) do { const int nb_ = (NB); \
        if (nb_ > 0) { NwStage st_; nw_load(Kp, VTp, ldv, BLK(0), F.tid, st_); nw_store(stg, F.tid, st_); } \
        __syncthreads(); \
        _Pragma("unroll 1") for (int ib_ = 0; ib_ < nb_; ++ib_) { \
            NwStage st_; const bool more_ = ib_ + 1 < nb_; if (more_) nw_load(Kp, VTp, ldv, BLK(ib_ + 1), F.tid, st_); \
            const LAS unsigned char* buf_ = stg + (ib_ & 1) * NW_STG_BYTES; const int key0_ = BLK(ib_); \
            BODY(buf_, key0_) \
            if (more_) nw_store(stg + ((ib_ + 1) & 1) * NW_STG_BYTES, F.tid, st_); \
            __syncthreads(); } } while (0)

__device__ __forceinline__ void nsa_wg(Frame& F, int bg, int qb) {
    int lane_ = F.lane; asm volatile("" : "+v"(lane_));
    const int lane = lane_, fr = lane & 15, fq = lane >> 4, w = F.wave, g = bg & 3;
    LAS unsigned char* L = F.lds; asm volatile("" : "+v"(L));
    LAS float* imp = (LAS float*)(L + NSA_IMP + w * 8448);
    LAS unsigned char* stg = L + NW_STG;
    LAS unsigned* wun = (LAS unsigned*)(L + NW_UN); volatile LAS unsigned char* blist = (volatile LAS unsigned char*)(L + NW_UN + 16);
    const int tt = qb * 8 + w, t = 16 * tt + fr, row0 = (bg >> 2) * PT + 16 * tt, row = row0 + fr, tw0 = 16 * tt, tw1 = tw0 + 15;
    float slope[4]; bf16x8 qreg[8];
#pragma unroll
    for (int nt = 0; nt < 4; ++nt) { slope[nt] = ex2(-0.5f * (float)(g * 4 + nt + 1)) * LOG2E;
        const bf16* qp = WSP(bf16, WS_QN) + (size_t)row * 1024 + (g * 4 + nt) * 64 + 8 * fq; qreg[2 * nt] = ld8(qp); qreg[2 * nt + 1] = ld8(qp + 32); }
    const float* gates = WSP(float, WS_GATES) + (size_t)row * 48;
    float* oacc = WSP(float, WS_OACC) + (size_t)row * 1024;
    for (int i = lane; i < 16 * 132; i += 64) imp[i] = 0.f;
    if (F.tid < 4) wun[F.tid] = 0u;
    f32x4 O[4][4]; float m[4], l[4], invl[4];
    {
        const bf16* Kc = WSP(bf16, WS_KCMP) + (size_t)bg * 512 * 64; const bf16* Vc = WSP(bf16, WS_VCMPT) + (size_t)bg * 64 * 512;
        const int cmax = (128 * qb + 127 - 31) >> 4, ncb = (cmax < 510 ? cmax : 510) / 64 + 1;
#pragma unroll
        for (int nt = 0; nt < 4; ++nt) invl[nt] = 0.f;
        nsa_zero<4>(O, m, l);
#define NW_BLK(i) (64 * (i))
#define NW_CMP1(buf, k0) { _Pragma("unroll 1") for (int th = 0; th < 2; ++th) if (16 * ((k0) + 32 * th) + 31 <= tw1) { KvFrags f; nw_frags<false>(buf, th, fr, fq, f); \
            nsa_core<4, 1, true>(f, (k0) + 32 * th, nullptr, 0, O, m, l, invl, slope, t, 16, 31, 1 << 30, true, imp + fr * 132, fq, qreg); } }
        NW_PIPE(Kc, Vc, 512, ncb, NW_BLK, NW_CMP1);
#pragma unroll
        for (int nt = 0; nt < 4; ++nt) { const float lt = x32_sum(x16_sum(l[nt])); invl[nt] = lt > 0.f ? 1.f / lt : 0.f; }
#define NW_CMP2(buf, k0) { _Pragma("unroll 1") for (int th = 0; th < 2; ++th) if (16 * ((k0) + 32 * th) + 31 <= tw1) { KvFrags f; nw_frags<true>(buf, th, fr, fq, f); \
            nsa_core<4, 2, true>(f, (k0) + 32 * th, nullptr, 0, O, m, l, invl, slope, t, 16, 31, 1 << 30, true, imp + fr * 132, fq, qreg); } }
        NW_PIPE(Kc, Vc, 512, ncb, NW_BLK, NW_CMP2);
#pragma unroll
        for (int nt = 0; nt < 4; ++nt) { const float gc = gates[0 * 16 + g * 4 + nt];
#pragma unroll
            for (int dt = 0; dt < 4; ++dt) *(f32x4*)(oacc + (g * 4 + nt) * 64 + 16 * dt + 4 * fq) = O[nt][dt] * gc; }
    }
    LDS_WAIT();
    unsigned selm[4] = {0u, 0u, 0u, 0u};
    {
        const int cur = t >> 6;
        unsigned v[32];
#pragma unroll
        for (int i = 0; i < 32; ++i) { const int j = 32 * fq + i; const bool forced = (j == 0) | (j == cur) | (j == cur - 1);
            const unsigned key = ((f2u(imp[fr * 132 + j]) & ~127u) | (unsigned)(127 - j)) + 128u;
            v[i] = (!forced && j <= cur) ? key : 0u;
            if (forced) selm[fq] |= 1u << i; }
        unsigned fw = selm[0] | selm[1] | selm[2] | selm[3];
        const unsigned w16 = __shfl_xor(fw, 16), w32 = __shfl_xor(fw, 32), w48 = __shfl_xor(fw, 48);
#pragma unroll
        for (int wd = 0; wd < 4; ++wd) selm[wd] = (fq == wd) ? fw : ((fq ^ 1) == wd) ? w16 : ((fq ^ 2) == wd) ? w32 : w48;
        const int nforced = cur >= 2 ? 3 : cur + 1;
#pragma unroll 1
        for (int rd = 0; rd < 15; ++rd) {
            unsigned mx = v[0];
#pragma unroll
            for (int i = 1; i < 32; ++i) mx = mx > v[i] ? mx : v[i];
            mx = x32_umax(x16_umax(mx));
#pragma unroll
            for (int i = 0; i < 32; ++i) v[i] = (v[i] == mx) ? 0u : v[i];
            if (mx != 0u && rd < 16 - nforced) { const int js = 127 - (int)(mx & 127u);
#pragma unroll
                for (int wd = 0; wd < 4; ++wd) selm[wd] |= ((js >> 5) == wd) ? (1u << (js & 31)) : 0u; }
        }
    }
    unsigned un[4];
#pragma unroll
    for (int wd = 0; wd < 4; ++wd) { unsigned x = selm[wd]; x |= dpp_u<DPP_XOR1>(x); x |= dpp_u<DPP_XOR2>(x); x |= dpp_u<DPP_HMIR>(x); x |= dpp_u<DPP_MIR>(x); un[wd] = (unsigned)__builtin_amdgcn_readfirstlane((int)x); }
    if (lane < 4) __hip_atomic_fetch_or(wun + lane, lane == 0 ? un[0] : lane == 1 ? un[1] : lane == 2 ? un[2] : un[3], __ATOMIC_RELAXED, __HIP_MEMORY_SCOPE_WORKGROUP);
    __syncthreads();
    unsigned wu[4];
#pragma unroll
    for (int wd = 0; wd < 4; ++wd) wu[wd] = (unsigned)__builtin_amdgcn_readfirstlane((int)wun[wd]);
    {
        nsa_zero<4>(O, m, l);
        const bf16* Ks = WSP(bf16, WS_KSEL) + (size_t)bg * PT * 64; const bf16* Vs = WSP(bf16, WS_VSELT) + (size_t)bg * 64 * PT;
        const int nsb = __builtin_popcount(wu[0]) + __builtin_popcount(wu[1]) + __builtin_popcount(wu[2]) + __builtin_popcount(wu[3]);
        if (F.tid < 128) { const int j = F.tid, wj = j >> 5, bj = j & 31; const unsigned ww = wj == 0 ? wu[0] : wj == 1 ? wu[1] : wj == 2 ? wu[2] : wu[3];
            if ((ww >> bj) & 1u) { int pos = __builtin_popcount(ww & ((1u << bj) - 1u)); if (wj > 0) pos += __builtin_popcount(wu[0]); if (wj > 1) pos += __builtin_popcount(wu[1]); if (wj > 2) pos += __builtin_popcount(wu[2]);
                blist[pos] = (unsigned char)j; } }
        __syncthreads();
#define NW_SBLK(i) (64 * (int)blist[(i)])
#define NW_SEL(buf, k0) { const int j_ = (k0) >> 6, wj_ = j_ >> 5, bj_ = j_ & 31; const unsigned uw_ = wj_ == 0 ? un[0] : wj_ == 1 ? un[1] : wj_ == 2 ? un[2] : un[3]; \
            if ((uw_ >> bj_) & 1u) { const unsigned mine_ = wj_ == 0 ? selm[0] : wj_ == 1 ? selm[1] : wj_ == 2 ? selm[2] : selm[3]; const bool ok_ = (mine_ >> bj_) & 1u; \
                _Pragma("unroll 1") for (int th = 0; th < 2; ++th) { KvFrags f; nw_frags<true>(buf, th, fr, fq, f); \
                    nsa_core<4, 0, true>(f, (k0) + 32 * th, nullptr, 0, O, m, l, invl, slope, t, 1, 0, 1 << 30, ok_, imp, fq, qreg); } } }
        NW_PIPE(Ks, Vs, PT, nsb, NW_SBLK, NW_SEL);
#pragma unroll
        for (int nt = 0; nt < 4; ++nt) { const float lt = x32_sum(x16_sum(l[nt])); const float sc = gates[1 * 16 + g * 4 + nt] / fmaxf(lt, 1e-30f);
#pragma unroll
            for (int dt = 0; dt < 4; ++dt) { f32x4* o = (f32x4*)(oacc + (g * 4 + nt) * 64 + 16 * dt + 4 * fq); *o = *o + O[nt][dt] * sc; } }
    }
    {
        nsa_zero<4>(O, m, l);
        const bf16* Kw = WSP(bf16, WS_KWIN) + (size_t)bg * PT * 64; const bf16* Vw = WSP(bf16, WS_VWINT) + (size_t)bg * 64 * PT;
        const int lo = 128 * qb - (WINDOW - 1), kb0 = (lo > 0 ? lo : 0) >> 6, kb1 = (128 * qb + 127) >> 6, nwb = kb1 - kb0 + 1;
#define NW_WBLK(i) (64 * (kb0 + (i)))
#define NW_WIN(buf, k0) { _Pragma("unroll 1") for (int th = 0; th < 2; ++th) { const int kk_ = (k0) + 32 * th; if (kk_ <= tw1 && kk_ + 31 >= tw0 - (WINDOW - 1)) { KvFrags f; nw_frags<true>(buf, th, fr, fq, f); \
                nsa_core<4, 0, true>(f, kk_, nullptr, 0, O, m, l, invl, slope, t, 1, 0, WINDOW, true, imp, fq, qreg); } } }
        NW_PIPE(Kw, Vw, PT, nwb, NW_WBLK, NW_WIN);
        bf16* on = WSP(bf16, WS_OG) + (size_t)row * 1024;
#pragma unroll
        for (int nt = 0; nt < 4; ++nt) { const float lt = x32_sum(x16_sum(l[nt])); const float sc = gates[2 * 16 + g * 4 + nt] / fmaxf(lt, 1e-30f);
#pragma unroll
            for (int dt = 0; dt < 4; ++dt) { const f32x4 o = *(const f32x4*)(oacc + (g * 4 + nt) * 64 + 16 * dt + 4 * fq) + O[nt][dt] * sc;
                *(v2u*)(on + (g * 4 + nt) * 64 + 16 * dt + 4 * fq) = (v2u){pk2(o[0], o[1]), pk2(o[2], o[3])}; } }
    }
    __syncthreads();
}

constexpr int SW_Q = 0;
constexpr int SW_IMPP = 2304;
constexpr int SW_IMPT = SW_IMPP + 8 * 2112;
constexpr int SW_LP = SW_IMPT + 2112;
constexpr int SW_OP = SW_LP + 3 * 8 * 16 * 4;
static_assert(SW_OP + 8 * 3 * 16 * 64 * 4 <= RING_BYTES, "sample NSA LDS map");
__device__ __forceinline__ void nsa_sample_wg(Frame& F, int id) {
    int lane_ = F.lane; asm volatile("" : "+v"(lane_));
    const int lane = lane_, fr = lane & 15, fq = lane >> 4, w = F.wave, g = id & 3, bs = id >> 2;
    LAS unsigned char* L = F.lds; asm volatile("" : "+v"(L));
    LAS bf16* qw = (LAS bf16*)(L + SW_Q);
    LAS float* impP = (LAS float*)(L + SW_IMPP) + w * 528; LAS float* impT = (LAS float*)(L + SW_IMPT);
    LAS float* LP = (LAS float*)(L + SW_LP); LAS float* OP = (LAS float*)(L + SW_OP);
    const int t = PAST + (fr >> 2), row0 = MP + bs * 4, trow = fr >> 2, hd = g * 4 + (fr & 3);
    if (F.tid < 128) { const int rr = F.tid >> 3, c8 = F.tid & 7;
        *(LAS v4u*)(qw + rr * NSA_QLD + 8 * c8) = *(const v4u*)(WSP(bf16, WS_QN) + (size_t)(row0 + (rr >> 2)) * 1024 + (g * 4 + (rr & 3)) * 64 + 8 * c8); }
    for (int i = lane; i < 528; i += 64) impP[i] = 0.f;
    __syncthreads();
    float slope[1] = {ex2(-0.5f * (float)(hd + 1)) * LOG2E};
    const LAS bf16* qrow = qw + fr * NSA_QLD;
    f32x4 O[1][4]; float m[1], l[1], invl[1] = {0.f};
#define SW_PUT_O(br) { _Pragma("unroll") for (int dt = 0; dt < 4; ++dt) *(LAS f32x4*)(OP + ((w * 3 + (br)) * 16 + fr) * 64 + 16 * dt + 4 * fq) = O[0][dt]; }
#define SW_PUT_L(br) { const float lt_ = x32_sum(x16_sum(l[0])); if (fq == 0) LP[((br) * 8 + w) * 16 + fr] = lt_; }
    {
        KvBf16 kv{WSP(bf16, WS_SKCMP) + (size_t)id * 512 * 64, WSP(bf16, WS_SVCMPT) + (size_t)id * 64 * 512, 512};
        nsa_zero<1>(O, m, l);
#pragma unroll 1
        for (int tl = w; tl < 16; tl += 8) nsa_tile<1, 1>(kv, 32 * tl, qrow, 0, O, m, l, invl, slope, t, 16, 31, 1 << 30, true, impP + trow * 132, fr, fq);
        SW_PUT_L(0)
        __syncthreads();
        { float lt = 0.f;
#pragma unroll
          for (int ww = 0; ww < 8; ++ww) lt += LP[(0 * 8 + ww) * 16 + fr];
          invl[0] = lt > 0.f ? 1.f / lt : 0.f; }
#pragma unroll 1
        for (int tl = w; tl < 16; tl += 8) nsa_tile<1, 2>(kv, 32 * tl, qrow, 0, O, m, l, invl, slope, t, 16, 31, 1 << 30, true, impP + trow * 132, fr, fq);
        SW_PUT_O(0)
    }
    __syncthreads();
    for (int i = F.tid; i < 528; i += 512) { float s = 0.f;
#pragma unroll
        for (int ww = 0; ww < 8; ++ww) s += ((LAS float*)(L + SW_IMPP))[ww * 528 + i];
        impT[i] = s; }
    __syncthreads();
    unsigned selm[4] = {1u, 0u, 0u, 1u << 31};
    {
        const int li = (fr & 3) * 4 + fq;
        unsigned v[8];
#pragma unroll
        for (int i = 0; i < 8; ++i) { const int j = li * 8 + i; v[i] = (j >= 1 && j <= 126) ? (((f2u(impT[trow * 132 + j]) & ~127u) | (unsigned)(127 - j)) + 128u) : 0u; }
#pragma unroll 1
        for (int rd = 0; rd < 13; ++rd) {
            unsigned mx = v[0];
#pragma unroll
            for (int i = 1; i < 8; ++i) mx = mx > v[i] ? mx : v[i];
            { unsigned o = dpp_u<DPP_XOR1>(mx); mx = mx > o ? mx : o; o = dpp_u<DPP_XOR2>(mx); mx = mx > o ? mx : o; mx = x32_umax(x16_umax(mx)); }
#pragma unroll
            for (int i = 0; i < 8; ++i) v[i] = (v[i] == mx) ? 0u : v[i];
            if (mx != 0u) { const int js = 127 - (int)(mx & 127u);
#pragma unroll
                for (int wd = 0; wd < 4; ++wd) selm[wd] |= ((js >> 5) == wd) ? (1u << (js & 31)) : 0u; }
        }
    }
    {
        nsa_zero<1>(O, m, l);
        unsigned un[4];
#pragma unroll
        for (int wd = 0; wd < 4; ++wd) { unsigned x = selm[wd]; x |= dpp_u<DPP_XOR1>(x); x |= dpp_u<DPP_XOR2>(x); x |= dpp_u<DPP_HMIR>(x); x |= dpp_u<DPP_MIR>(x); un[wd] = (unsigned)__builtin_amdgcn_readfirstlane((int)x); }
        KvSampleSel kvs{FIN(2) + g * 64, (const int*)FIN(6) + bs * NPAGES, WSP(float, WS_SNEW) + (size_t)bs * 2048 + g * 64, g};
        int q = 0;
#pragma unroll 1
        for (int wd = 0; wd < 4; ++wd) {
            unsigned mm = un[wd];
            const unsigned mine = wd == 0 ? selm[0] : wd == 1 ? selm[1] : wd == 2 ? selm[2] : selm[3];
            while (mm) {
                const int bit = __builtin_ctz(mm); mm &= mm - 1u; const int j = 32 * wd + bit;
                const bool ok = (mine >> bit) & 1u;
#pragma unroll 1
                for (int hh = 0; hh < 2; ++hh, ++q) if ((q & 7) == w) { nsa_tile<1, 0>(kvs, 64 * j + 32 * hh, qrow, 0, O, m, l, invl, slope, t, 1, 0, 1 << 30, ok, impP, fr, fq); __builtin_amdgcn_sched_barrier(0); }
            }
        }
        if ((q & 7) == w) nsa_tile<1, 0>(kvs, 64 * 128, qrow, 0, O, m, l, invl, slope, t, 1, 0, 1 << 30, true, impP, fr, fq);
        SW_PUT_O(1) SW_PUT_L(1)
    }
    {
        nsa_zero<1>(O, m, l);
        KvBf16 kv{WSP(bf16, WS_SKWIN) + (size_t)id * 544 * 64, WSP(bf16, WS_SVWINT) + (size_t)id * 64 * 544, 544};
#pragma unroll 1
        for (int kk = 32 * w; kk < 544; kk += 256) nsa_tile<1, 0>(kv, kk, qrow, 0, O, m, l, invl, slope, t, 1, PAST - WINDOW, WINDOW, true, impP, fr, fq);
        SW_PUT_O(2) SW_PUT_L(2)
    }
    __syncthreads();
    {
        const int r = F.tid >> 5, d0 = (F.tid & 31) * 2, rowg = row0 + (r >> 2), hdr = g * 4 + (r & 3);
        float o0 = 0.f, o1 = 0.f;
#pragma unroll
        for (int br = 0; br < 3; ++br) { float a0 = 0.f, a1 = 0.f, lt = 0.f;
#pragma unroll
            for (int ww = 0; ww < 8; ++ww) { const f32x2 x = *(const LAS f32x2*)(OP + ((ww * 3 + br) * 16 + r) * 64 + d0); a0 += x.x; a1 += x.y; if (br > 0) lt += LP[(br * 8 + ww) * 16 + r]; }
            const float sc = WSP(float, WS_GATES)[(size_t)rowg * 48 + br * 16 + hdr] * (br == 0 ? 1.f : 1.f / fmaxf(lt, 1e-30f));
            o0 += a0 * sc; o1 += a1 * sc; }
        *(unsigned*)(WSP(bf16, WS_OG) + (size_t)rowg * 1024 + hdr * 64 + d0) = pk2(o0, o1);
    }
    __syncthreads();
#undef SW_PUT_O
#undef SW_PUT_L
}


#ifndef MK_SINGLE
#define MK_SINGLE 1
#endif
constexpr int NPHASE = 21;
struct Args { const float* in[29]; float* out; unsigned char* ws; int ph_lo, ph_hi; };
static_assert(sizeof(Args) == 31 * 8 + 8, "Args has no padding");

__global__ void __launch_bounds__(512, 2) mk_fwd(Args args) {
    extern __shared__ __attribute__((aligned(16))) unsigned char lds_raw[];
    Frame F;
    F.lds = (LAS unsigned char*)lds_raw;
    F.tid = threadIdx.x; F.lane = F.tid & 63; F.wave = __builtin_amdgcn_readfirstlane(F.tid >> 6);
    F.G = gridDim.x; F.bid = blockIdx.x;
    F.ka = (const __attribute__((address_space(4))) char*)__builtin_amdgcn_kernarg_segment_ptr();
    F.out = args.out; F.ws = args.ws;
    volatile LAS unsigned* MISC = (volatile LAS unsigned*)(F.lds + MISC_OFF);
    for (int u = F.tid; u < (LDS_BYTES - LDSCTL_OFF) / 4; u += 512) ((LAS unsigned*)(F.lds + LDSCTL_OFF))[u] = 0u;
    __syncthreads();
    unsigned* barw = (unsigned*)(F.ws + WS_CTL) + 4096;
    XcdBarrier bar; bar.bar = barw; bar.x = 0; bar.st = nullptr;
    const int lo = args.ph_lo, hi = args.ph_hi;
    if (hi - lo > 1) bar = xcd_barrier_post(barw, MISC + 8);
#ifndef PH_MASK
#define PH_MASK 0xFFFFFFFFu
#endif
#define IN(k) (((PH_MASK >> (k)) & 1u) && lo <= (k) && (k) < hi)
#define SEAM(k) do { if (IN(k) && IN((k) + 1)) xcd_barrier(bar); } while (0)
    const int gw = F.bid * 8 + F.wave, NGW = F.G * 8;

#ifndef REPX
#define REPX 0
#endif
#ifndef REPY
#define REPY 0
#endif
#ifndef REP_MASK
#define REP_MASK 0u
#endif
#define PHASE(k, ...) if (IN(k)) { _Pragma("unroll 1") for (int rep_ = 0; rep_ < (int)((REP_MASK >> (k)) & 1u) + 1; ++rep_) { if (rep_) xcd_barrier(bar); __VA_ARGS__ } } SEAM(k);
    PHASE(0, p0_prologue(F);)
    if (IN(1) && F.G != 256) { for (int task = F.bid; task < 512; task += F.G) fs_direct_task(F, task); }
    if (IN(1) && IN(2) && F.G != 256) xcd_barrier(bar);
    PHASE(2, gemm_all(F, WSP(bf16, WS_XNA), WSP(bf16, WS_WIN_T), 4096, FnBf16{WSP(bf16, WS_PROJ), 4096});)
    PHASE(3, for (int u = F.bid; u < 2048 + 256; u += F.G) { if (u < 2048) p2_chunk(F, u); else p2_sample(F, u - 2048); })
    PHASE(4, if (F.G == 256) { const int x = F.bid & 7, idx = F.bid >> 3;
                 if (idx < 8) p3_scan(F, x * 2 + (idx >> 2), idx & 3);
                 else { const int j = (idx - 8) * 8 + x;
                        const size_t n8 = (size_t)2 * NEXP * DM / 8; const int p0 = j < 128 ? 6 * j : 768 + 13 * (j - 128), p1 = p0 + (j < 128 ? 6 : 13);
                        peer_tables_to_fp8(F, (size_t)F.tid, (size_t)512, n8 * p0 / 1600, n8 * p1 / 1600);
                        __syncthreads();
                        for (int task = j; task < 512; task += 192) fs_direct_task(F, task); } }
             else { for (int u = F.bid; u < 64; u += F.G) p3_scan(F, u >> 2, u & 3); })
    PHASE(5, for (int r = gw; r < MTOK; r += NGW) p4_row(F, r);
             for (int id = gw; id < 8192; id += NGW) compress_sample(F, id);)
    PHASE(6, gemm_all(F, WSP(bf16, WS_OG), WSP(bf16, WS_WOA_T), 1024, FnResid{WSP(float, WS_XS), FIN(0), FIN(1)});)
    PHASE(7, for (int r = gw; r < MTOK; r += NGW) rms_row_to_bf16(WSP(float, WS_XS) + (size_t)r * DM, WSP(bf16, WS_XNB) + (size_t)r * DM, F.lane);)
    PHASE(8, gemm_all(F, WSP(bf16, WS_XNB), WSP(bf16, WS_WPQ_T), 2048, FnBf16{WSP(bf16, WS_QPEER), 2048});)
    PHASE(9, p8_phase(F, 0);)
    int pg_slice = F.bid & 7, pg_first = (F.bid >> 3) * 8 + F.wave, pg_stride = ((F.G - (F.bid & 7) + 7) >> 3) * 8;
#define PEER_GROUPS() do { if (MISC[8 + 3] != 0u && (F.G & 7) == 0) { const unsigned c_ = xb_ld(&barw[XB_XCNT(F.lane & 15)]); const bool ok_ = (F.lane & 15) < 8 ? c_ == (unsigned)(F.G >> 3) : c_ == 0u; \
        if (__builtin_amdgcn_ballot_w64(ok_) == ~0ull && bar.x < 8u) { pg_slice = (int)bar.x; pg_first = (int)MISC[8 + 2] * 8 + F.wave; pg_stride = F.G; } } } while (0)
    PHASE(10, PEER_GROUPS(); p9u_wave(F, 0, pg_slice, pg_first, pg_stride);)
    PHASE(11, PEER_GROUPS(); p9v_wave(F, 0, pg_slice, pg_first, pg_stride, 0);)
    PHASE(12, gemm_all(F, WSP(bf16, WS_XNA), WSP(bf16, WS_WKVQ_T), NKVQ, FnKvq{WSP(float, WS_KVQ), WSP(float, WS_SSQ)});)
    PHASE(13, for (int u = F.bid; u < 256; u += F.G) pp_prompt_tile(F, u);
              if (F.G == 256) { compress_prompt_split(F, F.bid * 2 + (F.wave >> 2)); if (F.wave == 7 && F.bid < MS) pp_sample_row(F, F.bid); }
              else { for (int r = gw; r < MS; r += NGW) pp_sample_row(F, r); for (int id = gw; id < 512; id += NGW) compress_prompt(F, id); })
    PHASE(14, if (F.G == 256) {
                  _Pragma("unroll 1") for (int q_ = 0; q_ < 1 + REPX; ++q_) { if (F.bid < 128) nsa_sample_wg(F, F.bid); }
                  __syncthreads();
                  nsa_wg(F, F.bid & 7, F.bid >> 3); nsa_wg(F, F.bid & 7, 63 - (F.bid >> 3));
              } else { for (int id = gw; id < 128 + 4096; id += NGW) { if (id < 128) nsa_unit<true>(F, id); else nsa_unit<false>(F, id - 128); } })
    PHASE(15, gemm_all(F, WSP(bf16, WS_OG), WSP(bf16, WS_WOB_T), 1024, FnResid{WSP(float, WS_XS), WSP(float, WS_XS), WSP(float, WS_XS) + (size_t)MP * DM});)
    PHASE(16, for (int r = gw; r < MTOK; r += NGW) rms_row_to_bf16(WSP(float, WS_XS) + (size_t)r * DM, WSP(bf16, WS_XNB) + (size_t)r * DM, F.lane);)
    PHASE(17, gemm_all(F, WSP(bf16, WS_XNB), WSP(bf16, WS_WPQ_T) + (size_t)2048 * 1024, 2048, FnBf16{WSP(bf16, WS_QPEER), 2048});)
    PHASE(18, p8_phase(F, 1);)
    PHASE(19, PEER_GROUPS(); p9u_wave(F, 1, pg_slice, pg_first, pg_stride);)
    PHASE(20, PEER_GROUPS(); p9v_wave(F, 1, pg_slice, pg_first, pg_stride, 1);)
#undef IN
#undef SEAM
}

extern "C" void kernel_launch(void* const* d_in, const int* in_sizes, int n_in, void* d_out, int out_size, void* d_ws, size_t ws_size, hipStream_t stream) {
    static int grid = 0;
    if (grid == 0) {
        if (n_in != 29 || (size_t)out_size != O_END || ws_size < WS_END) { fprintf(stderr, "kernel_launch: unexpected shapes n_in %d out %d ws %zu (need %zu)\n", n_in, out_size, ws_size, (size_t)WS_END); grid = -1; return; }
        int dev = 0, cus = 0, per_cu = 0;
        if (hipGetDevice(&dev) != hipSuccess || hipDeviceGetAttribute(&cus, hipDeviceAttributeMultiprocessorCount, dev) != hipSuccess) { grid = -1; return; }
        if (hipFuncSetAttribute((const void*)mk_fwd, hipFuncAttributeMaxDynamicSharedMemorySize, LDS_BYTES) != hipSuccess) { fprintf(stderr, "kernel_launch: hipFuncSetAttribute failed\n"); grid = -1; return; }
        if (hipOccupancyMaxActiveBlocksPerMultiprocessor(&per_cu, (const void*)mk_fwd, 512, LDS_BYTES) != hipSuccess || per_cu < 1) fprintf(stderr, "kernel_launch: occupancy query reports %d\n", per_cu);
        (void)hipGetLastError();
        grid = cus;
    }
    if (grid < 0) return;
    if (hipMemsetAsync((char*)d_ws + WS_CTL, 0, CTL_BYTES, stream) != hipSuccess) return;
    Args a{};
    for (int i = 0; i < 29; ++i) a.in[i] = (const float*)d_in[i];
    a.out = (float*)d_out; a.ws = (unsigned char*)d_ws;
#if MK_SINGLE
    a.ph_lo = 0; a.ph_hi = NPHASE;
    hipLaunchKernelGGL(mk_fwd, dim3(grid), dim3(512), LDS_BYTES, stream, a);
#else
    for (int p = 0; p < NPHASE; ++p) { a.ph_lo = p; a.ph_hi = p + 1; hipLaunchKernelGGL(mk_fwd, dim3(grid), dim3(512), LDS_BYTES, stream, a); }
#endif
    const hipError_t le = hipPeekAtLastError();
    if (le != hipSuccess) fprintf(stderr, "kernel_launch: launch failed: %s\n", hipGetErrorName(le));
}
```

Baseline: 2.614 ms.

## Store intermediate workspace buffers in bf16 and prefetch rows in epilogue passes

Switches several fp32 workspace intermediates to bf16: the KVQ projection output, the sample compression partial sums (FS), the GDN U buffer, and the GDN output. This roughly halves their memory traffic, and the matching GU layout and consumer loads are adjusted to fit. It also software-prefetches the next row in p4_rows and pp_prompt_tile, splits the triangular-solve accumulation into four chains, and reorders NSA work-group assignments. The cost is lower precision in these intermediates, which could move outputs closer to tolerance limits.

```diff
diff --git a/kernel.hip b/kernel.hip
--- a/kernel.hip
+++ b/kernel.hip
@@ -419,14 +419,14 @@
     __device__ __forceinline__ void e4(int row, int col, f32x4 a) const { *(f32x4*)(O + (size_t)row * ld + col) = a; }
 };
 struct FnKvq {
-    float* O; const float* ssq;
+    bf16* O; const float* ssq;
     __device__ __forceinline__ float rstd(int row) const { const f32x4 s0 = *(const f32x4*)(ssq + (size_t)row * 8), s1 = *(const f32x4*)(ssq + (size_t)row * 8 + 4);
         return frsq((((s0.x + s0.y) + (s0.z + s0.w)) + ((s1.x + s1.y) + (s1.z + s1.w))) * (1.f / DM) + EPS); }
     __device__ __forceinline__ void e8(int row, int col, f32x4 a, f32x4 b) const {
-        if (col < NKVQ_REAL) { const float rs = rstd(row); float* o = O + (size_t)row * NKVQ + col; *(f32x4*)o = a * rs; *(f32x4*)(o + 4) = b * rs; }
+        if (col < NKVQ_REAL) { const float rs = rstd(row); a = a * rs; b = b * rs; *(v4u*)(O + (size_t)row * NKVQ + col) = (v4u){pk2(a.x, a.y), pk2(a.z, a.w), pk2(b.x, b.y), pk2(b.z, b.w)}; }
     }
     __device__ __forceinline__ void e4(int row, int col, f32x4 a) const {
-        if (col < NKVQ_REAL) *(f32x4*)(O + (size_t)row * NKVQ + col) = a * rstd(row);
+        if (col < NKVQ_REAL) { a = a * rstd(row); *(v2u*)(O + (size_t)row * NKVQ + col) = (v2u){pk2(a.x, a.y), pk2(a.z, a.w)}; }
     }
 };
 
@@ -534,11 +534,11 @@
 #undef FD_DATA
 #undef FD_WLOAD
 #undef FD_WSTORE
-    float* fs = WSP(float, WS_FS) + ((size_t)(bs * 4 + g) * 512 + c0 + fr) * 256 + kv * 128 + 4 * fq;
+    bf16* fs = WSP(bf16, WS_FS) + ((size_t)(bs * 4 + g) * 512 + c0 + fr) * 256 + kv * 128 + 4 * fq;
 #pragma unroll
     for (int nt = 0; nt < 2; ++nt)
 #pragma unroll
-        for (int mt = 0; mt < 8; ++mt) *(f32x4*)(fs + (size_t)nt * 16 * 256 + 16 * mt) = acc[nt][mt];
+        for (int mt = 0; mt < 8; ++mt) *(v2u*)(fs + (size_t)nt * 16 * 256 + 16 * mt) = (v2u){pk2(acc[nt][mt][0], acc[nt][mt][1]), pk2(acc[nt][mt][2], acc[nt][mt][3])};
     __syncthreads();
 }
 
@@ -748,16 +748,16 @@
         float t[32];
 #pragma unroll
         for (int i = 0; i < 32; ++i) {
-            float acc0 = (i == cc) ? 1.f : 0.f, acc1 = 0.f;
+            float acc0 = (i == cc) ? 1.f : 0.f, acc1 = 0.f, acc2 = 0.f, acc3 = 0.f;
 #pragma unroll
             for (int j4 = 0; j4 < (i + 3) / 4; ++j4) {
                 const f32x4 a = *(const LAS f32x4*)(Ab + i * AM_LD + 4 * j4);
                 if (4 * j4 + 0 < i) acc0 = __builtin_fmaf(-a.x, t[4 * j4 + 0], acc0);
                 if (4 * j4 + 1 < i) acc1 = __builtin_fmaf(-a.y, t[4 * j4 + 1], acc1);
-                if (4 * j4 + 2 < i) acc0 = __builtin_fmaf(-a.z, t[4 * j4 + 2], acc0);
-                if (4 * j4 + 3 < i) acc1 = __builtin_fmaf(-a.w, t[4 * j4 + 3], acc1);
+                if (4 * j4 + 2 < i) acc2 = __builtin_fmaf(-a.z, t[4 * j4 + 2], acc2);
+                if (4 * j4 + 3 < i) acc3 = __builtin_fmaf(-a.w, t[4 * j4 + 3], acc3);
             }
-            t[i] = acc0 + acc1;
+            t[i] = (acc0 + acc1) + (acc2 + acc3);
             asm volatile("" : "+v"(t[i]));
             __builtin_amdgcn_sched_barrier(0);
         }
@@ -791,9 +791,9 @@
 #pragma unroll
             for (int s = 0; s < 2; ++s) tb[x][s] = ld8l(Tb + (16 * x + fr) * TB_LD + 32 * s + 8 * fq);
         const bf16x8 bv0 = ld8l(vbT + (16 * w + fr) * KT_LD + 8 * fq), bv1 = ld8l(vbT + (16 * w + fr) * KT_LD + 32 + 8 * fq);
-        f32x4* gu = (f32x4*)(WSP(float, WS_GU) + chunk * 8192) + (size_t)w * 256 + lane;
-#pragma unroll
-        for (int mt = 0; mt < 4; ++mt) { f32x4 acc = {0.f, 0.f, 0.f, 0.f}; acc = MFMA16(tb[mt][0], bv0, acc); acc = MFMA16(tb[mt][1], bv1, acc); gu[mt * 64] = acc; }
+        bf16* gu = WSP(bf16, WS_GU) + chunk * 8192 + ((size_t)((w >> 1) * 4 * 64 + lane) * 2 + (w & 1)) * 4;
+#pragma unroll
+        for (int mt = 0; mt < 4; ++mt) { f32x4 acc = {0.f, 0.f, 0.f, 0.f}; acc = MFMA16(tb[mt][0], bv0, acc); acc = MFMA16(tb[mt][1], bv1, acc); *(v2u*)(gu + mt * 64 * 8) = (v2u){pk2(acc[0], acc[1]), pk2(acc[2], acc[3])}; }
         const bf16x8 ak0 = ld8l(kbgT + (16 * w + fr) * KT_LD + 8 * fq), ak1 = ld8l(kbgT + (16 * w + fr) * KT_LD + 32 + 8 * fq);
         bf16* gw = WSP(bf16, WS_GW) + chunk * 8192;
 #pragma unroll
@@ -895,7 +895,7 @@
         const int i = tid >> 7, dv = tid & 127; float o = qs_acc;
 #pragma unroll
         for (int j = 0; j < 4; ++j) if (j <= i) o += DOT[16 + i * 4 + j] * expf(gc[i] - gc[j]) * VN[j * 128 + dv];
-        WSP(float, WS_OGDN)[(row0 + i) * DM + h * 128 + dv] = o;
+        WSP(bf16, WS_OGDN)[(row0 + i) * DM + h * 128 + dv] = (bf16)f2bf(o);
     }
     {
         const int dv = tid & 127, dg = tid >> 7; const float el = expf(gc[3]);
@@ -920,8 +920,8 @@
     const int b = bh >> 3, h = bh & 7;
     LAS bf16* Sl = (LAS bf16*)(F.lds + P3_S); LAS bf16* Vl = (LAS bf16*)(F.lds + P3_VN);
     const bf16* GW = WSP(bf16, WS_GW); const bf16* GQ = WSP(bf16, WS_GQ); const bf16* GKT = WSP(bf16, WS_GKT); const bf16* GQK = WSP(bf16, WS_GQK);
-    const float* GU = WSP(float, WS_GU); const float* GDEC = WSP(float, WS_GDEC);
-    float* OG = WSP(float, WS_OGDN);
+    const bf16* GU = WSP(bf16, WS_GU); const float* GDEC = WSP(float, WS_GDEC);
+    bf16* OG = WSP(bf16, WS_OGDN);
     f32x4 Sacc[2];
 #pragma unroll
     for (int n = 0; n < 2; ++n) { Sacc[n] = (f32x4){0.f, 0.f, 0.f, 0.f}; v2u z = {0u, 0u}; *(LAS v2u*)(Sl + (n * 16 + fr) * 136 + 16 * w + 4 * fq) = z; }
@@ -933,21 +933,21 @@
         const bf16* p1_ = (w < 4 ? GW : GQ) + ch_ * 8192 + (size_t)(m * 4 * 64 + lane) * 8;        \
         _Pragma("unroll") for (int k_ = 0; k_ < 4; ++k_) R.a1[k_] = ld8(p1_ + 512 * k_); \
         const bf16* pk_ = GKT + ch_ * 8192 + (size_t)(w * 2 * 64 + lane) * 8; R.ak0 = ld8(pk_); R.ak1 = ld8(pk_ + 512); \
-        const unsigned char* px_ = w < 4 ? (const unsigned char*)(GU + ch_ * 8192 + ((size_t)(2 * s) * 256 + m * 64 + lane) * 4) : (const unsigned char*)(GQK + ch_ * 4096 + (size_t)(m * 2 * 64 + lane) * 8); \
-        R.x0 = *(const v4u*)px_; R.x1 = *(const v4u*)(px_ + (w < 4 ? 4096 : 1024));        \
+        const unsigned char* px_ = w < 4 ? (const unsigned char*)(GU + ch_ * 8192 + ((size_t)(s * 4 + m) * 64 + lane) * 8) : (const unsigned char*)(GQK + ch_ * 4096 + (size_t)(m * 2 * 64 + lane) * 8); \
+        R.x0 = *(const v4u*)px_; R.x1 = *(const v4u*)(px_ + (w < 4 ? 0 : 1024));        \
         R.dec = GDEC[ch_]; } while (0)
 #define P3_STEP(R, c) do { \
         f32x4 acc[2]; \
         _Pragma("unroll") for (int n = 0; n < 2; ++n) { acc[n] = (f32x4){0.f, 0.f, 0.f, 0.f}; \
             _Pragma("unroll") for (int k = 0; k < 4; ++k) acc[n] = MFMA16(R.a1[k], ld8l(Sl + (n * 16 + fr) * 136 + 32 * k + 8 * fq), acc[n]); } \
-        if (w < 4) { _Pragma("unroll") for (int n = 0; n < 2; ++n) { const f32x4 vn = __builtin_bit_cast(f32x4, n == 0 ? R.x0 : R.x1) - acc[n]; v2u o; o.x = pk2(vn[0], vn[1]); o.y = pk2(vn[2], vn[3]); \
+        if (w < 4) { _Pragma("unroll") for (int n = 0; n < 2; ++n) { const unsigned ua_ = n == 0 ? R.x0.x : R.x0.z, ub_ = n == 0 ? R.x0.y : R.x0.w; const f32x4 vn = (f32x4){bflo(ua_), bfhi(ua_), bflo(ub_), bfhi(ub_)} - acc[n]; v2u o; o.x = pk2(vn[0], vn[1]); o.y = pk2(vn[2], vn[3]); \
             *(LAS v2u*)(Vl + (n * 16 + fr) * 72 + 16 * m + 4 * fq) = o; } } \
         asm volatile("s_waitcnt lgkmcnt(0)\n\ts_barrier" ::: "memory"); \
         bf16x8 v0[2], v1[2]; \
         _Pragma("unroll") for (int n = 0; n < 2; ++n) { v0[n] = ld8l(Vl + (n * 16 + fr) * 72 + 8 * fq); v1[n] = ld8l(Vl + (n * 16 + fr) * 72 + 32 + 8 * fq); } \
         if (w >= 4) { _Pragma("unroll") for (int n = 0; n < 2; ++n) { acc[n] = MFMA16(__builtin_bit_cast(bf16x8, R.x0), v0[n], acc[n]); acc[n] = MFMA16(__builtin_bit_cast(bf16x8, R.x1), v1[n], acc[n]); \
-            float* o = OG + ((size_t)b * PT + (c) * CHUNK + 16 * m + 4 * fq) * DM + h * 128 + 32 * s + 16 * n + fr; \
-            _Pragma("unroll") for (int r = 0; r < 4; ++r) o[(size_t)r * DM] = acc[n][r]; } } \
+            bf16* o = OG + ((size_t)b * PT + (c) * CHUNK + 16 * m + 4 * fq) * DM + h * 128 + 32 * s + 16 * n + fr; \
+            _Pragma("unroll") for (int r = 0; r < 4; ++r) o[(size_t)r * DM] = (bf16)f2bf(acc[n][r]); } } \
         { float d_ = R.dec;        \
           _Pragma("unroll") for (int n = 0; n < 2; ++n) asm volatile("v_mul_f32 %0, %0, %4\n\tv_mul_f32 %1, %1, %4\n\tv_mul_f32 %2, %2, %4\n\tv_mul_f32 %3, %3, %4" : "+v"(Sacc[n][0]), "+v"(Sacc[n][1]), "+v"(Sacc[n][2]), "+v"(Sacc[n][3]) : "v"(d_)); } \
         _Pragma("unroll") for (int n = 0; n < 2; ++n) { Sacc[n] = MFMA16(R.ak0, v0[n], Sacc[n]); Sacc[n] = MFMA16(R.ak1, v1[n], Sacc[n]); \
@@ -971,24 +971,35 @@
         for (int r = 0; r < 4; ++r) So[(size_t)(16 * w + 4 * fq + r) * 128 + 32 * s + 16 * n + fr] = Sacc[n][r];
 }
 
-__device__ __forceinline__ void p4_row(Frame& F, int row) {
+__device__ __forceinline__ void p4_rows(Frame& F, int first, int stride) {
     const int lane = F.lane;
-    const float* o = WSP(float, WS_OGDN) + (size_t)row * DM + 16 * lane;
-    const bf16* z = WSP(bf16, WS_PROJ) + (size_t)row * 4096 + 3072 + 16 * lane;
-    f32x4 v[4]; float ss = 0.f;
-#pragma unroll
-    for (int j = 0; j < 4; ++j) { v[j] = *(const f32x4*)(o + 4 * j); ss += (v[j].x * v[j].x + v[j].y * v[j].y) + (v[j].z * v[j].z + v[j].w * v[j].w); }
-    ss += dpp_f<DPP_XOR1>(ss); ss += dpp_f<DPP_XOR2>(ss); ss += dpp_f<DPP_HMIR>(ss);
-    const float rstd = frsq(ss * (1.f / 128.f) + EPS);
-    const v4u z0 = *(const v4u*)z, z1 = *(const v4u*)(z + 8);
-    const float* gn = FIN(12) + (16 * lane & 127);
-    float zz[16] = {bflo(z0.x), bfhi(z0.x), bflo(z0.y), bfhi(z0.y), bflo(z0.z), bfhi(z0.z), bflo(z0.w), bfhi(z0.w),
-                    bflo(z1.x), bfhi(z1.x), bflo(z1.y), bfhi(z1.y), bflo(z1.z), bfhi(z1.z), bflo(z1.w), bfhi(z1.w)};
-    unsigned ow[8];
-#pragma unroll
-    for (int j = 0; j < 8; ++j) { const float a = v[j >> 1][(2 * j) & 3] * rstd * gn[2 * j] * silu_f(zz[2 * j]), bq = v[j >> 1][(2 * j + 1) & 3] * rstd * gn[2 * j + 1] * silu_f(zz[2 * j + 1]); ow[j] = pk2(a, bq); }
-    v4u* dst = (v4u*)(WSP(bf16, WS_OG) + (size_t)row * DM + 16 * lane);
-    dst[0] = (v4u){ow[0], ow[1], ow[2], ow[3]}; dst[1] = (v4u){ow[4], ow[5], ow[6], ow[7]};
+    if (first >= MTOK) return;
+    float gn[16];
+    { const f32x4* gp = (const f32x4*)(FIN(12) + (16 * lane & 127));
+#pragma unroll
+      for (int j = 0; j < 4; ++j) { const f32x4 g4 = gp[j]; gn[4 * j] = g4.x; gn[4 * j + 1] = g4.y; gn[4 * j + 2] = g4.z; gn[4 * j + 3] = g4.w; } }
+    v4u no0, no1, nz0, nz1;
+#define P4_FETCH(rw) do { const bf16* o_ = WSP(bf16, WS_OGDN) + (size_t)(rw) * DM + 16 * lane; const bf16* z_ = WSP(bf16, WS_PROJ) + (size_t)(rw) * 4096 + 3072 + 16 * lane; \
+        no0 = *(const v4u*)o_; no1 = *(const v4u*)(o_ + 8); nz0 = *(const v4u*)z_; nz1 = *(const v4u*)(z_ + 8); } while (0)
+    P4_FETCH(first);
+#pragma unroll 1
+    for (int row = first; row < MTOK; row += stride) {
+        f32x4 v[4]; const v4u z0 = nz0, z1 = nz1; float ss = 0.f;
+#pragma unroll
+        for (int j = 0; j < 4; ++j) { const unsigned wa = j < 2 ? (j == 0 ? no0.x : no0.z) : (j == 2 ? no1.x : no1.z), wb = j < 2 ? (j == 0 ? no0.y : no0.w) : (j == 2 ? no1.y : no1.w);
+            v[j] = (f32x4){bflo(wa), bfhi(wa), bflo(wb), bfhi(wb)}; ss += (v[j].x * v[j].x + v[j].y * v[j].y) + (v[j].z * v[j].z + v[j].w * v[j].w); }
+        { const int nr = row + stride < MTOK ? row + stride : row; P4_FETCH(nr); }
+        ss += dpp_f<DPP_XOR1>(ss); ss += dpp_f<DPP_XOR2>(ss); ss += dpp_f<DPP_HMIR>(ss);
+        const float rstd = frsq(ss * (1.f / 128.f) + EPS);
+        float zz[16] = {bflo(z0.x), bfhi(z0.x), bflo(z0.y), bfhi(z0.y), bflo(z0.z), bfhi(z0.z), bflo(z0.w), bfhi(z0.w),
+                        bflo(z1.x), bfhi(z1.x), bflo(z1.y), bfhi(z1.y), bflo(z1.z), bfhi(z1.z), bflo(z1.w), bfhi(z1.w)};
+        unsigned ow[8];
+#pragma unroll
+        for (int j = 0; j < 8; ++j) { const float a = v[j >> 1][(2 * j) & 3] * rstd * gn[2 * j] * silu_f(zz[2 * j]), bq = v[j >> 1][(2 * j + 1) & 3] * rstd * gn[2 * j + 1] * silu_f(zz[2 * j + 1]); ow[j] = pk2(a, bq); }
+        v4u* dst = (v4u*)(WSP(bf16, WS_OG) + (size_t)row * DM + 16 * lane);
+        dst[0] = (v4u){ow[0], ow[1], ow[2], ow[3]}; dst[1] = (v4u){ow[4], ow[5], ow[6], ow[7]};
+    }
+#undef P4_FETCH
 }
 
 typedef __bf16 bf16x2_t __attribute__((ext_vector_type(2)));
@@ -1262,12 +1273,12 @@
 constexpr int PP_VT = 0;
 __device__ __forceinline__ float rms64(float v) { return frsq(wave_sum(v * v) * (1.f / 64.f) + EPS); }
 
-__device__ __forceinline__ void pp_q_row(Frame& F, int row, const float* kvq, const float qg) {
+__device__ __forceinline__ void pp_q_row(Frame& F, int row, const bf16* kvq, const float qg) {
     const int lane = F.lane;
     bf16* qn = WSP(bf16, WS_QN) + (size_t)row * 1024;
 #pragma unroll 4
-    for (int hd = 0; hd < 16; ++hd) { const float v = kvq[NKV + hd * 64 + lane]; qn[hd * 64 + lane] = (bf16)f2bf(v * rms64(v) * qg); }
-    if (lane < 48) WSP(float, WS_GATES)[(size_t)row * 48 + lane] = sigmoid_f(kvq[NKV + 1024 + lane]);
+    for (int hd = 0; hd < 16; ++hd) { const float v = bf2f(kvq[NKV + hd * 64 + lane]); qn[hd * 64 + lane] = (bf16)f2bf(v * rms64(v) * qg); }
+    if (lane < 48) WSP(float, WS_GATES)[(size_t)row * 48 + lane] = sigmoid_f(bf2f(kvq[NKV + 1024 + lane]));
 }
 __device__ __forceinline__ f32x4 rms64x4(f32x4 v) { const float ss = row_sum16((v.x * v.x + v.y * v.y) + (v.z * v.z + v.w * v.w)); return v * (frsq(ss * (1.f / 64.f) + EPS)); }
 __device__ __forceinline__ v2u pk4(f32x4 v) { return (v2u){pk2(v.x, v.y), pk2(v.z, v.w)}; }
@@ -1276,16 +1287,21 @@
     LAS unsigned char* L = F.lds; asm volatile("" : "+v"(L));
     LAS bf16* vt = (LAS bf16*)(L + PP_VT);
     const f32x4 kg1 = *(const f32x4*)(FIN(16) + 64 + d4), kg2 = *(const f32x4*)(FIN(16) + 128 + d4), qg = *(const f32x4*)(FIN(22) + d4) * QSCALE;
+    v2u nv[6], nq[4], ngl;
+#define PP_FETCH(rr_) do { const int row_ = b * PT + t0 + 8 * w + ((rr_) < 8 ? (rr_) : 7); const v2u* kvq_ = (const v2u*)(WSP(bf16, WS_KVQ) + (size_t)row_ * NKVQ) + lane;        \
+        _Pragma("unroll") for (int sidx_ = 0; sidx_ < 6; ++sidx_) nv[sidx_] = kvq_[64 * sidx_]; \
+        _Pragma("unroll") for (int i_ = 0; i_ < 4; ++i_) nq[i_] = kvq_[64 * (6 + i_)]; \
+        ngl = ((const v2u*)(WSP(bf16, WS_KVQ) + (size_t)row_ * NKVQ))[640 + (lane & 15)]; } while (0)
+    PP_FETCH(0);
 #pragma unroll 1
     for (int rr = 0; rr < 8; ++rr) {
         const int tl = 8 * w + rr, t = t0 + tl, row = b * PT + t;
-        const f32x4* kvq = (const f32x4*)(WSP(float, WS_KVQ) + (size_t)row * NKVQ) + lane;
-        f32x4 v[6], q[4], gl = {0.f, 0.f, 0.f, 0.f};
-#pragma unroll
-        for (int sidx = 0; sidx < 6; ++sidx) v[sidx] = kvq[64 * sidx];
-#pragma unroll
-        for (int i = 0; i < 4; ++i) q[i] = kvq[64 * (6 + i)];
-        if (lane < 12) gl = kvq[640];
+        f32x4 v[6], q[4]; const f32x4 gl = {bflo(ngl.x), bfhi(ngl.x), bflo(ngl.y), bfhi(ngl.y)};
+#pragma unroll
+        for (int sidx = 0; sidx < 6; ++sidx) v[sidx] = (f32x4){bflo(nv[sidx].x), bfhi(nv[sidx].x), bflo(nv[sidx].y), bfhi(nv[sidx].y)};
+#pragma unroll
+        for (int i = 0; i < 4; ++i) q[i] = (f32x4){bflo(nq[i].x), bfhi(nq[i].x), bflo(nq[i].y), bfhi(nq[i].y)};
+        PP_FETCH(rr + 1);
         const f32x4 ks = rms64x4(v[2]) * kg1, kw = rms64x4(v[4]) * kg2;
         f32x4* okv = (f32x4*)(F.out + O_KVP + (size_t)row * 1024) + lane;
         okv[0] = v[0]; okv[64] = v[1]; okv[128] = ks; okv[192] = v[3];
@@ -1299,6 +1315,7 @@
         for (int i = 0; i < 4; ++i) *(v2u*)(qn + i * 256) = pk4(rms64x4(q[i]) * qg);
         if (lane < 12) *(f32x4*)(WSP(float, WS_GATES) + (size_t)row * 48 + 4 * lane) = (f32x4){sigmoid_f(gl.x), sigmoid_f(gl.y), sigmoid_f(gl.z), sigmoid_f(gl.w)};
     }
+#undef PP_FETCH
     __syncthreads();
     {
         const int which = F.tid >> 8, gd = F.tid & 255;
@@ -1312,13 +1329,13 @@
 __device__ __forceinline__ void pp_sample_row(Frame& F, int sr) {
     const int lane = F.lane, bs = sr >> 2, i = sr & 3, row = MP + sr;
     const float kg1 = FIN(16)[64 + lane], kg2 = FIN(16)[128 + lane], qg = FIN(22)[lane] * QSCALE;
-    const float* kvq = WSP(float, WS_KVQ) + (size_t)row * NKVQ;
+    const bf16* kvq = WSP(bf16, WS_KVQ) + (size_t)row * NKVQ;
     float* okv = F.out + O_KVS + (size_t)sr * 1024;
     float* owin = F.out + O_WINS + ((size_t)bs * 512 + 508 + i) * 512;
 #pragma unroll
     for (int g = 0; g < 4; ++g) {
-        const float v0 = kvq[0 * 256 + g * 64 + lane], v1 = kvq[1 * 256 + g * 64 + lane], v2 = kvq[2 * 256 + g * 64 + lane];
-        const float v3 = kvq[3 * 256 + g * 64 + lane], v4 = kvq[4 * 256 + g * 64 + lane], v5 = kvq[5 * 256 + g * 64 + lane];
+        const float v0 = bf2f(kvq[0 * 256 + g * 64 + lane]), v1 = bf2f(kvq[1 * 256 + g * 64 + lane]), v2 = bf2f(kvq[2 * 256 + g * 64 + lane]);
+        const float v3 = bf2f(kvq[3 * 256 + g * 64 + lane]), v4 = bf2f(kvq[4 * 256 + g * 64 + lane]), v5 = bf2f(kvq[5 * 256 + g * 64 + lane]);
         const float ks = v2 * rms64(v2) * kg1, kw = v4 * rms64(v4) * kg2;
         okv[0 * 256 + g * 64 + lane] = v0; okv[1 * 256 + g * 64 + lane] = v1; okv[2 * 256 + g * 64 + lane] = ks; okv[3 * 256 + g * 64 + lane] = v3;
         owin[g * 64 + lane] = kw; owin[256 + g * 64 + lane] = v5;
@@ -1331,6 +1348,12 @@
     pp_q_row(F, row, kvq, qg);
 }
 
+struct RowPPrompt { static constexpr bool BF = true; const bf16* base; __device__ __forceinline__ const bf16* operator()(int t) const { return base + (size_t)t * NKVQ; } };
+struct RowPSample { static constexpr bool BF = false; const float* cache; const int* pt; __device__ __forceinline__ const float* operator()(int t) const { return cache + ((size_t)pt[t >> 7] * PAGE + (t & 127)) * 1024; } };
+template <class RowP> __device__ __forceinline__ bf16x8 rowp_frag(const RowP& rowp, int t, int off) {
+    if constexpr (RowP::BF) return ld8(rowp(t) + off);
+    else { const float* rp = rowp(t) + off; return cvt8(*(const f32x4*)rp, *(const f32x4*)(rp + 4)); }
+}
 __device__ __forceinline__ void compress_finish(Frame& F, const f32x4 (&acc)[4], int kv, int blk, bf16* KC, bf16* VCT) {
     const int lane = F.lane, fr = lane & 15, fq = lane >> 4;
     const float* pet = WSP(float, WS_PETERM) + kv * 64;
@@ -1382,11 +1405,9 @@
 #pragma unroll 2
     for (int r = r_lo; r < r_hi; ++r) {
         int t = 16 * blk + r; t = t < PAST ? t : PAST - 1;
-        const float* rp = rowp(t) + 8 * fq;
 #pragma unroll
         for (int hf = 0; hf < 2; ++hf) {
-            const f32x4 x0 = *(const f32x4*)(rp + 32 * hf), x1 = *(const f32x4*)(rp + 32 * hf + 4);
-            const bf16x8 bfrag = cvt8(x0, x1);
+            const bf16x8 bfrag = rowp_frag(rowp, t, 8 * fq + 32 * hf);
             const int ks = 2 * r + hf;
 #pragma unroll
             for (int mt = 0; mt < 4; ++mt) acc[mt] = MFMA16(ld8(W1 + (size_t)mt * 16 * 2048 + 32 * ks), bfrag, acc[mt]);
@@ -1404,11 +1425,9 @@
 #pragma unroll 2
     for (int r = 0; r < 32; ++r) {
         int t = 16 * blk + r; t = t < PAST ? t : PAST - 1;
-        const float* rp = rowp(t) + 8 * fq;
 #pragma unroll
         for (int hf = 0; hf < 2; ++hf) {
-            const f32x4 x0 = *(const f32x4*)(rp + 32 * hf), x1 = *(const f32x4*)(rp + 32 * hf + 4);
-            const bf16x8 bfrag = cvt8(x0, x1);
+            const bf16x8 bfrag = rowp_frag(rowp, t, 8 * fq + 32 * hf);
             const int ks = 2 * r + hf;
 #pragma unroll
             for (int mt = 0; mt < 4; ++mt) acc[mt] = MFMA16(ld8(W1 + (size_t)mt * 16 * 2048 + 32 * ks), bfrag, acc[mt]);
@@ -1416,18 +1435,17 @@
     }
     compress_finish(F, acc, kv, blk, KC, VCT);
 }
-struct RowPPrompt { const float* base; __device__ __forceinline__ const float* operator()(int t) const { return base + (size_t)t * NKVQ; } };
-struct RowPSample { const float* cache; const int* pt; __device__ __forceinline__ const float* operator()(int t) const { return cache + ((size_t)pt[t >> 7] * PAGE + (t & 127)) * 1024; } };
+
 
 __device__ __forceinline__ void compress_prompt(Frame& F, int id) {
     const int kv = id & 1, j = (id >> 1) & 31, bg = id >> 6, b = bg >> 2, g = bg & 3;
-    RowPPrompt rp{WSP(float, WS_KVQ) + (size_t)b * PT * NKVQ + kv * 256 + g * 64};
+    RowPPrompt rp{WSP(bf16, WS_KVQ) + (size_t)b * PT * NKVQ + kv * 256 + g * 64};
     compress_tile(F, rp, kv, j, WSP(bf16, WS_KCMP) + (size_t)bg * 512 * 64, WSP(bf16, WS_VCMPT) + (size_t)bg * 64 * 512);
 }
 constexpr int CP_PART = 81920;
 __device__ __forceinline__ void compress_prompt_split(Frame& F, int id) {
     const int kv = id & 1, j = (id >> 1) & 31, bg = id >> 6, b = bg >> 2, g = bg & 3, q = F.wave & 3, lane = F.lane;
-    RowPPrompt rp{WSP(float, WS_KVQ) + (size_t)b * PT * NKVQ + kv * 256 + g * 64};
+    RowPPrompt rp{WSP(bf16, WS_KVQ) + (size_t)b * PT * NKVQ + kv * 256 + g * 64};
     f32x4 acc[4];
     compress_part(F, rp, kv, j, 8 * q, 8 * q + 8, acc);
     LAS f32x4* part = (LAS f32x4*)(F.lds + CP_PART) + (F.wave >> 2) * 1024;
@@ -1444,11 +1462,12 @@
 __device__ __forceinline__ void compress_sample(Frame& F, int id) {
     const int kv = id & 1, j = (id >> 1) & 31, bg = id >> 6, lane = F.lane, fr = lane & 15, fq = lane >> 4;
     const int blk = 16 * j + fr, nb = blk < 511 ? blk + 1 : 511;
-    const float* f1 = WSP(float, WS_FS) + ((size_t)bg * 512 + blk) * 256 + kv * 128 + 4 * fq;
-    const float* f2 = WSP(float, WS_FS) + ((size_t)bg * 512 + nb) * 256 + kv * 128 + 64 + 4 * fq;
+    const bf16* f1 = WSP(bf16, WS_FS) + ((size_t)bg * 512 + blk) * 256 + kv * 128 + 4 * fq;
+    const bf16* f2 = WSP(bf16, WS_FS) + ((size_t)bg * 512 + nb) * 256 + kv * 128 + 64 + 4 * fq;
     f32x4 acc[4];
 #pragma unroll
-    for (int mt = 0; mt < 4; ++mt) acc[mt] = *(const f32x4*)(f1 + 16 * mt) + *(const f32x4*)(f2 + 16 * mt);
+    for (int mt = 0; mt < 4; ++mt) { const v2u a = *(const v2u*)(f1 + 16 * mt), b = *(const v2u*)(f2 + 16 * mt);
+        acc[mt] = (f32x4){bflo(a.x) + bflo(b.x), bfhi(a.x) + bfhi(b.x), bflo(a.y) + bflo(b.y), bfhi(a.y) + bfhi(b.y)}; }
     compress_finish(F, acc, kv, blk, WSP(bf16, WS_SKCMP) + (size_t)bg * 512 * 64, WSP(bf16, WS_SVCMPT) + (size_t)bg * 64 * 512);
 }
 
@@ -2067,7 +2086,7 @@
                         __syncthreads();
                         for (int task = j; task < 512; task += 192) fs_direct_task(F, task); } }
              else { for (int u = F.bid; u < 64; u += F.G) p3_scan(F, u >> 2, u & 3); })
-    PHASE(5, for (int r = gw; r < MTOK; r += NGW) p4_row(F, r);
+    PHASE(5, p4_rows(F, gw, NGW);
              for (int id = gw; id < 8192; id += NGW) compress_sample(F, id);)
     PHASE(6, gemm_all(F, WSP(bf16, WS_OG), WSP(bf16, WS_WOA_T), 1024, FnResid{WSP(float, WS_XS), FIN(0), FIN(1)});)
     PHASE(7, for (int r = gw; r < MTOK; r += NGW) rms_row_to_bf16(WSP(float, WS_XS) + (size_t)r * DM, WSP(bf16, WS_XNB) + (size_t)r * DM, F.lane);)
@@ -2078,14 +2097,15 @@
         if (__builtin_amdgcn_ballot_w64(ok_) == ~0ull && bar.x < 8u) { pg_slice = (int)bar.x; pg_first = (int)MISC[8 + 2] * 8 + F.wave; pg_stride = F.G; } } } while (0)
     PHASE(10, PEER_GROUPS(); p9u_wave(F, 0, pg_slice, pg_first, pg_stride);)
     PHASE(11, PEER_GROUPS(); p9v_wave(F, 0, pg_slice, pg_first, pg_stride, 0);)
-    PHASE(12, gemm_all(F, WSP(bf16, WS_XNA), WSP(bf16, WS_WKVQ_T), NKVQ, FnKvq{WSP(float, WS_KVQ), WSP(float, WS_SSQ)});)
+    PHASE(12, gemm_all(F, WSP(bf16, WS_XNA), WSP(bf16, WS_WKVQ_T), NKVQ, FnKvq{WSP(bf16, WS_KVQ), WSP(float, WS_SSQ)});)
     PHASE(13, for (int u = F.bid; u < 256; u += F.G) pp_prompt_tile(F, u);
               if (F.G == 256) { compress_prompt_split(F, F.bid * 2 + (F.wave >> 2)); if (F.wave == 7 && F.bid < MS) pp_sample_row(F, F.bid); }
               else { for (int r = gw; r < MS; r += NGW) pp_sample_row(F, r); for (int id = gw; id < 512; id += NGW) compress_prompt(F, id); })
     PHASE(14, if (F.G == 256) {
                   _Pragma("unroll 1") for (int q_ = 0; q_ < 1 + REPX; ++q_) { if (F.bid < 128) nsa_sample_wg(F, F.bid); }
                   __syncthreads();
-                  nsa_wg(F, F.bid & 7, F.bid >> 3); nsa_wg(F, F.bid & 7, 63 - (F.bid >> 3));
+                  { const int i_ = F.bid >> 3;
+                    if (i_ < 16) { nsa_wg(F, F.bid & 7, i_); nsa_wg(F, F.bid & 7, 31 - i_); } else { nsa_wg(F, F.bid & 7, 16 + i_); nsa_wg(F, F.bid & 7, 79 - i_); } }
               } else { for (int id = gw; id < 128 + 4096; id += NGW) { if (id < 128) nsa_unit<true>(F, id); else nsa_unit<false>(F, id - 128); } })
     PHASE(15, gemm_all(F, WSP(bf16, WS_OG), WSP(bf16, WS_WOB_T), 1024, FnResid{WSP(float, WS_XS), WSP(float, WS_XS), WSP(float, WS_XS) + (size_t)MP * DM});)
     PHASE(16, for (int r = gw; r < MTOK; r += NGW) rms_row_to_bf16(WSP(float, WS_XS) + (size_t)r * DM, WSP(bf16, WS_XNB) + (size_t)r * DM, F.lane);)
```

After: 2.530 ms. -3.2%, faster.
